# Kernel tuning notes

Hardware: AMD Instinct MI355X
Metric: run time of the kernel (lower is better)

Reference implementation:

```python
"""One inference step of a 2-layer hybrid decoder trunk with parallel head groups.

Each layer splits the mixing width into four head groups that read the same
RMS-normalised input through ONE combined input projection: S5 diagonal complex
SSM | gated DeltaNet | Mamba-2 SSD | multi-scale retention. Their outputs are
concatenated into ONE output projection, followed by a SwiGLU FFN and a gated
per-layer input embedding. The same weights serve a prompt group and a sample group.

Inputs:
  x_prompt (BATCH, SEQ, D_MODEL), x_sample (DEC_BATCH, DEC_SEQ, D_MODEL)
  p_prompt (DEPTH, BATCH, SEQ, PLE_DIM), p_sample (DEPTH, DEC_BATCH, DEC_SEQ, PLE_DIM)
  state_s5_re, state_s5_im (DEPTH, DEC_BATCH, S5_GROUPS, S5_STATE)
  state_gdn       (DEPTH, DEC_BATCH, GDN_HEADS, GDN_DK, GDN_DV)
  state_gdn_conv  (DEPTH, DEC_BATCH, CONV_W - 1, GDN_CONV_DIM)
  state_ssd       (DEPTH, DEC_BATCH, SSD_HEADS, SSD_STATE, SSD_HEADDIM)
  state_ssd_conv  (DEPTH, DEC_BATCH, CONV_W - 1, SSD_CONV_DIM)
  state_ret       (DEPTH, DEC_BATCH, RET_HEADS, RET_DK, RET_DV)
  per-layer weights stacked on a leading DEPTH axis, then norm_final (D_MODEL,).
Returns the tuple
  (y_prompt (BATCH, SEQ, D_MODEL), y_sample (DEC_BATCH, DEC_SEQ, D_MODEL),
   prompt_s5_re, prompt_s5_im, prompt_gdn, prompt_gdn_conv, prompt_ssd, prompt_ssd_conv, prompt_ret,
   sample_s5_re, sample_s5_im, sample_gdn, sample_gdn_conv, sample_ssd, sample_ssd_conv, sample_ret)
  where prompt_* have leading dims (DEPTH, BATCH, ...) and sample_* (DEPTH, DEC_BATCH, ...),
  each in the layout of the matching state_* input.
"""
import math
import jax
import jax.numpy as jnp
from jax import lax
import numpy as np

D_MODEL = 2048
BATCH = 4
SEQ = 2048
DEPTH = 2
DEC_BATCH = 128
DEC_SEQ = 4
PAST_LEN = 16384

MIX_WIDTH = D_MODEL
GROUP_WIDTH = MIX_WIDTH // 4
CONV_W = 4
EPS = 1e-6
PLE_DIM = 256
FFN_HIDDEN = ((8 * D_MODEL + 3 * 256 - 1) // (3 * 256)) * 256

S5_CH = GROUP_WIDTH
S5_GROUP_CH = 16
S5_GROUPS = S5_CH // S5_GROUP_CH
S5_STATE = 64

GDN_HEADS = 4
GDN_DK = GROUP_WIDTH // GDN_HEADS
GDN_DV = GROUP_WIDTH // GDN_HEADS
GDN_CHUNK = 64
GDN_CONV_DIM = 2 * GDN_HEADS * GDN_DK + GDN_HEADS * GDN_DV

SSD_INNER = GROUP_WIDTH
SSD_HEADDIM = 64
SSD_HEADS = SSD_INNER // SSD_HEADDIM
SSD_NGROUPS = 2
SSD_STATE = 128
SSD_CHUNK = 128
SSD_CONV_DIM = SSD_INNER + 2 * SSD_NGROUPS * SSD_STATE

RET_HEADS = 4
RET_DK = GROUP_WIDTH // RET_HEADS
RET_DV = GROUP_WIDTH // RET_HEADS
RET_CHUNK = 128
ROPE_BASE = 10000.0

IN_SIZES = (
    S5_CH,
    GDN_HEADS * GDN_DK, GDN_HEADS * GDN_DK, GDN_HEADS * GDN_DV, GDN_HEADS * GDN_DV, GDN_HEADS, GDN_HEADS,
    SSD_INNER, SSD_CONV_DIM, SSD_HEADS,
    RET_HEADS * RET_DK, RET_HEADS * RET_DK, RET_HEADS * RET_DV, RET_HEADS * RET_DV,
)
IN_TOTAL = sum(IN_SIZES)


def split_last(t, sizes):
    return jnp.split(t, [int(s) for s in np.cumsum(sizes)[:-1]], axis=-1)


def rms_norm(x, w):
    xf = x.astype(jnp.float32)
    y = xf * lax.rsqrt(jnp.mean(xf * xf, axis=-1, keepdims=True) + EPS)
    return y.astype(x.dtype) * w


def l2_normalize(x):
    xf = x.astype(jnp.float32)
    return xf * lax.rsqrt(jnp.sum(xf * xf, axis=-1, keepdims=True) + EPS)


def causal_conv(x, buf, w):
    L = x.shape[1]
    xp = jnp.concatenate([buf.astype(x.dtype), x], axis=1)
    y = xp[:, 0:L] * w[0]
    for j in range(1, CONV_W):
        y = y + xp[:, j:j + L] * w[j]
    return y, xp[:, L:]


def rotary(x, positions):
    half = x.shape[-1] // 2
    inv_freq = ROPE_BASE ** (-jnp.arange(half, dtype=jnp.float32) / half)
    ang = positions.astype(jnp.float32)[:, None] * inv_freq[None, :]
    cos = jnp.cos(ang)[None, :, None, :]
    sin = jnp.sin(ang)[None, :, None, :]
    xf = x.astype(jnp.float32)
    x1, x2 = xf[..., :half], xf[..., half:]
    return jnp.concatenate([x1 * cos - x2 * sin, x1 * sin + x2 * cos], axis=-1)


def to_chunks(t, chunk):
    L = t.shape[1]
    pad = (-L) % chunk
    t = jnp.pad(t, [(0, 0), (0, pad)] + [(0, 0)] * (t.ndim - 2))
    n = t.shape[1] // chunk
    t = t.reshape((t.shape[0], n, chunk) + t.shape[2:])
    return jnp.moveaxis(t, 2, 3)


def from_chunks(t, L):
    t = jnp.moveaxis(t, 3, 2)
    t = t.reshape((t.shape[0], t.shape[1] * t.shape[2]) + t.shape[3:])
    return t[:, :L]


def intra_decay(G):
    C = G.shape[-1]
    causal = jnp.tril(jnp.ones((C, C), dtype=bool))
    diff = G[..., :, None] - G[..., None, :]
    return jnp.where(causal, jnp.exp(jnp.where(causal, diff, 0.0)), 0.0)


def decay_linear_attention(q, k, v, log_a, s0, chunk):
    """Chunkwise form of S_t = a_t S_{t-1} + k_t v_t^T, o_t = S_t^T q_t (token t included).
    q, k (B, L, H, dk), v (B, L, H, dv), log_a (B, L, H), s0 (B, H, dk, dv)."""
    L = q.shape[1]
    C = min(chunk, L)
    qc, kc, vc = (to_chunks(t.astype(jnp.float32), C) for t in (q, k, v))
    G = jnp.cumsum(to_chunks(log_a.astype(jnp.float32), C), axis=-1)
    G_last = G[..., -1]
    scores = jnp.einsum('bnhid,bnhjd->bnhij', qc, kc) * intra_decay(G)
    intra = jnp.einsum('bnhij,bnhjv->bnhiv', scores, vc)
    chunk_states = jnp.einsum('bnhcd,bnhcv->bnhdv', kc * jnp.exp(G_last[..., None] - G)[..., None], vc)

    def step(S, inp):
        cs, gl = inp
        return S * gl[..., None, None] + cs, S

    s_final, s_prev = lax.scan(step, s0.astype(jnp.float32),
                               (jnp.moveaxis(chunk_states, 1, 0), jnp.moveaxis(jnp.exp(G_last), 1, 0)))
    s_prev = jnp.moveaxis(s_prev, 0, 1)
    inter = jnp.einsum('bnhcd,bnhdv->bnhcv', qc * jnp.exp(G)[..., None], s_prev)
    return from_chunks(intra + inter, L), s_final


def gated_delta_rule(q, k, v, beta, g, s0, chunk):
    """Chunkwise (WY) form of S_t = a_t (I - b_t k_t k_t^T) S_{t-1} + b_t k_t v_t^T, o_t = S_t^T q_t.
    q, k (B, L, H, dk), v (B, L, H, dv), beta, g=log a (B, L, H), s0 (B, H, dk, dv)."""
    L = q.shape[1]
    C = min(chunk, L)
    qc, kc, vc = (to_chunks(t.astype(jnp.float32), C) for t in (q, k, v))
    bc = to_chunks(beta.astype(jnp.float32), C)
    G = jnp.cumsum(to_chunks(g.astype(jnp.float32), C), axis=-1)
    decay = intra_decay(G)
    strict = jnp.tril(jnp.ones((C, C), dtype=bool), -1)
    kk = jnp.einsum('bnhid,bnhjd->bnhij', kc, kc)
    a_mat = jnp.where(strict, bc[..., :, None] * kk * decay, 0.0) + jnp.eye(C, dtype=jnp.float32)
    u = lax.linalg.triangular_solve(a_mat, vc * bc[..., None], left_side=True, lower=True, unit_diagonal=True)
    w = lax.linalg.triangular_solve(a_mat, kc * (bc * jnp.exp(G))[..., None], left_side=True, lower=True,
                                    unit_diagonal=True)
    scores = jnp.einsum('bnhid,bnhjd->bnhij', qc, kc) * decay
    q_dec = qc * jnp.exp(G)[..., None]
    k_dec = kc * jnp.exp(G[..., -1:] - G)[..., None]
    g_last = jnp.exp(G[..., -1])

    def step(S, inp):
        u_c, w_c, s_c, qd_c, kd_c, gl_c = inp
        v_new = u_c - jnp.einsum('bhcd,bhdv->bhcv', w_c, S)
        o = jnp.einsum('bhcd,bhdv->bhcv', qd_c, S) + jnp.einsum('bhij,bhjv->bhiv', s_c, v_new)
        S = S * gl_c[..., None, None] + jnp.einsum('bhcd,bhcv->bhdv', kd_c, v_new)
        return S, o

    xs = tuple(jnp.moveaxis(t, 1, 0) for t in (u, w, scores, q_dec, k_dec, g_last))
    s_final, o = lax.scan(step, s0.astype(jnp.float32), xs)
    return from_chunks(jnp.moveaxis(o, 0, 1), L), s_final


def complex_affine_combine(e1, e2):
    a1r, a1i, b1r, b1i = e1
    a2r, a2i, b2r, b2i = e2
    return (a2r * a1r - a2i * a1i, a2r * a1i + a2i * a1r,
            a2r * b1r - a2i * b1i + b2r, a2r * b1i + a2i * b1r + b2i)


def s5_mixer(u, h_re0, h_im0, lw):
    f32 = jnp.float32
    bsz, L, _ = u.shape
    a_re = lw['s5_a_re'].astype(f32)
    a_im = lw['s5_a_im'].astype(f32)
    step = jnp.exp(lw['s5_log_step'].astype(f32))[:, None]
    mag = jnp.exp(a_re * step)
    lam_re = mag * jnp.cos(a_im * step)
    lam_im = mag * jnp.sin(a_im * step)
    den = a_re * a_re + a_im * a_im
    coef_re = ((lam_re - 1.0) * a_re + lam_im * a_im) / den
    coef_im = (lam_im * a_re - (lam_re - 1.0) * a_im) / den
    b_re = lw['s5_b_re'].astype(f32)
    b_im = lw['s5_b_im'].astype(f32)
    bb_re = coef_re[..., None] * b_re - coef_im[..., None] * b_im
    bb_im = coef_re[..., None] * b_im + coef_im[..., None] * b_re
    ug = u.astype(f32).reshape(bsz, L, S5_GROUPS, S5_GROUP_CH)
    drive_re = jnp.einsum('blgc,gnc->blgn', ug, bb_re)
    drive_im = jnp.einsum('blgc,gnc->blgn', ug, bb_im)
    h0_re = h_re0.astype(f32)
    h0_im = h_im0.astype(f32)
    drive_re = drive_re.at[:, 0].add(lam_re * h0_re - lam_im * h0_im)
    drive_im = drive_im.at[:, 0].add(lam_re * h0_im + lam_im * h0_re)
    lam_re_b = jnp.broadcast_to(lam_re, drive_re.shape)
    lam_im_b = jnp.broadcast_to(lam_im, drive_im.shape)
    _, _, hs_re, hs_im = lax.associative_scan(complex_affine_combine, (lam_re_b, lam_im_b, drive_re, drive_im), axis=1)
    c_re = lw['s5_c_re'].astype(f32)
    c_im = lw['s5_c_im'].astype(f32)
    y = jnp.einsum('blgn,gcn->blgc', hs_re, c_re) - jnp.einsum('blgn,gcn->blgc', hs_im, c_im)
    y = y.reshape(bsz, L, S5_CH) + lw['s5_d'].astype(f32) * u.astype(f32)
    y = jax.nn.gelu(y)
    out = y * jax.nn.sigmoid(y @ lw['s5_w_glu'].astype(f32) + lw['s5_b_glu'].astype(f32))
    return out.astype(u.dtype), hs_re[:, -1], hs_im[:, -1]


def gdn_mixer(q, k, v, z, b_logit, a_logit, buf0, s0, lw):
    dt_out = z.dtype
    bsz, L, _ = q.shape
    qkv, buf = causal_conv(jnp.concatenate([q, k, v], axis=-1), buf0, lw['gdn_conv_w'])
    qkv = jax.nn.silu(qkv)
    qh, kh, vh = split_last(qkv, (GDN_HEADS * GDN_DK, GDN_HEADS * GDN_DK, GDN_HEADS * GDN_DV))
    qh = l2_normalize(qh.reshape(bsz, L, GDN_HEADS, GDN_DK)) * (GDN_DK ** -0.5)
    kh = l2_normalize(kh.reshape(bsz, L, GDN_HEADS, GDN_DK))
    vh = vh.reshape(bsz, L, GDN_HEADS, GDN_DV)
    beta = jax.nn.sigmoid(b_logit.astype(jnp.float32))
    g = -jnp.exp(lw['gdn_a_log'].astype(jnp.float32)) * jax.nn.softplus(
        a_logit.astype(jnp.float32) + lw['gdn_dt_bias'].astype(jnp.float32))
    o, s = gated_delta_rule(qh, kh, vh, beta, g, s0, GDN_CHUNK)
    o = o * lax.rsqrt(jnp.mean(o * o, axis=-1, keepdims=True) + EPS) * lw['gdn_norm_w'].astype(jnp.float32)
    o = o * jax.nn.silu(z.astype(jnp.float32).reshape(bsz, L, GDN_HEADS, GDN_DV))
    return o.reshape(bsz, L, GDN_HEADS * GDN_DV).astype(dt_out), buf, s


def ssd_mixer(z, xbc, dt_raw, buf0, s0, lw):
    f32 = jnp.float32
    bsz, L, _ = z.shape
    xbc, buf = causal_conv(xbc, buf0, lw['ssd_conv_w'])
    xbc = jax.nn.silu(xbc + lw['ssd_conv_b'])
    xs, bm, cm = split_last(xbc, (SSD_INNER, SSD_NGROUPS * SSD_STATE, SSD_NGROUPS * SSD_STATE))
    rep = SSD_HEADS // SSD_NGROUPS
    xs = xs.astype(f32).reshape(bsz, L, SSD_HEADS, SSD_HEADDIM)
    bm = jnp.repeat(bm.astype(f32).reshape(bsz, L, SSD_NGROUPS, SSD_STATE), rep, axis=2)
    cm = jnp.repeat(cm.astype(f32).reshape(bsz, L, SSD_NGROUPS, SSD_STATE), rep, axis=2)
    dt = jax.nn.softplus(dt_raw.astype(f32) + lw['ssd_dt_bias'].astype(f32))
    a = -jnp.exp(lw['ssd_a_log'].astype(f32))
    y, s = decay_linear_attention(cm, bm * dt[..., None], xs, dt * a, s0, SSD_CHUNK)
    y = y + xs * lw['ssd_d'].astype(f32)[:, None]
    y = y.reshape(bsz, L, SSD_INNER) * jax.nn.silu(z.astype(f32))
    y = y.reshape(bsz, L, SSD_NGROUPS, SSD_INNER // SSD_NGROUPS)
    y = y * lax.rsqrt(jnp.mean(y * y, axis=-1, keepdims=True) + EPS)
    y = y.reshape(bsz, L, SSD_INNER) * lw['ssd_norm_w'].astype(f32)
    return y.astype(z.dtype), buf, s


def retention_mixer(q, k, v, gate, s0, positions, lw):
    f32 = jnp.float32
    bsz, L, _ = q.shape
    qh = rotary(q.reshape(bsz, L, RET_HEADS, RET_DK), positions)
    kh = rotary(k.reshape(bsz, L, RET_HEADS, RET_DK), positions) * (RET_DK ** -0.5)
    vh = v.reshape(bsz, L, RET_HEADS, RET_DV)
    log_gamma = jnp.log(1.0 - 2.0 ** (-5.0 - jnp.arange(RET_HEADS, dtype=f32)))
    log_a = jnp.broadcast_to(log_gamma, (bsz, L, RET_HEADS))
    o, s = decay_linear_attention(qh, kh, vh, log_a, s0, RET_CHUNK)
    mu = jnp.mean(o, axis=-1, keepdims=True)
    var = jnp.mean((o - mu) ** 2, axis=-1, keepdims=True)
    o = ((o - mu) * lax.rsqrt(var + EPS)).reshape(bsz, L, RET_HEADS * RET_DV)
    o = o * lw['ret_ln_w'].astype(f32) + lw['ret_ln_b'].astype(f32)
    out = jax.nn.silu(gate.astype(f32)) * o
    return out.astype(q.dtype), s


def trunk_layer(h, p_emb, st, lw, positions):
    s5_re0, s5_im0, gdn_s0, gdn_buf0, ssd_s0, ssd_buf0, ret_s0 = st
    xn = rms_norm(h, lw['norm_mix'])
    (s5_u, g_q, g_k, g_v, g_z, g_b, g_a, c_z, c_xbc, c_dt, r_q, r_k, r_v, r_g) = split_last(
        xn @ lw['w_in'], IN_SIZES)
    out_a, s5_re, s5_im = s5_mixer(s5_u, s5_re0, s5_im0, lw)
    out_b, gdn_buf, gdn_s = gdn_mixer(g_q, g_k, g_v, g_z, g_b, g_a, gdn_buf0, gdn_s0, lw)
    out_c, ssd_buf, ssd_s = ssd_mixer(c_z, c_xbc, c_dt, ssd_buf0, ssd_s0, lw)
    out_d, ret_s = retention_mixer(r_q, r_k, r_v, r_g, ret_s0, positions, lw)
    mixed = jnp.concatenate([out_a, out_b, out_c, out_d], axis=-1)
    h = h + mixed @ lw['w_out']
    hn = rms_norm(h, lw['norm_ffn'])
    gate, up = split_last(hn @ lw['w_ffn_in'], (FFN_HIDDEN, FFN_HIDDEN))
    h = h + (jax.nn.silu(gate) * up) @ lw['w_ffn_out']
    ple_gate = jax.nn.sigmoid(rms_norm(h, lw['norm_ple']) @ lw['w_ple_gate'])
    h = h + ple_gate * (p_emb @ lw['w_ple_proj'])
    return h, (s5_re, s5_im, gdn_s, gdn_buf, ssd_s, ssd_buf, ret_s)


def run_trunk(x, p, states, layers, norm_final, positions):
    h = x
    per_layer = []
    for i in range(DEPTH):
        h, new_st = trunk_layer(h, p[i], [s[i] for s in states], layers[i], positions)
        per_layer.append(new_st)
    y = rms_norm(h, norm_final)
    stacked = [jnp.stack([st[j] for st in per_layer]) for j in range(len(states))]
    return y, stacked


def setup_inputs(seed: int = 0) -> dict:
    key = jax.random.key(seed)
    ks = iter(jax.random.split(key, 96))
    f32 = jnp.float32

    def nrm(shape, scale):
        return jax.random.normal(next(ks), shape, f32) * scale

    def unif(shape, lo, hi):
        return jax.random.uniform(next(ks), shape, f32, lo, hi)

    def gain(shape):
        return 1.0 + nrm(shape, 0.02)

    def dt_bias(shape):
        dt = jnp.exp(unif(shape, math.log(1e-3), math.log(1e-1)))
        return dt + jnp.log(-jnp.expm1(-dt))

    n_idx = jnp.arange(S5_STATE, dtype=f32)
    return {
        'x_prompt': nrm((BATCH, SEQ, D_MODEL), 1.0),
        'x_sample': nrm((DEC_BATCH, DEC_SEQ, D_MODEL), 1.0),
        'p_prompt': nrm((DEPTH, BATCH, SEQ, PLE_DIM), 1.0),
        'p_sample': nrm((DEPTH, DEC_BATCH, DEC_SEQ, PLE_DIM), 1.0),
        'state_s5_re': nrm((DEPTH, DEC_BATCH, S5_GROUPS, S5_STATE), 0.3),
        'state_s5_im': nrm((DEPTH, DEC_BATCH, S5_GROUPS, S5_STATE), 0.3),
        'state_gdn': nrm((DEPTH, DEC_BATCH, GDN_HEADS, GDN_DK, GDN_DV), 0.1),
        'state_gdn_conv': nrm((DEPTH, DEC_BATCH, CONV_W - 1, GDN_CONV_DIM), 1.0),
        'state_ssd': nrm((DEPTH, DEC_BATCH, SSD_HEADS, SSD_STATE, SSD_HEADDIM), 0.1),
        'state_ssd_conv': nrm((DEPTH, DEC_BATCH, CONV_W - 1, SSD_CONV_DIM), 1.0),
        'state_ret': nrm((DEPTH, DEC_BATCH, RET_HEADS, RET_DK, RET_DV), 0.3),
        'norm_mix': gain((DEPTH, D_MODEL)),
        'w_in': nrm((DEPTH, D_MODEL, IN_TOTAL), D_MODEL ** -0.5),
        's5_a_re': -0.5 + nrm((DEPTH, S5_GROUPS, S5_STATE), 0.01),
        's5_a_im': math.pi * n_idx + nrm((DEPTH, S5_GROUPS, S5_STATE), 0.01),
        's5_b_re': nrm((DEPTH, S5_GROUPS, S5_STATE, S5_GROUP_CH), (2 * S5_GROUP_CH) ** -0.5),
        's5_b_im': nrm((DEPTH, S5_GROUPS, S5_STATE, S5_GROUP_CH), (2 * S5_GROUP_CH) ** -0.5),
        's5_c_re': nrm((DEPTH, S5_GROUPS, S5_GROUP_CH, S5_STATE), S5_STATE ** -0.5),
        's5_c_im': nrm((DEPTH, S5_GROUPS, S5_GROUP_CH, S5_STATE), S5_STATE ** -0.5),
        's5_d': nrm((DEPTH, S5_CH), 0.5),
        's5_log_step': unif((DEPTH, S5_GROUPS), math.log(1e-3), math.log(1e-1)),
        's5_w_glu': nrm((DEPTH, S5_CH, S5_CH), S5_CH ** -0.5),
        's5_b_glu': nrm((DEPTH, S5_CH), 0.02),
        'gdn_conv_w': nrm((DEPTH, CONV_W, GDN_CONV_DIM), CONV_W ** -0.5),
        'gdn_a_log': jnp.log(unif((DEPTH, GDN_HEADS), 1.0, 16.0)),
        'gdn_dt_bias': dt_bias((DEPTH, GDN_HEADS)),
        'gdn_norm_w': gain((DEPTH, GDN_DV)),
        'ssd_conv_w': nrm((DEPTH, CONV_W, SSD_CONV_DIM), CONV_W ** -0.5),
        'ssd_conv_b': nrm((DEPTH, SSD_CONV_DIM), 0.02),
        'ssd_dt_bias': dt_bias((DEPTH, SSD_HEADS)),
        'ssd_a_log': jnp.log(unif((DEPTH, SSD_HEADS), 1.0, 16.0)),
        'ssd_d': gain((DEPTH, SSD_HEADS)),
        'ssd_norm_w': gain((DEPTH, SSD_INNER)),
        'ret_ln_w': gain((DEPTH, RET_HEADS * RET_DV)),
        'ret_ln_b': nrm((DEPTH, RET_HEADS * RET_DV), 0.02),
        'w_out': nrm((DEPTH, MIX_WIDTH, D_MODEL), MIX_WIDTH ** -0.5),
        'norm_ffn': gain((DEPTH, D_MODEL)),
        'w_ffn_in': nrm((DEPTH, D_MODEL, 2 * FFN_HIDDEN), D_MODEL ** -0.5),
        'w_ffn_out': nrm((DEPTH, FFN_HIDDEN, D_MODEL), FFN_HIDDEN ** -0.5),
        'norm_ple': gain((DEPTH, D_MODEL)),
        'w_ple_gate': nrm((DEPTH, D_MODEL, D_MODEL), D_MODEL ** -0.5),
        'w_ple_proj': nrm((DEPTH, PLE_DIM, D_MODEL), PLE_DIM ** -0.5),
        'norm_final': gain((D_MODEL,)),
    }


def reference(x_prompt, x_sample, p_prompt, p_sample, state_s5_re, state_s5_im, state_gdn, state_gdn_conv,
              state_ssd, state_ssd_conv, state_ret, norm_mix, w_in, s5_a_re, s5_a_im, s5_b_re, s5_b_im,
              s5_c_re, s5_c_im, s5_d, s5_log_step, s5_w_glu, s5_b_glu, gdn_conv_w, gdn_a_log, gdn_dt_bias,
              gdn_norm_w, ssd_conv_w, ssd_conv_b, ssd_dt_bias, ssd_a_log, ssd_d, ssd_norm_w, ret_ln_w, ret_ln_b,
              w_out, norm_ffn, w_ffn_in, w_ffn_out, norm_ple, w_ple_gate, w_ple_proj, norm_final):
    layers = [dict(
        norm_mix=norm_mix[i], w_in=w_in[i],
        s5_a_re=s5_a_re[i], s5_a_im=s5_a_im[i], s5_b_re=s5_b_re[i], s5_b_im=s5_b_im[i],
        s5_c_re=s5_c_re[i], s5_c_im=s5_c_im[i], s5_d=s5_d[i], s5_log_step=s5_log_step[i],
        s5_w_glu=s5_w_glu[i], s5_b_glu=s5_b_glu[i],
        gdn_conv_w=gdn_conv_w[i], gdn_a_log=gdn_a_log[i], gdn_dt_bias=gdn_dt_bias[i], gdn_norm_w=gdn_norm_w[i],
        ssd_conv_w=ssd_conv_w[i], ssd_conv_b=ssd_conv_b[i], ssd_dt_bias=ssd_dt_bias[i], ssd_a_log=ssd_a_log[i],
        ssd_d=ssd_d[i], ssd_norm_w=ssd_norm_w[i],
        ret_ln_w=ret_ln_w[i], ret_ln_b=ret_ln_b[i],
        w_out=w_out[i], norm_ffn=norm_ffn[i], w_ffn_in=w_ffn_in[i], w_ffn_out=w_ffn_out[i],
        norm_ple=norm_ple[i], w_ple_gate=w_ple_gate[i], w_ple_proj=w_ple_proj[i],
    ) for i in range(DEPTH)]

    bp = x_prompt.shape[0]

    def zeros(shape):
        return jnp.zeros((DEPTH, bp) + shape, jnp.float32)

    prompt_init = [zeros((S5_GROUPS, S5_STATE)), zeros((S5_GROUPS, S5_STATE)),
                   zeros((GDN_HEADS, GDN_DK, GDN_DV)), zeros((CONV_W - 1, GDN_CONV_DIM)),
                   zeros((SSD_HEADS, SSD_STATE, SSD_HEADDIM)), zeros((CONV_W - 1, SSD_CONV_DIM)),
                   zeros((RET_HEADS, RET_DK, RET_DV))]
    pos_prompt = jnp.arange(x_prompt.shape[1], dtype=jnp.int32)
    y_prompt, prompt_states = run_trunk(x_prompt, p_prompt, prompt_init, layers, norm_final, pos_prompt)
    (prompt_s5_re, prompt_s5_im, prompt_gdn, prompt_gdn_conv, prompt_ssd, prompt_ssd_conv,
     prompt_ret) = prompt_states

    sample_init = [state_s5_re, state_s5_im, state_gdn, state_gdn_conv, state_ssd, state_ssd_conv, state_ret]
    pos_sample = PAST_LEN + jnp.arange(x_sample.shape[1], dtype=jnp.int32)
    y_sample, sample_states = run_trunk(x_sample, p_sample, sample_init, layers, norm_final, pos_sample)
    (sample_s5_re, sample_s5_im, sample_gdn, sample_gdn_conv, sample_ssd, sample_ssd_conv,
     sample_ret) = sample_states

    return (y_prompt, y_sample,
            prompt_s5_re, prompt_s5_im, prompt_gdn, prompt_gdn_conv, prompt_ssd, prompt_ssd_conv, prompt_ret,
            sample_s5_re, sample_s5_im, sample_gdn, sample_gdn_conv, sample_ssd, sample_ssd_conv, sample_ret)
```

## Files before the change

kernel.hip:

```cpp
#include <hip/hip_runtime.h>
#include <cstdio>
#include <cstdint>
namespace pg8 {
#define PG8_LAS __attribute__((address_space(3)))
typedef unsigned short bf16_t;
typedef short bf16x8 __attribute__((ext_vector_type(8)));
typedef float f32x4 __attribute__((ext_vector_type(4)));
typedef unsigned u32x4 __attribute__((ext_vector_type(4)));
constexpr int BM = 256, BK = 64, HALF = 128, HTB = HALF * BK * 2  , STAGE_BYTES = 8 * HTB, NXCD = 8, WGM = 8;

__host__ __device__ __forceinline__ int lds_byte(int r, int c) { const int st = (r >> 4) * 2 + (c >> 5), rr = r & 15, cc = c & 31, ob = rr * 64 + cc * 2; return st * 1024 + (ob ^ (((ob >> 9) & 1) << 5)); }
__host__ __device__ __forceinline__ void stage_rc(int b, int& R, int& C) { const int st = b / 1024, sb = b % 1024, swz = sb ^ (((sb >> 9) & 1) << 5); R = (st >> 1) * 16 + swz / 64; C = (st & 1) * 32 + (swz % 64) / 2; }
__host__ __device__ __forceinline__ int perm32(int rho) { const int n = rho >> 4, i = rho & 15; return 8 * (i >> 2) + 4 * n + (i & 3); }

struct Unit { int pm, pn, ks; };
struct Gemm { const bf16_t* A; const bf16_t* Bt; int M, N, K, ldk; };

__device__ __forceinline__ void dep_wait(const unsigned* flag, unsigned target) {
    unsigned sp = 0;
    while (__hip_atomic_load(flag, __ATOMIC_RELAXED, __HIP_MEMORY_SCOPE_AGENT) < target) { __builtin_amdgcn_s_sleep(2); if (++sp > (1u << 21)) break; }
    __builtin_amdgcn_fence(__ATOMIC_ACQUIRE, "agent");
}
struct StaticOrder {
    int nM, nN, nwg, G, c; const unsigned* dflag = nullptr; unsigned dtarget = 0; int dpm = 1 << 30;
    __host__ __device__ void init(int M, int N, int G_, int c_) { nM = M / BM; nN = N / BM; nwg = nM * nN; G = G_; c = c_; }
    __host__ __device__ bool next(int i, Unit& u) const {
        const long L = (long)i * G + c; if (L >= nwg) return false;
        int wgid = (int)L; { const int q = nwg / NXCD, r = nwg % NXCD, xcd = wgid % NXCD, off = wgid / NXCD; wgid = (xcd < r ? xcd * (q + 1) : r * (q + 1) + (xcd - r) * q) + off; }
        const int nig = WGM * nN, gid = wgid / nig, fm = gid * WGM, gsz = (nM - fm) < WGM ? (nM - fm) : WGM;
        u.pm = fm + ((wgid % nig) % gsz); u.pn = (wgid % nig) / gsz; u.ks = 0; return true;
    }
    __device__ __forceinline__ void a_ready(const Unit& u) const { if (u.pm >= dpm) dep_wait(dflag, dtarget); }
    __device__ __forceinline__ void done(const Unit&) const {}
};
struct SliceOrder {
    int pm0, nP, nN, NS, G, c; const unsigned* dflag = nullptr; unsigned dtarget = 0; int dpm = 1 << 30;
    __host__ __device__ void init(int pm0_, int nP_, int N, int NS_, int G_, int c_) { pm0 = pm0_; nP = nP_; nN = N / BM; NS = NS_; G = G_; c = c_; }
    __host__ __device__ bool next(int i, Unit& u) const {
        const long L = (long)i * G + c; if (L >= (long)nP * nN * NS) return false;
        const int per = nN * NS, l2 = (int)L; u.pm = pm0 + l2 / per; u.pn = (l2 % per) / NS; u.ks = l2 % NS; return true;
    }
    __device__ __forceinline__ void a_ready(const Unit& u) const { if (u.pm >= dpm) dep_wait(dflag, dtarget); }
    __device__ __forceinline__ void done(const Unit&) const {}
};

typedef float f32x2v __attribute__((ext_vector_type(2)));
typedef __bf16 bf16x2v __attribute__((ext_vector_type(2)));
typedef unsigned u32x2 __attribute__((ext_vector_type(2)));
typedef unsigned long long ull_t;
__device__ __forceinline__ unsigned cvt_pk_bf16(float lo, float hi) { f32x2v v = {lo, hi}; bf16x2v b = __builtin_convertvector(v, bf16x2v); return __builtin_bit_cast(unsigned, b); }
__device__ __forceinline__ float bf_lo(unsigned w) { return __uint_as_float(w << 16); }
__device__ __forceinline__ float bf_hi(unsigned w) { return __uint_as_float(w & 0xffff0000u); }
constexpr float SSQ_SCALE = 1048576.0f;
__device__ __forceinline__ float rs_from_ssq(const ull_t* ssq, int row) { return rsqrtf((float)ssq[row] * (1.0f / (SSQ_SCALE * 2048.0f)) + 1e-6f); }
__device__ __forceinline__ float sigm(float x) { return __builtin_amdgcn_rcpf(1.0f + __builtin_amdgcn_exp2f(-1.4426950408889634f * x)); }
__device__ __forceinline__ float xor32_sum(float v) { const unsigned u = __builtin_bit_cast(unsigned, v); const auto r = __builtin_amdgcn_permlane32_swap(u, u, false, false); return __builtin_bit_cast(float, (unsigned)r[0]) + __builtin_bit_cast(float, (unsigned)r[1]); }
__device__ __forceinline__ float xor16_sum(float v) { const unsigned u = __builtin_bit_cast(unsigned, v); const auto r = __builtin_amdgcn_permlane16_swap(u, u, false, false); return __builtin_bit_cast(float, (unsigned)r[0]) + __builtin_bit_cast(float, (unsigned)r[1]); }

struct EpiProj {
    static constexpr bool PERM = true, AFTER_DRAIN = false;
    bf16_t* P; float* PS; const ull_t* ssq;
    __device__ __forceinline__ void operator()(const f32x4 (&acc)[2][2][4][2], const Unit& u, int wr, int wc, int fr, int fq) const {
        const int row0 = u.pm * BM + wr * 64 + fr;
#pragma unroll
        for (int ai = 0; ai < 2; ++ai)
#pragma unroll
            for (int m = 0; m < 4; ++m) {
                const int row = row0 + ai * HALF + m * 16; const float rs = rs_from_ssq(ssq, row);
                if (u.pn < 24) {
                    bf16_t* rowp = P + (size_t)row * 6144 + u.pn * BM + wc * 32 + 8 * fq;
#pragma unroll
                    for (int bj = 0; bj < 2; ++bj) { const f32x4 v0 = acc[ai][bj][m][0] * rs, v1 = acc[ai][bj][m][1] * rs;
                        u32x4 w; w.x = cvt_pk_bf16(v0[0], v0[1]); w.y = cvt_pk_bf16(v0[2], v0[3]); w.z = cvt_pk_bf16(v1[0], v1[1]); w.w = cvt_pk_bf16(v1[2], v1[3]);
                        *(u32x4*)(rowp + bj * HALF) = w; }
                } else if (wc == 0 && fq < 2) {
                    float* pp = PS + (size_t)row * 16 + 8 * fq;
                    *(f32x4*)pp = acc[ai][0][m][0] * rs; *(f32x4*)(pp + 4) = acc[ai][0][m][1] * rs;
                }
            }
    }
};
struct EpiSwiGLU {
    static constexpr bool PERM = true, AFTER_DRAIN = false;
    bf16_t* ACT; const ull_t* ssq;
    __device__ __forceinline__ void operator()(const f32x4 (&acc)[2][2][4][2], const Unit& u, int wr, int wc, int fr, int fq) const {
        const int row0 = u.pm * BM + wr * 64 + fr;
#pragma unroll
        for (int ai = 0; ai < 2; ++ai)
#pragma unroll
            for (int m = 0; m < 4; ++m) {
                const int row = row0 + ai * HALF + m * 16; const float rs = rs_from_ssq(ssq, row);
                bf16_t* rowp = ACT + (size_t)row * 5632 + u.pn * 128 + wc * 32 + 8 * fq;
                float a[8];
#pragma unroll
                for (int n = 0; n < 2; ++n)
#pragma unroll
                    for (int j = 0; j < 4; ++j) { const float g = acc[ai][0][m][n][j] * rs, up = acc[ai][1][m][n][j] * rs; a[4 * n + j] = g * sigm(g) * up; }
                u32x4 w; w.x = cvt_pk_bf16(a[0], a[1]); w.y = cvt_pk_bf16(a[2], a[3]); w.z = cvt_pk_bf16(a[4], a[5]); w.w = cvt_pk_bf16(a[6], a[7]);
                *(u32x4*)rowp = w;
            }
    }
};
struct EpiGlu {
    static constexpr bool PERM = true, AFTER_DRAIN = false;
    const bf16_t* Y; bf16_t* MIX; const float* bglu;
    __device__ __forceinline__ void operator()(const f32x4 (&acc)[2][2][4][2], const Unit& u, int wr, int wc, int fr, int fq) const {
        const int row0 = u.pm * BM + wr * 64 + fr;
#pragma unroll
        for (int ai = 0; ai < 2; ++ai)
#pragma unroll
            for (int m = 0; m < 4; ++m) {
                const int row = row0 + ai * HALF + m * 16;
#pragma unroll
                for (int bj = 0; bj < 2; ++bj) { const int c0 = u.pn * BM + bj * HALF + wc * 32 + 8 * fq;
                    const u32x4 yw = *(const u32x4*)(Y + (size_t)row * 512 + c0); const f32x4 b0 = *(const f32x4*)(bglu + c0), b1 = *(const f32x4*)(bglu + c0 + 4);
                    const f32x4 v0 = acc[ai][bj][m][0] + b0, v1 = acc[ai][bj][m][1] + b1;
                    u32x4 w; w.x = cvt_pk_bf16(bf_lo(yw.x) * sigm(v0[0]), bf_hi(yw.x) * sigm(v0[1])); w.y = cvt_pk_bf16(bf_lo(yw.y) * sigm(v0[2]), bf_hi(yw.y) * sigm(v0[3]));
                    w.z = cvt_pk_bf16(bf_lo(yw.z) * sigm(v1[0]), bf_hi(yw.z) * sigm(v1[1])); w.w = cvt_pk_bf16(bf_lo(yw.w) * sigm(v1[2]), bf_hi(yw.w) * sigm(v1[3]));
                    *(u32x4*)(MIX + (size_t)row * 2048 + c0) = w; }
            }
    }
};
struct EpiPlain {
    static constexpr bool PERM = true, AFTER_DRAIN = false;
    bf16_t* O; int ldc;
    __device__ __forceinline__ void operator()(const f32x4 (&acc)[2][2][4][2], const Unit& u, int wr, int wc, int fr, int fq) const {
        const int row0 = u.pm * BM + wr * 64 + fr;
#pragma unroll
        for (int ai = 0; ai < 2; ++ai)
#pragma unroll
            for (int m = 0; m < 4; ++m) {
                bf16_t* rowp = O + (size_t)(row0 + ai * HALF + m * 16) * ldc + u.pn * BM + wc * 32 + 8 * fq;
#pragma unroll
                for (int bj = 0; bj < 2; ++bj) { const f32x4 v0 = acc[ai][bj][m][0], v1 = acc[ai][bj][m][1];
                    u32x4 w; w.x = cvt_pk_bf16(v0[0], v0[1]); w.y = cvt_pk_bf16(v0[2], v0[3]); w.z = cvt_pk_bf16(v1[0], v1[1]); w.w = cvt_pk_bf16(v1[2], v1[3]);
                    *(u32x4*)(rowp + bj * HALF) = w; }
            }
    }
};
typedef _Float16 f16x2 __attribute__((ext_vector_type(2)));
__device__ __forceinline__ unsigned cvt_pk_f16(float a, float b) { f16x2 h; h[0] = (_Float16)a; h[1] = (_Float16)b; return __builtin_bit_cast(unsigned, h); }
struct EpiPartial {
    static constexpr bool PERM = true, AFTER_DRAIN = false;
    unsigned short* SL;
    __device__ __forceinline__ void operator()(const f32x4 (&acc)[2][2][4][2], const Unit& u, int wr, int wc, int fr, int fq) const {
        const int col0 = u.pn * BM + wc * 32 + 8 * fq;
#pragma unroll
        for (int ai = 0; ai < 2; ++ai)
#pragma unroll
            for (int m = 0; m < 4; ++m) {
                const int row = (u.pm - 32) * BM + ai * HALF + wr * 64 + m * 16 + fr; unsigned short* rp = SL + ((size_t)u.ks * 512 + row) * 2048 + col0;
#pragma unroll
                for (int bj = 0; bj < 2; ++bj) { const f32x4 v0 = acc[ai][bj][m][0], v1 = acc[ai][bj][m][1];
                    u32x4 w; w.x = cvt_pk_f16(v0[0], v0[1]); w.y = cvt_pk_f16(v0[2], v0[3]); w.z = cvt_pk_f16(v1[0], v1[1]); w.w = cvt_pk_f16(v1[2], v1[3]);
                    *(u32x4*)(rp + bj * HALF) = w; }
            }
    }
};
struct EpiNull {
    static constexpr bool PERM = false, AFTER_DRAIN = false;
    __device__ __forceinline__ void operator()(const f32x4 (&acc)[2][2][4][2], const Unit&, int, int, int, int) const {
#pragma unroll
        for (int ai = 0; ai < 2; ++ai)
#pragma unroll
            for (int bj = 0; bj < 2; ++bj)
#pragma unroll
                for (int m = 0; m < 4; ++m)
#pragma unroll
                    for (int n = 0; n < 2; ++n) asm volatile("" :: "v"(acc[ai][bj][m][n]));
    }
};
__device__ __forceinline__ float wave_sum_dpp(float v) {
    v += __builtin_bit_cast(float, __builtin_amdgcn_update_dpp(0, __builtin_bit_cast(int, v), 0xB1, 0xF, 0xF, true));
    v += __builtin_bit_cast(float, __builtin_amdgcn_update_dpp(0, __builtin_bit_cast(int, v), 0x4E, 0xF, 0xF, true));
    v += __builtin_bit_cast(float, __builtin_amdgcn_update_dpp(0, __builtin_bit_cast(int, v), 0x141, 0xF, 0xF, true));
    v += __builtin_bit_cast(float, __builtin_amdgcn_update_dpp(0, __builtin_bit_cast(int, v), 0x140, 0xF, 0xF, true));
    const int iv = __builtin_bit_cast(int, v);
    return (__builtin_bit_cast(float, __builtin_amdgcn_readlane(iv, 0)) + __builtin_bit_cast(float, __builtin_amdgcn_readlane(iv, 16))) + (__builtin_bit_cast(float, __builtin_amdgcn_readlane(iv, 32)) + __builtin_bit_cast(float, __builtin_amdgcn_readlane(iv, 48)));
}
__device__ __forceinline__ void stage_half(const f32x4 (&acc)[2][2][4][2], int ai, PG8_LAS unsigned char* lds, int wr, int wc, int fr, int fq) {
#pragma unroll
    for (int m = 0; m < 4; ++m)
#pragma unroll
        for (int bj = 0; bj < 2; ++bj)
#pragma unroll
            for (int n = 0; n < 2; ++n) { const int rl = wr * 64 + m * 16 + fr, ck = bj * 32 + wc * 8 + n * 4 + fq; *(PG8_LAS f32x4*)(lds + rl * 1024 + ((ck ^ fr) << 4)) = acc[ai][bj][m][n]; }
}
struct EpiResidF {
    static constexpr bool PERM = false, AFTER_DRAIN = true;
    const bf16_t* baseb; bf16_t* XO; ull_t* ssq;
    __device__ __forceinline__ void operator()(const f32x4 (&)[2][2][4][2], const Unit&, int, int, int, int) const {}
    __device__ __forceinline__ void fused(f32x4 (&acc)[2][2][4][2], const Unit& u, int wr, int wc, int fr, int fq, PG8_LAS unsigned char* lds, int wid, int lane) const {
        const int col = u.pn * BM + 4 * lane;
        u32x2 bw[2][8];
#define RF_LOAD(q) do { _Pragma("unroll") for (int i = 0; i < 8; ++i) { const int rl = wid * 16 + ((q) & 1) * 8 + i; bw[(q) & 1][i] = *(const u32x2*)(baseb + (size_t)(u.pm * BM + ((q) >> 1) * HALF + rl) * 2048 + col); } } while (0)
        RF_LOAD(0);
#pragma unroll
        for (int q = 0; q < 4; ++q) {
            const int ai = q >> 1, hb = q & 1;
            if (hb == 0) { stage_half(acc, ai, lds, wr, wc, fr, fq); asm volatile("s_waitcnt lgkmcnt(0)" ::: "memory"); __builtin_amdgcn_s_barrier(); asm volatile("" ::: "memory"); }
            if (q < 3) RF_LOAD(q + 1);
            f32x4 av[8];
#pragma unroll
// ... 280 lines not shown

__device__ __forceinline__ unsigned xb_ld(unsigned* p)              { return __hip_atomic_load(p, __ATOMIC_RELAXED, __HIP_MEMORY_SCOPE_AGENT); }
__device__ __forceinline__ unsigned xb_add(unsigned* p, unsigned v) { return __hip_atomic_fetch_add(p, v, __ATOMIC_RELAXED, __HIP_MEMORY_SCOPE_AGENT); }
__device__ __forceinline__ unsigned xb_xcc_id() { return (unsigned)__builtin_amdgcn_s_getreg((3 << 11) | 20) & 0xFu; }
#define XB_SPIN(cond, bar) do { unsigned _sp = 0; while (cond) { __builtin_amdgcn_s_sleep(1); \
    if ((++_sp & 255u) == 0u) { if (xb_ld(&(bar)[XB_TMO])) break; if (_sp > XB_SPIN_CAP) { atomicAdd(&(bar)[XB_TMO], 1u); break; } } } } while (0)

struct XcdBarrier {
    unsigned* bar; unsigned x;
    volatile LAS unsigned* st;
};

__device__ __forceinline__ XcdBarrier xcd_barrier_post(unsigned* bar, volatile LAS unsigned* st) {
    XcdBarrier b; b.bar = bar; b.x = xb_xcc_id(); b.st = st;
    if (threadIdx.x == 0) (void)xb_add(&bar[XB_XCNT(b.x)], 1u);
    return b;
}
__device__ __forceinline__ void xcd_barrier_complete(unsigned* bar, unsigned x, unsigned& nloc, unsigned& nx) {
    const unsigned G = gridDim.x * gridDim.y * gridDim.z;
    unsigned sum, cnt, mine, sp = 0u;
    for (;;) {
        sum = 0u; cnt = 0u; mine = 0u;
#pragma unroll
        for (unsigned j = 0; j < 16; ++j) { const unsigned c = xb_ld(&bar[XB_XCNT(j)]); sum += c; cnt += (c > 0u) ? 1u : 0u; mine = (j == x) ? c : mine; }
        if (sum == G) break;
        __builtin_amdgcn_s_sleep(1);
        if ((++sp & 255u) == 0u) { if (xb_ld(&bar[XB_TMO])) break; if (sp > XB_SPIN_CAP) { atomicAdd(&bar[XB_TMO], 1u); break; } }
    }
    nloc = mine > 0u ? mine : 1u; nx = cnt > 0u ? cnt : 1u;
}

__device__ __forceinline__ void xcd_barrier(const XcdBarrier& b) {
    asm volatile("s_waitcnt vmcnt(0)" ::: "memory");
    __syncthreads();
    if (threadIdx.x == 0) {
        unsigned* bar = b.bar;
        __builtin_amdgcn_s_waitcnt(0);
        unsigned nloc = b.st[0], nx = b.st[1];
        if (nloc == 0u) { xcd_barrier_complete(bar, b.x, nloc, nx); b.st[0] = nloc; b.st[1] = nx; }
        const unsigned old = xb_add(&bar[XB_XSUB(b.x)], 1u);
        const unsigned gen = old / nloc;
        if (old + 1u == (gen + 1u) * nloc) {
            __builtin_amdgcn_fence(__ATOMIC_RELEASE, "agent");
            asm volatile("s_waitcnt vmcnt(0)" ::: "memory");
            const unsigned og = xb_add(&bar[XB_TOP], 1u);
            const unsigned tg = og / nx;
            if (og + 1u == (tg + 1u) * nx) xb_add(&bar[XB_TOPGEN], 1u);
            else XB_SPIN(xb_ld(&bar[XB_TOPGEN]) == tg, bar);
            __builtin_amdgcn_fence(__ATOMIC_ACQUIRE, "agent");
            xb_add(&bar[XB_XGEN(b.x)], 1u);
            asm volatile("s_waitcnt vmcnt(0)" ::: "memory");
        } else {
            XB_SPIN(xb_ld(&bar[XB_XGEN(b.x)]) == gen, bar);
            __builtin_amdgcn_fence(__ATOMIC_ACQUIRE, "agent");
            asm volatile("s_waitcnt vmcnt(0)" ::: "memory");
        }
    }
    __syncthreads();
}
#ifndef DUP_PHASE
#define DUP_PHASE -1
#endif
#ifndef EN_PREP
#define EN_PREP 31
#endif

struct Args { const float* in[N_IN]; float* out; unsigned char* ws; int ph_lo, ph_hi; };
#define CAS __attribute__((address_space(4)))
struct Ctx {
    LAS unsigned char* lds; unsigned char* ws; float* out; const CAS Args* a;
    int tid, lane, wave, vcu, G;
};
DI LAS unsigned char* lds_base() { extern __shared__ __attribute__((aligned(16))) unsigned char lds_dyn_[]; return (LAS unsigned char*)lds_dyn_; }
#define WSP(T, off) ((T*)(C.ws + (off)))
#define INP(i) (C.a->in[i])

template <int MAP> DI int col_map(int n) {
    if (MAP == 0) return n;
    if (MAP == 1) {
        if (n < 2560) return n; if (n < 4096) return n + 8; if (n < 6144) return n + 16; if (n < 6152) return 2560 + (n - 6144); if (n < 6160) return 4104 + (n - 6152); return -1;
    }
    { const int pn = n >> 8, x = n & 255; return (x >> 7) * FF + pn * 128 + (x & 127); }
}
template <int MAP, bool KS = false> DI void p0_transpose_item(const float* W, int K, int Nsrc, int Ndst, bf16* WT, LAS float* scr, int item, int lane, const float* ks = nullptr) {
    const int nblk = Ndst / 32, kb = item / nblk, nb = item % nblk, k0 = 64 * kb, n0 = 32 * nb;
    const int sc = col_map<MAP>(n0 + (lane & 31));
    float v[32];
    const float* src = W + (size_t)(k0 + (lane >> 5)) * Nsrc + (sc >= 0 ? sc : 0);
#pragma unroll
    for (int i = 0; i < 32; ++i) v[i] = __builtin_nontemporal_load(src + (size_t)(2 * i) * Nsrc);
#pragma unroll
    for (int i = 0; i < 32; ++i) scr[(2 * i + (lane >> 5)) * 33 + (lane & 31)] = sc >= 0 ? v[i] : 0.f;
    LDS_WAIT(); asm volatile("" ::: "memory");
    const int c = lane & 7;
    f32x4 k0v = {1.f, 1.f, 1.f, 1.f}, k1v = k0v; if constexpr (KS) { k0v = *(const f32x4*)(ks + k0 + 8 * c); k1v = *(const f32x4*)(ks + k0 + 8 * c + 4); }
#pragma unroll
    for (int j = 0; j < 4; ++j) { const int n = (lane >> 3) + 8 * j; const LAS float* s = scr + (8 * c) * 33 + n;
        v4u o; o.x = pk2(s[0 * 33] * k0v[0], s[1 * 33] * k0v[1]); o.y = pk2(s[2 * 33] * k0v[2], s[3 * 33] * k0v[3]); o.z = pk2(s[4 * 33] * k1v[0], s[5 * 33] * k1v[1]); o.w = pk2(s[6 * 33] * k1v[2], s[7 * 33] * k1v[3]);
        *(GAS v4u*)(WT + (size_t)(n0 + n) * K + k0 + 8 * c) = o; }
    LDS_WAIT(); asm volatile("" ::: "memory");
}
DI void p0_prologue(const Ctx& C0) {
    Ctx C = C0; C.tid = (int)threadIdx.x; C.lane = C.tid & 63; C.lds = lds_base(); asm volatile("" : "+v"(C.tid), "+v"(C.lane), "+v"(C.lds), "+s"(C.a), "+s"(C.ws), "+s"(C.out));
    LAS float* scr = (LAS float*)(C.lds + C.wave * 16384);
    const int gw = C.vcu * NWAVES + C.wave, NGW = C.G * NWAVES, lane = C.lane;
    constexpr int NI_IN = (DM / 64) * (NINP / 32), NI_OUT = (DM / 64) * (DM / 32), NI_FI = (DM / 64) * (2 * FF / 32), NI_FO = (FF / 64) * (DM / 32), NI_PG = NI_OUT, NI_PP = (PLE / 64) * (DM / 32), NI_GLU = (512 / 64) * (512 / 32);
    constexpr int PER_LAYER = NI_IN + NI_OUT + NI_FI + NI_FO + NI_PG + NI_PP + NI_GLU;
    for (int it = gw; it < 2 * PER_LAYER; it += NGW) {
        const int l = it / PER_LAYER; int r = it % PER_LAYER; unsigned char* wl = C.ws + WS_W + (size_t)l * WL_BYTES;
        if (r < NI_IN) { p0_transpose_item<1, true>(INP(I_WIN) + (size_t)l * DM * NIN_SRC, DM, NIN_SRC, NINP, (bf16*)(wl + WO_IN), scr, r, lane, INP(I_NMIX) + (size_t)l * DM); continue; } r -= NI_IN;
        if (r < NI_OUT) { p0_transpose_item<0>(INP(I_WOUT) + (size_t)l * DM * DM, DM, DM, DM, (bf16*)(wl + WO_OUT), scr, r, lane); continue; } r -= NI_OUT;
        if (r < NI_FI) { p0_transpose_item<2, true>(INP(I_WFI) + (size_t)l * DM * 2 * FF, DM, 2 * FF, 2 * FF, (bf16*)(wl + WO_FI), scr, r, lane, INP(I_NFFN) + (size_t)l * DM); continue; } r -= NI_FI;
        if (r < NI_FO) { p0_transpose_item<0>(INP(I_WFO) + (size_t)l * FF * DM, FF, DM, DM, (bf16*)(wl + WO_FO), scr, r, lane); continue; } r -= NI_FO;
        if (r < NI_PG) { p0_transpose_item<0, true>(INP(I_WPG) + (size_t)l * DM * DM, DM, DM, DM, (bf16*)(wl + WO_PG), scr, r, lane, INP(I_NPLE) + (size_t)l * DM); continue; } r -= NI_PG;
        if (r < NI_PP) { p0_transpose_item<0>(INP(I_WPP) + (size_t)l * PLE * DM, PLE, DM, DM, (bf16*)(wl + WO_PP), scr, r, lane); continue; } r -= NI_PP;
        p0_transpose_item<0>(INP(I_S5WG) + (size_t)l * 512 * 512, 512, 512, 512, (bf16*)(wl + WO_GLU), scr, r, lane);
    }
    { bf16* XB = WSP(bf16, WS_XB); ull* ssq = WSP(ull, SSQ_OFF);
      for (int m = gw; m < M; m += NGW) {
        const float* xrow = m < MP ? INP(I_XP) + (size_t)m * DM : INP(I_XS) + (size_t)(m - MP) * DM;
        float s = 0.f;
#pragma unroll
        for (int j = 0; j < 8; ++j) { const f32x4 v = *(const f32x4*)(xrow + 256 * j + 4 * lane);
            s += (v[0] * v[0] + v[1] * v[1]) + (v[2] * v[2] + v[3] * v[3]);
            v2u o; o.x = pk2(v[0], v[1]); o.y = pk2(v[2], v[3]); *(v2u*)(XB + (size_t)m * DM + 256 * j + 4 * lane) = o; }
        s = wave_sum(s);
        if (lane == 0) ssq[m] = (ull)(s * pg8::SSQ_SCALE + 0.5f);
      } }
    { bf16* PE = WSP(bf16, WS_PEMB);
      for (int m = gw; m < 2 * M; m += NGW) { const int l = m / M, r = m % M;
        const float* prow = r < MP ? INP(I_PP) + ((size_t)l * MP + r) * PLE : INP(I_PS) + ((size_t)l * MS + (r - MP)) * PLE;
        const f32x4 v = *(const f32x4*)(prow + 4 * lane); v2u o; o.x = pk2(v[0], v[1]); o.y = pk2(v[2], v[3]); *(v2u*)(PE + (size_t)m * PLE + 4 * lane) = o; } }
    for (int e = gw * 64 + lane; e < 2 * 32 * 64; e += NGW * 64) {
        const int l = e >> 11, gn = e & 2047, g = gn >> 6;
        const double are = INP(I_S5ARE)[(size_t)l * 2048 + gn], aim = INP(I_S5AIM)[(size_t)l * 2048 + gn], step = exp((double)INP(I_S5LS)[l * 32 + g]);
        const double mag = exp(are * step), ang = aim * step, lre = mag * cos(ang), lim = mag * sin(ang), den = are * are + aim * aim;
        const double cre = ((lre - 1.0) * are + lim * aim) / den, cim = (lim * are - (lre - 1.0) * aim) / den;
        float* T = WSP(float, WS_S5T + (size_t)l * S5T_LAYER);
        T[gn * 2] = (float)lre; T[gn * 2 + 1] = (float)lim;
        float* BB = T + 32 * 64 * 2 + (size_t)gn * 32; const float* bre = INP(I_S5BRE) + ((size_t)l * 2048 + gn) * 16; const float* bim = INP(I_S5BIM) + ((size_t)l * 2048 + gn) * 16;
#pragma unroll
        for (int c = 0; c < 16; ++c) { BB[c] = (float)(cre * bre[c] - cim * bim[c]); BB[16 + c] = (float)(cre * bim[c] + cim * bre[c]); }
    }
    for (int e = gw * 64 + lane; e < 2052 * 64; e += NGW * 64) {
        const int p = e >> 6, i = e & 63; const double pos = p < 2048 ? (double)p : (double)(16384 + p - 2048);
        const double inv = exp(-(double)i * (9.210340371976184 / 64.0)), ang = pos * inv;
        double rev = ang * 0.15915494309189535; rev -= floor(rev); const float a = (float)(rev * 6.283185307179586);
        float* R = WSP(float, WS_ROT) + (size_t)e * 2; R[0] = cosf(a); R[1] = sinf(a);
    }
}

template <int W, bool CONV> DI void load_tile(const Ctx& C, LAS float* T, int ldt, int row0, bool has_prev, int col0, const float* cw, const float* cb, int ch0, int CW) {
    const bf16* P = WSP(bf16, WS_P);
    constexpr int NG = 512 / W, TPG = 64 / NG;
    const int ch = C.tid % W, t0 = (C.tid / W) * TPG;
    const bf16* src = P + (size_t)row0 * LDP + col0 + ch;
    bf16 raw[TPG + 3];
    const bool prev = CONV && (t0 > 0 || has_prev);
#pragma unroll
    for (int t = 0; t < TPG + 3; ++t) raw[t] = (t >= 3 || prev) ? src[(long)(t0 + t - 3) * LDP] : (bf16)0;
    if (CONV) {
        const float w0 = cw[ch0 + ch], w1 = cw[CW + ch0 + ch], w2 = cw[2 * CW + ch0 + ch], w3 = cw[3 * CW + ch0 + ch], bb = cb ? cb[ch0 + ch] : 0.f;
#pragma unroll
        for (int t = 0; t < TPG; ++t) { const float y = w0 * bf2f(raw[t]) + w1 * bf2f(raw[t + 1]) + w2 * bf2f(raw[t + 2]) + w3 * bf2f(raw[t + 3]) + bb; T[(t0 + t) * ldt + ch] = siluf(y); }
    } else {
#pragma unroll
        for (int t = 0; t < TPG; ++t) T[(t0 + t) * ldt + ch] = bf2f(raw[t + 3]);
    }
}
template <int W> DI void write_T(const Ctx& C, bf16* dst  , const LAS float* T, int ldt, const LAS float* rowscale) {
    for (int e = C.tid; e < W * 8; e += 512) { const int d = e % W, c0 = (e / W) * 8;
        float v[8];
#pragma unroll
        for (int i = 0; i < 8; ++i) v[i] = T[(c0 + i) * ldt + d] * (rowscale ? rowscale[c0 + i] : 1.f);
        v4u o; o.x = pk2(v[0], v[1]); o.y = pk2(v[2], v[3]); o.z = pk2(v[4], v[5]); o.w = pk2(v[6], v[7]);
        *(v4u*)(dst + d * 64 + c0) = o; }
}
template <int W> DI void write_R(const Ctx& C, bf16* dst  , const LAS float* T, int ldt) {
    for (int e = C.tid; e < 64 * W / 8; e += 512) { const int t = e / (W / 8), d0 = (e % (W / 8)) * 8; const LAS float* sp = T + t * ldt + d0;
        v4u o; o.x = pk2(sp[0], sp[1]); o.y = pk2(sp[2], sp[3]); o.z = pk2(sp[4], sp[5]); o.w = pk2(sp[6], sp[7]);
        *(v4u*)(dst + t * W + d0) = o; }
}
DI void conv_state_out(const Ctx& C, float* out  , int CW, int b, int col0, int chbase, int nch) {
    const bf16* P = WSP(bf16, WS_P);
    for (int e = C.tid; e < 3 * nch; e += 512) { const int j = e / nch, ch = e % nch; out[j * CW + chbase + ch] = bf2f(P[(size_t)(b * SEQ + SEQ - 3 + j) * LDP + col0 + ch]); }
}

DI void gdn_prep_item(const Ctx& C0, int l, int item) {
    Ctx C = C0; C.tid = (int)threadIdx.x; C.lane = C.tid & 63; C.lds = lds_base(); asm volatile("" : "+v"(C.tid), "+v"(C.lane), "+v"(C.lds), "+s"(C.a), "+s"(C.ws), "+s"(C.out));
    const int c = item & 31, bh = item >> 5, hh = bh & 3, b = bh >> 2, row0 = b * SEQ + 64 * c, tid = C.tid, lane = C.lane;
    LAS float* TQ = (LAS float*)(C.lds); LAS float* TK = (LAS float*)(C.lds + 33024); LAS float* TV = (LAS float*)(C.lds + 66048);
    LAS bf16* QB = (LAS bf16*)(C.lds + 99072); LAS bf16* KB = (LAS bf16*)(C.lds + 116480);
    LAS float* SBETA = (LAS float*)(C.lds + 133888); LAS float* SG = (LAS float*)(C.lds + 134144); LAS float* AT = TQ;
    const float* cw = INP(I_GCW) + (size_t)l * 4 * 1536;
    load_tile<128, true>(C, TQ, 129, row0, c > 0, C_GQ + hh * 128, cw, nullptr, hh * 128, 1536);
    load_tile<128, true>(C, TK, 129, row0, c > 0, C_GK + hh * 128, cw, nullptr, 512 + hh * 128, 1536);
    load_tile<128, true>(C, TV, 129, row0, c > 0, C_GV + hh * 128, cw, nullptr, 1024 + hh * 128, 1536);
    if (C.wave == 0) {
        const float* ps = WSP(float, WS_PS) + (size_t)(row0 + lane) * 16;
        const float beta = sigm(ps[hh]); const float g = -__expf(INP(I_GALOG)[l * 4 + hh]) * softplusf(ps[4 + hh] + INP(I_GDTB)[l * 4 + hh]);
        float Gc = g;
#pragma unroll
        for (int o = 1; o < 64; o <<= 1) { const float v = __shfl_up(Gc, o); if (lane >= o) Gc += v; }
        SBETA[lane] = beta; SG[lane] = Gc;
    }
    __syncthreads();
    for (int rr = 0; rr < 16; ++rr) {
        const int row = C.wave * 16 + rr;
        if (row < 64) { LAS float* T = TQ + row * 129; const float x0 = T[lane], x1 = T[lane + 64]; const float sc = rsqrtf(wave_sum(x0 * x0 + x1 * x1) + EPS) * 0.08838834764831845f;
            QB[row * 136 + lane] = (bf16)f2bf(x0 * sc); QB[row * 136 + lane + 64] = (bf16)f2bf(x1 * sc); }
        else { LAS float* T = TK + (row - 64) * 129; float x0 = T[lane], x1 = T[lane + 64]; const float sc = rsqrtf(wave_sum(x0 * x0 + x1 * x1) + EPS); x0 *= sc; x1 *= sc;
            T[lane] = x0; T[lane + 64] = x1; KB[(row - 64) * 136 + lane] = (bf16)f2bf(x0); KB[(row - 64) * 136 + lane + 64] = (bf16)f2bf(x1); }
    }
    __syncthreads();
    {
        const int w = C.wave, isq = w >> 2, ti = (w >> 1) & 1, tj = w & 1, r = lane & 31, h = lane >> 5;
        if (tj <= ti) {
            f32x16 acc = zero16();
            const LAS bf16* X = isq ? QB : KB;
#pragma unroll
            for (int s = 0; s < 8; ++s) { const bf16x8 a = *(const LAS bf16x8*)(X + (32 * ti + r) * 136 + 16 * s + 8 * h); const bf16x8 bb = *(const LAS bf16x8*)(KB + (32 * tj + r) * 136 + 16 * s + 8 * h); acc = MFMA32(a, bb, acc); }
            const int j = 32 * tj + r; const float Gj = SG[j];
            bf16* SC = WSP(bf16, WS_GSC) + (size_t)item * 4096;
#pragma unroll
            for (int reg = 0; reg < 16; ++reg) { const int i = 32 * ti + crow(reg, h); const float dec = __expf(SG[i] - Gj);
                if (!isq) AT[j * 68 + i] = (i > j) ? SBETA[i] * acc[reg] * dec : 0.f;
                else SC[i * 64 + j] = (bf16)f2bf((i >= j) ? acc[reg] * dec : 0.f); }
        }
    }
    __syncthreads();
    if (tid < 256) {
        const int col = tid & 127; const bool isW = tid >= 128;
        float x[64];
#pragma unroll
        for (int i = 0; i < 64; ++i) x[i] = isW ? TK[i * 129 + col] * SBETA[i] * __expf(SG[i]) : TV[i * 129 + col] * SBETA[i];
        f32x4 acol[2][16];
#pragma unroll
        for (int q = 0; q < 16; ++q) acol[0][q] = *(const LAS f32x4*)(AT + 4 * q);
#pragma unroll
        for (int j = 0; j < 63; ++j) {
            if (j + 1 < 63) {
#pragma unroll
                for (int q = (j + 2) / 4; q < 16; ++q) acol[(j + 1) & 1][q] = *(const LAS f32x4*)(AT + (j + 1) * 68 + 4 * q);
            }
#pragma unroll
            for (int q = (j + 1) / 4; q < 16; ++q) { const f32x4 a = acol[j & 1][q];
#pragma unroll
                for (int e = 0; e < 4; ++e) if (4 * q + e > j) x[4 * q + e] -= a[e] * x[j]; }
        }
        if (isW) { bf16* Wp = WSP(bf16, WS_GW) + (size_t)item * 8192;
#pragma unroll
            for (int i = 0; i < 64; ++i) Wp[i * 128 + col] = (bf16)f2bf(x[i]); }
        else { float* Up = WSP(float, WS_GU) + (size_t)item * 8192;
#pragma unroll
            for (int i = 0; i < 64; ++i) Up[i * 128 + col] = x[i]; }
    } else {
        const int t2 = tid - 256;
        { bf16* Qp = WSP(bf16, WS_GQ) + (size_t)item * 8192; const int row = t2 >> 2, seg = t2 & 3;
#pragma unroll
          for (int q = 0; q < 4; ++q) *(v4u*)(Qp + row * 128 + seg * 32 + 8 * q) = *(const LAS v4u*)(QB + row * 136 + seg * 32 + 8 * q); }
        { bf16* KT = WSP(bf16, WS_GKT) + (size_t)item * 8192; const int cc = t2 & 63, d0 = (t2 >> 6) * 32; const float sc = __expf(SG[63] - SG[cc]);
          for (int d = d0; d < d0 + 32; ++d) KT[d * 64 + cc] = (bf16)f2bf(TK[cc * 129 + d] * sc); }
        if (t2 < 64) WSP(float, WS_GG)[(size_t)item * 64 + t2] = SG[t2];
    }
    if (c == NCH - 1) { float* o = C.out + O_PGDNC + (size_t)(l * 4 + b) * 3 * 1536;
        conv_state_out(C, o, 1536, b, C_GQ + hh * 128, hh * 128, 128); conv_state_out(C, o, 1536, b, C_GK + hh * 128, 512 + hh * 128, 128); conv_state_out(C, o, 1536, b, C_GV + hh * 128, 1024 + hh * 128, 128); }
    __syncthreads();
}

DI void ret_prep_item(const Ctx& C0, int l, int item) {
    Ctx C = C0; C.tid = (int)threadIdx.x; C.lane = C.tid & 63; C.lds = lds_base(); asm volatile("" : "+v"(C.tid), "+v"(C.lane), "+v"(C.lds), "+s"(C.a), "+s"(C.ws), "+s"(C.out));
    const int c = item & 31, bh = item >> 5, hh = bh & 3, b = bh >> 2, row0 = b * SEQ + 64 * c, tid = C.tid;
    LAS float* TQ = (LAS float*)(C.lds); LAS float* TK = (LAS float*)(C.lds + 33024); LAS float* TV = (LAS float*)(C.lds + 66048); LAS float* SDEC = (LAS float*)(C.lds + 99072);
    load_tile<128, false>(C, TQ, 129, row0, false, C_RQ + hh * 128, nullptr, nullptr, 0, 0);
    load_tile<128, false>(C, TK, 129, row0, false, C_RK + hh * 128, nullptr, nullptr, 0, 0);
    load_tile<128, false>(C, TV, 129, row0, false, C_RV + hh * 128, nullptr, nullptr, 0, 0);
    const float lg = hh == 0 ? -3.1748698315e-02f : hh == 1 ? -1.5748356968e-02f : hh == 2 ? -7.8431774610e-03f : -3.9138993211e-03f;
    if (tid < 64) { SDEC[tid] = __expf((float)(63 - tid) * lg); WSP(float, WS_RG)[(size_t)item * 64 + tid] = (float)(tid + 1) * lg; WSP(float, WS_RDT)[(size_t)item * 64 + tid] = 1.f; }
    __syncthreads();
    { const float* ROT = WSP(float, WS_ROT);
      f32x2 csv[8];
#pragma unroll
      for (int k = 0; k < 8; ++k) { const int p = tid + 512 * k, t = p >> 6, i = p & 63; csv[k] = *(const f32x2*)(ROT + ((size_t)(64 * c + t) * 64 + i) * 2); }
#pragma unroll
      for (int k = 0; k < 8; ++k) { const int p = tid + 512 * k, t = p >> 6, i = p & 63; const f32x2 cs = csv[k];
        const float q1 = TQ[t * 129 + i], q2 = TQ[t * 129 + i + 64], k1 = TK[t * 129 + i], k2 = TK[t * 129 + i + 64];
        TQ[t * 129 + i] = q1 * cs.x - q2 * cs.y; TQ[t * 129 + i + 64] = q1 * cs.y + q2 * cs.x;
        TK[t * 129 + i] = (k1 * cs.x - k2 * cs.y) * 0.08838834764831845f; TK[t * 129 + i + 64] = (k1 * cs.y + k2 * cs.x) * 0.08838834764831845f; } }
    __syncthreads();
    write_R<128>(C, WSP(bf16, WS_RQ) + (size_t)item * 8192, TQ, 129);
    write_R<128>(C, WSP(bf16, WS_RK) + (size_t)item * 8192, TK, 129);
    write_T<128>(C, WSP(bf16, WS_RKT) + (size_t)item * 8192, TK, 129, nullptr);
    write_T<128>(C, WSP(bf16, WS_RVT) + (size_t)item * 8192, TV, 129, nullptr);
    write_T<128>(C, WSP(bf16, WS_RVD) + (size_t)item * 8192, TV, 129, SDEC);
    __syncthreads();
}

DI void ssdg_prep_item(const Ctx& C0, int l, int item) {
    Ctx C = C0; C.tid = (int)threadIdx.x; C.lane = C.tid & 63; C.lds = lds_base(); asm volatile("" : "+v"(C.tid), "+v"(C.lane), "+v"(C.lds), "+s"(C.a), "+s"(C.ws), "+s"(C.out));
    const int c = item & 31, bg = item >> 5, grp = bg & 1, b = bg >> 1, row0 = b * SEQ + 64 * c;
    LAS float* TB = (LAS float*)(C.lds); LAS float* TC = (LAS float*)(C.lds + 33024);
    const float* cw = INP(I_SCW) + (size_t)l * 4 * 1024; const float* cb = INP(I_SCB) + (size_t)l * 1024;
    load_tile<128, true>(C, TB, 129, row0, c > 0, C_XBC + 512 + grp * 128, cw, cb, 512 + grp * 128, 1024);
    load_tile<128, true>(C, TC, 129, row0, c > 0, C_XBC + 768 + grp * 128, cw, cb, 768 + grp * 128, 1024);
    __syncthreads();
    write_R<128>(C, WSP(bf16, WS_SQ) + (size_t)item * 8192, TC, 129);
    write_R<128>(C, WSP(bf16, WS_SK) + (size_t)item * 8192, TB, 129);
    write_T<128>(C, WSP(bf16, WS_SKT) + (size_t)item * 8192, TB, 129, nullptr);
    if (c == NCH - 1) { float* o = C.out + O_PSSDC + (size_t)(l * 4 + b) * 3 * 1024;
        conv_state_out(C, o, 1024, b, C_XBC + 512 + grp * 128, 512 + grp * 128, 128); conv_state_out(C, o, 1024, b, C_XBC + 768 + grp * 128, 768 + grp * 128, 128); }
    __syncthreads();
}

DI void ssdh_prep_item(const Ctx& C0, int l, int item) {
    Ctx C = C0; C.tid = (int)threadIdx.x; C.lane = C.tid & 63; C.lds = lds_base(); asm volatile("" : "+v"(C.tid), "+v"(C.lane), "+v"(C.lds), "+s"(C.a), "+s"(C.ws), "+s"(C.out));
    const int c = item & 31, bh = item >> 5, hh = bh & 7, b = bh >> 3, row0 = b * SEQ + 64 * c, tid = C.tid, lane = C.lane;
    LAS float* TX = (LAS float*)(C.lds); LAS float* SSC = (LAS float*)(C.lds + 16640);
    const float* cw = INP(I_SCW) + (size_t)l * 4 * 1024; const float* cb = INP(I_SCB) + (size_t)l * 1024;
    load_tile<64, true>(C, TX, 65, row0, c > 0, C_XBC + hh * 64, cw, cb, hh * 64, 1024);
    if (C.wave == 0) {
        const float dt = softplusf(WSP(float, WS_PS)[(size_t)(row0 + lane) * 16 + 8 + hh] + INP(I_SDTB)[l * 8 + hh]); const float g = -__expf(INP(I_SALOG)[l * 8 + hh]) * dt;
        float Gc = g;
#pragma unroll
        for (int o = 1; o < 64; o <<= 1) { const float v = __shfl_up(Gc, o); if (lane >= o) Gc += v; }
        const float Glast = __builtin_bit_cast(float, __builtin_amdgcn_readlane(__builtin_bit_cast(int, Gc), 63));
        SSC[lane] = dt * __expf(Glast - Gc); WSP(float, WS_SG)[(size_t)item * 64 + lane] = Gc; WSP(float, WS_SDT)[(size_t)item * 64 + lane] = dt;
    }
    __syncthreads();
    write_T<64>(C, WSP(bf16, WS_SVT) + (size_t)item * 4096, TX, 65, nullptr);
    write_T<64>(C, WSP(bf16, WS_SVD) + (size_t)item * 4096, TX, 65, SSC);
    { bf16* XS = WSP(bf16, WS_XS); for (int e = tid; e < 64 * 64; e += 512) { const int t = e >> 6, p = e & 63; XS[(size_t)(row0 + t) * 512 + hh * 64 + p] = (bf16)f2bf(TX[t * 65 + p]); } }
    if (c == NCH - 1) conv_state_out(C, C.out + O_PSSDC + (size_t)(l * 4 + b) * 3 * 1024, 1024, b, C_XBC + hh * 64, hh * 64, 64);
    __syncthreads();
}

DI void s5_load_consts(const Ctx& C, int l, int g, float& lre, float& lim, float (&bb)[32]) {
    const float* T = WSP(float, WS_S5T + (size_t)l * S5T_LAYER); const int gn = g * 64 + C.lane;
    lre = T[gn * 2]; lim = T[gn * 2 + 1];
    const f32x4* B4 = (const f32x4*)(T + 32 * 64 * 2 + (size_t)gn * 32);
#pragma unroll
    for (int q = 0; q < 8; ++q) { const f32x4 v = B4[q]; bb[4 * q] = v[0]; bb[4 * q + 1] = v[1]; bb[4 * q + 2] = v[2]; bb[4 * q + 3] = v[3]; }
}
DI void s5_stage_load(const bf16* P0, int nrows, int lane, v4u& u0, v4u& u1) {
    if (lane < nrows) { u0 = *(const v4u*)(P0 + (size_t)lane * LDP); u1 = *(const v4u*)(P0 + (size_t)lane * LDP + 8); }
}
DI void s5_stage_store(LAS float* US, int nrows, int lane, const v4u& u0, const v4u& u1) {
    if (lane < nrows) {
        f32x4 a, b, c, d;
        a[0] = pg8::bf_lo(u0.x); a[1] = pg8::bf_hi(u0.x); a[2] = pg8::bf_lo(u0.y); a[3] = pg8::bf_hi(u0.y); b[0] = pg8::bf_lo(u0.z); b[1] = pg8::bf_hi(u0.z); b[2] = pg8::bf_lo(u0.w); b[3] = pg8::bf_hi(u0.w);
        c[0] = pg8::bf_lo(u1.x); c[1] = pg8::bf_hi(u1.x); c[2] = pg8::bf_lo(u1.y); c[3] = pg8::bf_hi(u1.y); d[0] = pg8::bf_lo(u1.z); d[1] = pg8::bf_hi(u1.z); d[2] = pg8::bf_lo(u1.w); d[3] = pg8::bf_hi(u1.w);
        LAS f32x4* dst = (LAS f32x4*)(US + lane * 16); dst[0] = a; dst[1] = b; dst[2] = c; dst[3] = d;
    }
}
DI void s5_stage_u(LAS float* US, const bf16* P0, int nrows, int lane) { v4u u0 = {0u, 0u, 0u, 0u}, u1 = {0u, 0u, 0u, 0u}; s5_stage_load(P0, nrows, lane, u0, u1); s5_stage_store(US, nrows, lane, u0, u1); }
DI void s5_step(const LAS float* urow  , const float (&bb)[32], float lre, float lim, float& hre, float& him) {
    const LAS f32x4* u4 = (const LAS f32x4*)urow; const f32x4 a = u4[0], b = u4[1], c = u4[2], d = u4[3];
    const float uf[16] = {a[0], a[1], a[2], a[3], b[0], b[1], b[2], b[3], c[0], c[1], c[2], c[3], d[0], d[1], d[2], d[3]};
    float dr[4] = {0.f, 0.f, 0.f, 0.f}, di[4] = {0.f, 0.f, 0.f, 0.f};
#pragma unroll
    for (int k = 0; k < 16; ++k) { dr[k & 3] += bb[k] * uf[k]; di[k & 3] += bb[16 + k] * uf[k]; }
    const float dre = (dr[0] + dr[1]) + (dr[2] + dr[3]), dim = (di[0] + di[1]) + (di[2] + di[3]);
    const float nre = lre * hre - lim * him + dre, nim = lre * him + lim * hre + dim; hre = nre; him = nim;
}
DI void s5_prep_item(const Ctx& C0, int l, int item) {
    Ctx C = C0; C.tid = (int)threadIdx.x; C.lane = C.tid & 63; C.lds = lds_base(); asm volatile("" : "+v"(C.tid), "+v"(C.lane), "+v"(C.lds), "+s"(C.a), "+s"(C.ws), "+s"(C.out));
    const int g = item & 31, c = (item >> 5) & 31, b = item >> 10;
    LAS float* US = (LAS float*)(C.lds + C.wave * WAVE_LDS);
    float lre, lim, bb[32]; s5_load_consts(C, l, g, lre, lim, bb);
    s5_stage_u(US, WSP(bf16, WS_P) + (size_t)(b * SEQ + 64 * c) * LDP + C_S5U + g * 16, 64, C.lane);
    LDS_WAIT(); asm volatile("" ::: "memory");
    float hre = 0.f, him = 0.f;
#pragma unroll 8
    for (int t = 0; t < 64; ++t) s5_step(US + t * 16, bb, lre, lim, hre, him);
    f32x2 o; o.x = hre; o.y = him; *(f32x2*)(WSP(float, WS_LEND) + ((size_t)item * 64 + C.lane) * 2) = o;
    LDS_WAIT(); asm volatile("" ::: "memory");
}

DI void prep_phase(const Ctx& C, int l) {
    int oz = 0; asm volatile("" : "+s"(oz));
    for (int it = C.vcu + oz; it < 2304; it += C.G) {
        int n1 = (DUP_PHASE == 11) ? 2 : 1, n2 = (DUP_PHASE == 12) ? 2 : 1, n3 = (DUP_PHASE == 13) ? 2 : 1; asm volatile("" : "+s"(n1), "+s"(n2), "+s"(n3));
        if (it < 512) { for (int q = 0; q < n1; ++q) gdn_prep_item(C, l, it); }
        else if (it < 1024) { for (int q = 0; q < n2; ++q) ret_prep_item(C, l, it - 512); }
        else if (it < 1280) { for (int q = 0; q < n3; ++q) ssdg_prep_item(C, l, it - 1024); }
        else { for (int q = 0; q < n3; ++q) ssdh_prep_item(C, l, it - 1280); }
    }
    const int gw = C.vcu * NWAVES + C.wave + oz, NGW = C.G * NWAVES;
    { int n4 = (DUP_PHASE == 14) ? 2 : 1; asm volatile("" : "+s"(n4));
      for (int it = gw; it < 4 * 32 * 32; it += NGW) for (int q = 0; q < n4; ++q) s5_prep_item(C, l, it); }
}
#ifndef DUP_PHASE
#define DUP_PHASE -1
#endif
#ifndef OLD_DIST
#define OLD_DIST 0
#endif
#ifndef OLD_WALK
#define OLD_WALK 0
#endif
#ifndef EN_WALK
#define EN_WALK 255
#endif

template <typename T> DI T ldu(const void* ubase, unsigned loff, int cbytes) { return *(const T*)((const char*)ubase + cbytes + loff); }
template <typename T> DI void stu(void* ubase, unsigned loff, int cbytes, T v) { *(T*)((char*)ubase + cbytes + loff) = v; }
DI bf16x8 ldfu_nat(const void* ubase, unsigned loff, int cbytes) { return ldu<bf16x8>(ubase, loff, cbytes); }
DI bf16x8 ldfu_perm(const void* ubase, unsigned loff, int cbytes) { const s16x4 lo = ldu<s16x4>(ubase, loff, cbytes), hi = ldu<s16x4>(ubase, loff, cbytes + 16); return __builtin_shufflevector(lo, hi, 0, 1, 2, 3, 4, 5, 6, 7); }
constexpr int CR(int reg) { return (reg & 3) + 8 * (reg >> 2); }

DI void gdn_walk(const Ctx& C0, int l, int wi) {
    Ctx C = C0; C.tid = (int)threadIdx.x; C.lane = C.tid & 63; C.lds = lds_base(); asm volatile("" : "+v"(C.tid), "+v"(C.lane), "+v"(C.lds), "+s"(C.a), "+s"(C.ws), "+s"(C.out));
    const int slice = wi & 3, bh = wi >> 2, hh = bh & 3, b = bh >> 2, lane = C.lane, r = lane & 31, h = lane >> 5, dv0 = 32 * slice;
    const unsigned lo_a128 = (unsigned)(r * 128 + 4 * h) * 2u;
    const unsigned lo_a64 = (unsigned)(r * 64 + 4 * h) * 2u;
    const unsigned lo_u = (unsigned)(4 * h * 128 + dv0 + r) * 4u;
    const unsigned lo_g = (unsigned)(4 * h) * 4u;
    const unsigned lo_o = (unsigned)(4 * h * 1536 + hh * 128 + dv0 + r) * 4u;
    f32x16 S[4];
#pragma unroll
    for (int i = 0; i < 4; ++i) S[i] = zero16();
#pragma unroll 1
    for (int c = 0; c < NCH; ++c) {
        const size_t idx = (size_t)bh * 32 + c;
        const bf16* W = WSP(bf16, WS_GW) + idx * 8192; const bf16* Q = WSP(bf16, WS_GQ) + idx * 8192; const bf16* SC = WSP(bf16, WS_GSC) + idx * 4096; const bf16* KT = WSP(bf16, WS_GKT) + idx * 8192;
        const float* U = WSP(float, WS_GU) + idx * 8192; const float* G = WSP(float, WS_GG) + idx * 64;
        float* Oc = WSP(float, WS_O) + (size_t)(b * SEQ + 64 * c) * 1536;
        bf16x8 Sb[8];
#pragma unroll
        for (int dt = 0; dt < 4; ++dt) { Sb[2 * dt] = pack_step<0>(S[dt]); Sb[2 * dt + 1] = pack_step<1>(S[dt]); }
        f32x16 vn[2], o[2];
#pragma unroll
        for (int it = 0; it < 2; ++it) {
            f32x16 a = zero16(), q = zero16();
#pragma unroll
            for (int ks = 0; ks < 8; ++ks) {
                a = MFMA32(ldfu_perm(W, lo_a128, (32 * it * 128 + 16 * ks) * 2), Sb[ks], a);
                q = MFMA32(ldfu_perm(Q, lo_a128, (32 * it * 128 + 16 * ks) * 2), Sb[ks], q);
                if (ks & 1) __builtin_amdgcn_sched_barrier(0);
            }
#pragma unroll
            for (int reg = 0; reg < 16; ++reg) { vn[it][reg] = ldu<float>(U, lo_u, (32 * it + CR(reg)) * 128 * 4) - a[reg]; o[it][reg] = __expf(ldu<float>(G, lo_g, (32 * it + CR(reg)) * 4)) * q[reg]; }
            __builtin_amdgcn_sched_barrier(0);
        }
        bf16x8 vb[2][2]; vb[0][0] = pack_step<0>(vn[0]); vb[0][1] = pack_step<1>(vn[0]); vb[1][0] = pack_step<0>(vn[1]); vb[1][1] = pack_step<1>(vn[1]);
#pragma unroll
        for (int s = 0; s < 2; ++s) {
            o[0] = MFMA32(ldfu_perm(SC, lo_a64, (16 * s) * 2), vb[0][s], o[0]);
            o[1] = MFMA32(ldfu_perm(SC, lo_a64, (32 * 64 + 16 * s) * 2), vb[0][s], o[1]);
            o[1] = MFMA32(ldfu_perm(SC, lo_a64, (32 * 64 + 32 + 16 * s) * 2), vb[1][s], o[1]);
        }
        const float gl = __expf(ldu<float>(G, vzero(), 63 * 4));
#pragma unroll
        for (int dt = 0; dt < 4; ++dt) {
            S[dt] = S[dt] * gl;
#pragma unroll
            for (int it = 0; it < 2; ++it)
#pragma unroll
                for (int s = 0; s < 2; ++s) S[dt] = MFMA32(ldfu_perm(KT, lo_a64, (32 * dt * 64 + 32 * it + 16 * s) * 2), vb[it][s], S[dt]);
            if (dt & 1) __builtin_amdgcn_sched_barrier(0);
        }
#pragma unroll
        for (int it = 0; it < 2; ++it)
#pragma unroll
            for (int reg = 0; reg < 16; ++reg) stu<float>(Oc, lo_o, (32 * it + CR(reg)) * 1536 * 4, o[it][reg]);
    }
    float* so = C.out + O_PGDN + ((size_t)(l * 4 + b) * 4 + hh) * 128 * 128;
    const unsigned lo_s = (unsigned)(4 * h * 128 + dv0 + r) * 4u;
#pragma unroll
// ... 12 lines not shown
    const unsigned lo_o = (unsigned)(4 * h * 1536 + dv0 + r) * 4u;
    f32x16 S[4];
#pragma unroll
    for (int i = 0; i < 4; ++i) S[i] = zero16();
#pragma unroll 1
    for (int c = 0; c < NCH; ++c) {
        const bf16* Q = Qb + (size_t)c * 8192; const bf16* K = Kb + (size_t)c * 8192; const bf16* KT = KTb + (size_t)c * 8192;
        const bf16* VT = VTb + (size_t)c * DV * 64; const bf16* VD = VDb + (size_t)c * DV * 64; const float* G = Gb + c * 64; const float* DT = DTb + c * 64;
        float* Oc = O + (size_t)(64 * c) * 1536;
        f32x16 s00 = zero16(), s01 = zero16(), s11 = zero16();
#pragma unroll
        for (int ks = 0; ks < 8; ++ks) {
            const bf16x8 k0 = ldfu_nat(K, lo_n128, (16 * ks) * 2), k1 = ldfu_nat(K, lo_n128, (32 * 128 + 16 * ks) * 2), q0 = ldfu_nat(Q, lo_n128, (16 * ks) * 2), q1 = ldfu_nat(Q, lo_n128, (32 * 128 + 16 * ks) * 2);
            s00 = MFMA32(k0, q0, s00); s01 = MFMA32(k0, q1, s01); s11 = MFMA32(k1, q1, s11);
            if (ks & 1) __builtin_amdgcn_sched_barrier(0);
        }
        const float Gi0 = ldu<float>(G, lo_gi, 0), Gi1 = ldu<float>(G, lo_gi, 32 * 4);
#pragma unroll
        for (int reg = 0; reg < 16; ++reg) { const int j0 = CR(reg) + 4 * h;
            const float Gj0 = ldu<float>(G, lo_g, CR(reg) * 4), Gj1 = ldu<float>(G, lo_g, (32 + CR(reg)) * 4), d0 = ldu<float>(DT, lo_g, CR(reg) * 4), d1 = ldu<float>(DT, lo_g, (32 + CR(reg)) * 4);
            s00[reg] = (r >= j0) ? s00[reg] * d0 * __expf(Gi0 - Gj0) : 0.f;
            s01[reg] = s01[reg] * d0 * __expf(Gi1 - Gj0);
            s11[reg] = (r >= j0) ? s11[reg] * d1 * __expf(Gi1 - Gj1) : 0.f; }
        __builtin_amdgcn_sched_barrier(0);
        f32x16 o0 = zero16(), o1 = zero16();
        { const bf16x8 p00a = pack_step<0>(s00), p00b = pack_step<1>(s00), p01a = pack_step<0>(s01), p01b = pack_step<1>(s01), p11a = pack_step<0>(s11), p11b = pack_step<1>(s11);
          const bf16x8 v00 = ldfu_perm(VT, lo_vp, 0), v01 = ldfu_perm(VT, lo_vp, 32), v10 = ldfu_perm(VT, lo_vp, 64), v11 = ldfu_perm(VT, lo_vp, 96);
          o0 = MFMA32(p00a, v00, o0); o0 = MFMA32(p00b, v01, o0);
          o1 = MFMA32(p01a, v00, o1); o1 = MFMA32(p01b, v01, o1); o1 = MFMA32(p11a, v10, o1); o1 = MFMA32(p11b, v11, o1); }
        __builtin_amdgcn_sched_barrier(0);
        {
            bf16x8 Sb[8];
#pragma unroll
            for (int dt = 0; dt < 4; ++dt) { Sb[2 * dt] = pack_step<0>(S[dt]); Sb[2 * dt + 1] = pack_step<1>(S[dt]); }
            f32x16 q0 = zero16(), q1 = zero16();
#pragma unroll
            for (int ks = 0; ks < 8; ++ks) { q0 = MFMA32(ldfu_perm(Q, lo_p128, (16 * ks) * 2), Sb[ks], q0); q1 = MFMA32(ldfu_perm(Q, lo_p128, (32 * 128 + 16 * ks) * 2), Sb[ks], q1); if ((ks & 3) == 3) __builtin_amdgcn_sched_barrier(0); }
#pragma unroll
            for (int reg = 0; reg < 16; ++reg) { o0[reg] += __expf(ldu<float>(G, lo_g, CR(reg) * 4)) * q0[reg]; o1[reg] += __expf(ldu<float>(G, lo_g, (32 + CR(reg)) * 4)) * q1[reg]; }
        }
        __builtin_amdgcn_sched_barrier(0);
        const float gl = __expf(ldu<float>(G, vzero(), 63 * 4));
        { const bf16x8 d0 = ldfu_nat(VD, lo_vn, 0), d1 = ldfu_nat(VD, lo_vn, 32), d2 = ldfu_nat(VD, lo_vn, 64), d3 = ldfu_nat(VD, lo_vn, 96);
#pragma unroll
          for (int dt = 0; dt < 4; ++dt) {
            S[dt] = S[dt] * gl;
            S[dt] = MFMA32(ldfu_nat(KT, lo_n64, (32 * dt * 64) * 2), d0, S[dt]); S[dt] = MFMA32(ldfu_nat(KT, lo_n64, (32 * dt * 64 + 16) * 2), d1, S[dt]);
            S[dt] = MFMA32(ldfu_nat(KT, lo_n64, (32 * dt * 64 + 32) * 2), d2, S[dt]); S[dt] = MFMA32(ldfu_nat(KT, lo_n64, (32 * dt * 64 + 48) * 2), d3, S[dt]); if (dt & 1) __builtin_amdgcn_sched_barrier(0); } }
#pragma unroll
        for (int reg = 0; reg < 16; ++reg) { stu<float>(Oc, lo_o, CR(reg) * 1536 * 4, o0[reg]); stu<float>(Oc, lo_o, (32 + CR(reg)) * 1536 * 4, o1[reg]); }
    }
    const unsigned lo_s = (unsigned)(4 * h * DV + dv0 + r) * 4u;
#pragma unroll
    for (int dt = 0; dt < 4; ++dt)
#pragma unroll
        for (int reg = 0; reg < 16; ++reg) stu<float>(so, lo_s, (32 * dt + CR(reg)) * DV * 4, S[dt][reg]);
}
DI void ret_walk(const Ctx& C0, int l, int wi) {
    Ctx C = C0; C.tid = (int)threadIdx.x; C.lane = C.tid & 63; C.lds = lds_base(); asm volatile("" : "+v"(C.tid), "+v"(C.lane), "+v"(C.lds), "+s"(C.a), "+s"(C.ws), "+s"(C.out));
    const int slice = wi & 3, bh = wi >> 2, hh = bh & 3, b = bh >> 2; const size_t i0 = (size_t)bh * 32;
    la_walk<128>(C, WSP(bf16, WS_RQ) + i0 * 8192, WSP(bf16, WS_RK) + i0 * 8192, WSP(bf16, WS_RKT) + i0 * 8192, WSP(bf16, WS_RVT) + i0 * 8192, WSP(bf16, WS_RVD) + i0 * 8192,
            WSP(float, WS_RG) + i0 * 64, WSP(float, WS_RDT) + i0 * 64, 32 * slice, WSP(float, WS_O) + (size_t)b * SEQ * 1536 + 1024 + hh * 128,
            C.out + O_PRET + ((size_t)(l * 4 + b) * 4 + hh) * 128 * 128);
}
DI void ssd_walk(const Ctx& C0, int l, int wi) {
    Ctx C = C0; C.tid = (int)threadIdx.x; C.lane = C.tid & 63; C.lds = lds_base(); asm volatile("" : "+v"(C.tid), "+v"(C.lane), "+v"(C.lds), "+s"(C.a), "+s"(C.ws), "+s"(C.out));
    const int slice = wi & 1, bh = wi >> 1, hh = bh & 7, b = bh >> 3; const size_t ig = (size_t)(b * 2 + (hh >> 2)) * 32, ih = (size_t)bh * 32;
    la_walk<64>(C, WSP(bf16, WS_SQ) + ig * 8192, WSP(bf16, WS_SK) + ig * 8192, WSP(bf16, WS_SKT) + ig * 8192, WSP(bf16, WS_SVT) + ih * 4096, WSP(bf16, WS_SVD) + ih * 4096,
            WSP(float, WS_SG) + ih * 64, WSP(float, WS_SDT) + ih * 64, 32 * slice, WSP(float, WS_O) + (size_t)b * SEQ * 1536 + 512 + hh * 64,
            C.out + O_PSSD + ((size_t)(l * 4 + b) * 8 + hh) * 128 * 64);
}

constexpr int HS_LD = 132;
DI void s5_load_cq(const Ctx& C, int l, int g, float (&cq)[32]) {
    const int ch = C.lane & 15, kq = C.lane >> 4;
    const float* cre = INP(I_S5CRE) + (((size_t)l * 32 + g) * 16 + ch) * 64 + kq; const float* cim = INP(I_S5CIM) + (((size_t)l * 32 + g) * 16 + ch) * 64 + kq;
#pragma unroll
    for (int kk = 0; kk < 16; ++kk) { cq[kk] = cre[4 * kk]; cq[16 + kk] = -cim[4 * kk]; }
}
DI void s5_project(const Ctx& C, const float (&cq)[32], const LAS float* HS, int nt  , const LAS float* US0  , const float* dvec  , bf16* Yrow0) {
    const int ch = C.lane & 15, kq = C.lane >> 4;
    f32x4 acc = {0.f, 0.f, 0.f, 0.f}, acc2 = {0.f, 0.f, 0.f, 0.f};
    const LAS float* hp = HS + ch * HS_LD + kq;
#pragma unroll
    for (int kk = 0; kk < 32; kk += 2) { acc = __builtin_amdgcn_mfma_f32_16x16x4f32(hp[4 * kk], cq[kk], acc, 0, 0, 0); acc2 = __builtin_amdgcn_mfma_f32_16x16x4f32(hp[4 * kk + 4], cq[kk + 1], acc2, 0, 0, 0); }
    acc = acc + acc2;
    const float dv = dvec[ch];
#pragma unroll
    for (int reg = 0; reg < 4; ++reg) { const int t = 4 * kq + reg;
        if (t < nt) Yrow0[(size_t)t * 512 + ch] = (bf16)f2bf(geluf(acc[reg] + dv * US0[t * 16 + ch])); }
}
DI void s5_walk_item(const Ctx& C0, int l, int item) {
    Ctx C = C0; C.tid = (int)threadIdx.x; C.lane = C.tid & 63; C.lds = lds_base(); asm volatile("" : "+v"(C.tid), "+v"(C.lane), "+v"(C.lds), "+s"(C.a), "+s"(C.ws), "+s"(C.out));
    const int g = item & 31, cq = (item >> 5) & 7, b = item >> 8, lane = C.lane;
    LAS float* HS = (LAS float*)(C.lds + C.wave * WAVE_LDS); LAS float* US = HS + 16 * HS_LD;
    float lre, lim, bb[32], cq_[32]; s5_load_consts(C, l, g, lre, lim, bb); s5_load_cq(C, l, g, cq_);
    float pre = lre, pim = lim;
#pragma unroll
    for (int i = 0; i < 6; ++i) { const float nr = pre * pre - pim * pim, ni = 2.f * pre * pim; pre = nr; pim = ni; }
    float hre = 0.f, him = 0.f;
    { const float* LE = WSP(float, WS_LEND) + ((size_t)(b * 32) * 32 + g) * 128 + lane * 2;
      for (int q = 0; q < cq; ++q) {
        f32x2 e[4];
#pragma unroll
        for (int i = 0; i < 4; ++i) e[i] = *(const f32x2*)(LE + (size_t)(4 * q + i) * 32 * 128);
#pragma unroll
        for (int i = 0; i < 4; ++i) { const float nr = pre * hre - pim * him + e[i].x, ni = pre * him + pim * hre + e[i].y; hre = nr; him = ni; } } }
    const float* dvec = INP(I_S5D) + (size_t)l * 512 + g * 16;
    v4u un0 = {0u, 0u, 0u, 0u}, un1 = {0u, 0u, 0u, 0u};
    s5_stage_load(WSP(bf16, WS_P) + (size_t)(b * SEQ + 64 * (4 * cq)) * LDP + C_S5U + g * 16, 64, lane, un0, un1);
#pragma unroll 1
    for (int cc = 0; cc < 4; ++cc) { const int c = 4 * cq + cc;
        s5_stage_store(US, 64, lane, un0, un1);
        if (cc < 3) s5_stage_load(WSP(bf16, WS_P) + (size_t)(b * SEQ + 64 * (c + 1)) * LDP + C_S5U + g * 16, 64, lane, un0, un1);
        bf16* Y = WSP(bf16, WS_YS5) + (size_t)(b * SEQ + 64 * c) * 512 + g * 16;
        LDS_WAIT(); asm volatile("" ::: "memory");
        for (int sub = 0; sub < 4; ++sub) {
#pragma unroll
            for (int t = 0; t < 16; ++t) { s5_step(US + (16 * sub + t) * 16, bb, lre, lim, hre, him); HS[t * HS_LD + lane] = hre; HS[t * HS_LD + 64 + lane] = him; }
            LDS_WAIT(); asm volatile("" ::: "memory");
            s5_project(C, cq_, HS, 16, US + (16 * sub) * 16, dvec, Y + (size_t)(16 * sub) * 512);
            LDS_WAIT(); asm volatile("" ::: "memory");
        }
    }
    if (cq == 7) { C.out[O_PS5RE + ((size_t)(l * 4 + b) * 32 + g) * 64 + lane] = hre; C.out[O_PS5IM + ((size_t)(l * 4 + b) * 32 + g) * 64 + lane] = him; }
}
DI void s5_sample_item(const Ctx& C0, int l, int item) {
    Ctx C = C0; C.tid = (int)threadIdx.x; C.lane = C.tid & 63; C.lds = lds_base(); asm volatile("" : "+v"(C.tid), "+v"(C.lane), "+v"(C.lds), "+s"(C.a), "+s"(C.ws), "+s"(C.out));
    const int g = item & 31, b4 = item >> 5, lane = C.lane;
    LAS float* HS = (LAS float*)(C.lds + C.wave * WAVE_LDS); LAS float* US = HS + 16 * HS_LD;
    float lre, lim, bb[32], cq_[32]; s5_load_consts(C, l, g, lre, lim, bb); s5_load_cq(C, l, g, cq_);
#pragma unroll
    for (int t = ST; t < 16; ++t) { HS[t * HS_LD + lane] = 0.f; HS[t * HS_LD + 64 + lane] = 0.f; }
#pragma unroll 1
    for (int bi = 0; bi < 4; ++bi) { const int b = 4 * b4 + bi;
        s5_stage_u(US, WSP(bf16, WS_P) + (size_t)(MP + b * ST) * LDP + C_S5U + g * 16, ST, lane);
        const size_t si = ((size_t)(l * SB + b) * 32 + g) * 64 + lane;
        float hre = INP(I_S5RE)[si], him = INP(I_S5IM)[si];
        LDS_WAIT(); asm volatile("" ::: "memory");
#pragma unroll
        for (int t = 0; t < ST; ++t) { s5_step(US + t * 16, bb, lre, lim, hre, him); HS[t * HS_LD + lane] = hre; HS[t * HS_LD + 64 + lane] = him; }
        LDS_WAIT(); asm volatile("" ::: "memory");
        s5_project(C, cq_, HS, ST, US, INP(I_S5D) + (size_t)l * 512 + g * 16, WSP(bf16, WS_YS5) + (size_t)(MP + b * ST) * 512 + g * 16);
        LDS_WAIT(); asm volatile("" ::: "memory");
        C.out[O_SS5RE + si] = hre; C.out[O_SS5IM + si] = him;
    }
}

DI void sconv4(const bf16* Prow0, int col, const float* buf  , int CW, int chn, const float* cw, float bias, float* outbuf  , float (&y)[4]) {
    float x[7];
    x[0] = buf[chn]; x[1] = buf[CW + chn]; x[2] = buf[2 * CW + chn];
#pragma unroll
    for (int t = 0; t < 4; ++t) x[3 + t] = bf2f(Prow0[(size_t)t * LDP + col]);
    const float w0 = cw[chn], w1 = cw[CW + chn], w2 = cw[2 * CW + chn], w3 = cw[3 * CW + chn];
#pragma unroll
    for (int t = 0; t < 4; ++t) y[t] = siluf(w0 * x[t] + w1 * x[t + 1] + w2 * x[t + 2] + w3 * x[t + 3] + bias);
    if (outbuf) { outbuf[chn] = x[4]; outbuf[CW + chn] = x[5]; outbuf[2 * CW + chn] = x[6]; }
}
template <bool GDN> DI void sample_core(const LAS float* QS, const LAS float* KS, const LAS float* VS, const LAS float* AB, int DV, const float* S0, float* S1, float* O  , int lane) {
    const int c32 = lane & 31, hf = lane >> 5;
    for (int pass = 0; pass < DV / 32; ++pass) {
        const int col = pass * 32 + c32;
        float s[64];
#pragma unroll
        for (int d = 0; d < 64; ++d) s[d] = __builtin_nontemporal_load(S0 + (size_t)(hf * 64 + d) * DV + col);
#pragma unroll 1
        for (int t = 0; t < 4; ++t) {
            const float a = AB[2 * t], beta = AB[2 * t + 1];
            const LAS float* kp = KS + t * 128 + hf * 64; const LAS float* qp = QS + t * 128 + hf * 64;
            float cv = VS[t * DV + col];
            if (GDN) {
                float kS = 0.f;
#pragma unroll
                for (int q = 0; q < 16; ++q) { const f32x4 kv = *(const LAS f32x4*)(kp + 4 * q); kS += (kv[0] * s[4 * q] + kv[1] * s[4 * q + 1]) + (kv[2] * s[4 * q + 2] + kv[3] * s[4 * q + 3]); if ((q & 3) == 3) __builtin_amdgcn_sched_barrier(0); }
                kS = pg8::xor32_sum(kS);
                cv = beta * (cv - a * kS);
            }
            float o = 0.f;
#pragma unroll
            for (int q = 0; q < 16; ++q) { const f32x4 kv = *(const LAS f32x4*)(kp + 4 * q), qv = *(const LAS f32x4*)(qp + 4 * q);
#pragma unroll
                for (int e = 0; e < 4; ++e) { s[4 * q + e] = a * s[4 * q + e] + cv * kv[e]; o += qv[e] * s[4 * q + e]; }
                if ((q & 3) == 3) __builtin_amdgcn_sched_barrier(0); }
            o = pg8::xor32_sum(o);
            if (hf == 0) O[(size_t)t * 1536 + col] = o;
        }
#pragma unroll
        for (int d = 0; d < 64; ++d) __builtin_nontemporal_store(s[d], S1 + (size_t)(hf * 64 + d) * DV + col);
    }
}
DI void gdn_sample_item(const Ctx& C0, int l, int item) {
    Ctx C = C0; C.tid = (int)threadIdx.x; C.lane = C.tid & 63; C.lds = lds_base(); asm volatile("" : "+v"(C.tid), "+v"(C.lane), "+v"(C.lds), "+s"(C.a), "+s"(C.ws), "+s"(C.out));
    const int hh = item & 3, b = item >> 2, lane = C.lane, row0 = MP + b * ST;
    LAS float* QS = (LAS float*)(C.lds + C.wave * WAVE_LDS); LAS float* KS = QS + 512; LAS float* VS = KS + 512; LAS float* AB = VS + 512;
    const bf16* Prow0 = WSP(bf16, WS_P) + (size_t)row0 * LDP;
    const float* buf = INP(I_SGDNC) + (size_t)(l * SB + b) * 3 * 1536; float* obuf = C.out + O_SGDNC + (size_t)(l * SB + b) * 3 * 1536; const float* cw = INP(I_GCW) + (size_t)l * 4 * 1536;
    {
#pragma unroll
        for (int k = 0; k < 2; ++k) { const int d = k * 64 + lane; float y[4]; sconv4(Prow0, C_GV + hh * 128 + d, buf, 1536, 1024 + hh * 128 + d, cw, 0.f, obuf, y);
#pragma unroll
            for (int t = 0; t < 4; ++t) VS[t * 128 + d] = y[t]; }
    }
#pragma unroll
    for (int arr = 0; arr < 2; ++arr) {
        float y0[4], y1[4];
        sconv4(Prow0, (arr == 0 ? C_GQ : C_GK) + hh * 128 + lane, buf, 1536, arr * 512 + hh * 128 + lane, cw, 0.f, obuf, y0);
        sconv4(Prow0, (arr == 0 ? C_GQ : C_GK) + hh * 128 + 64 + lane, buf, 1536, arr * 512 + hh * 128 + 64 + lane, cw, 0.f, obuf, y1);
        LAS float* dst = arr == 0 ? QS : KS;
#pragma unroll
        for (int t = 0; t < 4; ++t) { const float sc = rsqrtf(wave_sum(y0[t] * y0[t] + y1[t] * y1[t]) + EPS) * (arr == 0 ? 0.08838834764831845f : 1.f); dst[t * 128 + lane] = y0[t] * sc; dst[t * 128 + 64 + lane] = y1[t] * sc; }
    }
    if (lane < 4) { const float* ps = WSP(float, WS_PS) + (size_t)(row0 + lane) * 16;
        AB[2 * lane] = __expf(-__expf(INP(I_GALOG)[l * 4 + hh]) * softplusf(ps[4 + hh] + INP(I_GDTB)[l * 4 + hh])); AB[2 * lane + 1] = sigm(ps[hh]); }
    LDS_WAIT(); asm volatile("" ::: "memory");
    sample_core<true>(QS, KS, VS, AB, 128, INP(I_SGDN) + ((size_t)(l * SB + b) * 4 + hh) * 128 * 128, C.out + O_SGDN + ((size_t)(l * SB + b) * 4 + hh) * 128 * 128,
                      WSP(float, WS_O) + (size_t)row0 * 1536 + hh * 128, lane);
    LDS_WAIT(); asm volatile("" ::: "memory");
}
DI void ret_sample_item(const Ctx& C0, int l, int item) {
    Ctx C = C0; C.tid = (int)threadIdx.x; C.lane = C.tid & 63; C.lds = lds_base(); asm volatile("" : "+v"(C.tid), "+v"(C.lane), "+v"(C.lds), "+s"(C.a), "+s"(C.ws), "+s"(C.out));
    const int hh = item & 3, b = item >> 2, lane = C.lane, row0 = MP + b * ST;
    LAS float* QS = (LAS float*)(C.lds + C.wave * WAVE_LDS); LAS float* KS = QS + 512; LAS float* VS = KS + 512; LAS float* AB = VS + 512;
    const bf16* Prow0 = WSP(bf16, WS_P) + (size_t)row0 * LDP; const float* ROT = WSP(float, WS_ROT) + (size_t)2048 * 64 * 2;
#pragma unroll
    for (int t = 0; t < 4; ++t) { const f32x2 cs = *(const f32x2*)(ROT + ((size_t)t * 64 + lane) * 2); const bf16* pr = Prow0 + (size_t)t * LDP + hh * 128;
        const float q1 = bf2f(pr[C_RQ + lane]), q2 = bf2f(pr[C_RQ + 64 + lane]), k1 = bf2f(pr[C_RK + lane]), k2 = bf2f(pr[C_RK + 64 + lane]);
        QS[t * 128 + lane] = q1 * cs.x - q2 * cs.y; QS[t * 128 + 64 + lane] = q1 * cs.y + q2 * cs.x;
        KS[t * 128 + lane] = (k1 * cs.x - k2 * cs.y) * 0.08838834764831845f; KS[t * 128 + 64 + lane] = (k1 * cs.y + k2 * cs.x) * 0.08838834764831845f;
        VS[t * 128 + lane] = bf2f(pr[C_RV + lane]); VS[t * 128 + 64 + lane] = bf2f(pr[C_RV + 64 + lane]); }
    if (lane < 4) { const float dg = hh == 0 ? 0.96875f : hh == 1 ? 0.984375f : hh == 2 ? 0.9921875f : 0.99609375f;     AB[2 * lane] = dg; AB[2 * lane + 1] = 0.f; }
    LDS_WAIT(); asm volatile("" ::: "memory");
    sample_core<false>(QS, KS, VS, AB, 128, INP(I_SRET) + ((size_t)(l * SB + b) * 4 + hh) * 128 * 128, C.out + O_SRET + ((size_t)(l * SB + b) * 4 + hh) * 128 * 128,
                       WSP(float, WS_O) + (size_t)row0 * 1536 + 1024 + hh * 128, lane);
    LDS_WAIT(); asm volatile("" ::: "memory");
}
DI void ssd_sample_item(const Ctx& C0, int l, int item) {
    Ctx C = C0; C.tid = (int)threadIdx.x; C.lane = C.tid & 63; C.lds = lds_base(); asm volatile("" : "+v"(C.tid), "+v"(C.lane), "+v"(C.lds), "+s"(C.a), "+s"(C.ws), "+s"(C.out));
    const int hh = item & 7, b = item >> 3, grp = hh >> 2, lane = C.lane, row0 = MP + b * ST;
    LAS float* CS = (LAS float*)(C.lds + C.wave * WAVE_LDS); LAS float* BS = CS + 512; LAS float* VS = BS + 512; LAS float* AB = VS + 512;
    const bf16* Prow0 = WSP(bf16, WS_P) + (size_t)row0 * LDP;
    const float* buf = INP(I_SSSDC) + (size_t)(l * SB + b) * 3 * 1024; float* obuf = C.out + O_SSSDC + (size_t)(l * SB + b) * 3 * 1024;
    const float* cw = INP(I_SCW) + (size_t)l * 4 * 1024; const float* cb = INP(I_SCB) + (size_t)l * 1024;
    float* ob_bc = (hh & 3) == 0 ? obuf : nullptr;
#pragma unroll
    for (int k = 0; k < 4; ++k) {
        const int arr = k >> 1, n = (k & 1) * 64 + lane, chn = 512 + arr * 256 + grp * 128 + n;
        float y[4]; sconv4(Prow0, C_XBC + chn, buf, 1024, chn, cw, cb[chn], ob_bc, y);
        LAS float* dst = arr == 0 ? BS : CS;
#pragma unroll
        for (int t = 0; t < 4; ++t) dst[t * 128 + n] = y[t];
    }
    { float xs[4]; const int chn = hh * 64 + lane; sconv4(Prow0, C_XBC + chn, buf, 1024, chn, cw, cb[chn], obuf, xs);
#pragma unroll
      for (int t = 0; t < 4; ++t) { const float dt = softplusf(WSP(float, WS_PS)[(size_t)(row0 + t) * 16 + 8 + hh + vzero()] + INP(I_SDTB)[l * 8 + hh]);
          VS[t * 64 + lane] = xs[t] * dt; WSP(bf16, WS_XS)[(size_t)(row0 + t) * 512 + hh * 64 + lane] = (bf16)f2bf(xs[t]);
          if (lane == 0) { AB[2 * t] = __expf(-__expf(INP(I_SALOG)[l * 8 + hh]) * dt); AB[2 * t + 1] = 0.f; } } }
    LDS_WAIT(); asm volatile("" ::: "memory");
    sample_core<false>(CS, BS, VS, AB, 64, INP(I_SSSD) + ((size_t)(l * SB + b) * 8 + hh) * 128 * 64, C.out + O_SSSD + ((size_t)(l * SB + b) * 8 + hh) * 128 * 64,
                       WSP(float, WS_O) + (size_t)row0 * 1536 + 512 + hh * 64, lane);
    LDS_WAIT(); asm volatile("" ::: "memory");
}

constexpr int LD128 = 136, LD64 = 72;
template <int NCHUNK> DI void ldg_chunks(v4u (&v)[NCHUNK], const bf16* src, int t2) {
#pragma unroll
    for (int i = 0; i < NCHUNK; ++i) v[i] = *(const v4u*)(src + (size_t)(t2 + 256 * i) * 8);
}
template <int NCHUNK, int COLS, int LD> DI void sts_chunks(const v4u (&v)[NCHUNK], LAS bf16* dst, int t2) {
#pragma unroll
    for (int i = 0; i < NCHUNK; ++i) { const int ch = t2 + 256 * i, row = ch / (COLS / 8), cc = ch % (COLS / 8); *(LAS v4u*)(dst + row * LD + cc * 8) = v[i]; }
}
DI bf16x8 lds_nat(const LAS bf16* p) { return *(const LAS bf16x8*)p; }
DI bf16x8 lds_perm(const LAS bf16* p) { const s16x4 lo = *(const LAS s16x4*)p, hi = *(const LAS s16x4*)(p + 8); return __builtin_shufflevector(lo, hi, 0, 1, 2, 3, 4, 5, 6, 7); }

constexpr int GB_W = 0, GB_Q = 64 * LD128 * 2, GB_SC = 2 * 64 * LD128 * 2, GB_KT = GB_SC + 64 * LD64 * 2, GB_G = GB_KT + 128 * LD64 * 2, GB_SIZE = GB_G + 256;
static_assert(2 * GB_SIZE <= MISC_OFF, "GDN walker LDS");
DI void gdn_walk_wg(const Ctx& C0, int l, int bh) {
    Ctx C = C0; C.tid = (int)threadIdx.x; C.lane = C.tid & 63; C.lds = lds_base(); asm volatile("" : "+v"(C.tid), "+v"(C.lane), "+v"(C.lds), "+s"(C.a), "+s"(C.ws), "+s"(C.out));
    const int lane = C.lane, r = lane & 31, h = lane >> 5, wave = C.wave, hh = bh & 3, b = bh >> 2, dv0 = 32 * wave;
    const bool walker = wave < 4;
    const size_t idx0 = (size_t)bh * 32;
    if (!walker) {
        const bf16* Wg = WSP(bf16, WS_GW) + idx0 * 8192; const bf16* Qg = WSP(bf16, WS_GQ) + idx0 * 8192; const bf16* SCg = WSP(bf16, WS_GSC) + idx0 * 4096; const bf16* KTg = WSP(bf16, WS_GKT) + idx0 * 8192;
        const float* Gg = WSP(float, WS_GG) + idx0 * 64;
        v4u w[4], q[4], sc[2], kt[4]; float gv = 0.f;
        { const int t2 = C.tid - 256; ldg_chunks<4>(w, Wg, t2); ldg_chunks<4>(q, Qg, t2); ldg_chunks<2>(sc, SCg, t2); ldg_chunks<4>(kt, KTg, t2); if (t2 < 64) gv = Gg[t2]; }
#pragma unroll 1
        for (int c = -1; c < NCH; ++c) {
            int t2 = C.tid - 256; asm volatile("" : "+v"(t2));
            if (c + 1 < NCH) {
                LAS unsigned char* Bn = C.lds + ((c + 1) & 1) * GB_SIZE;
                sts_chunks<4, 128, LD128>(w, (LAS bf16*)(Bn + GB_W), t2); sts_chunks<4, 128, LD128>(q, (LAS bf16*)(Bn + GB_Q), t2); sts_chunks<2, 64, LD64>(sc, (LAS bf16*)(Bn + GB_SC), t2); sts_chunks<4, 64, LD64>(kt, (LAS bf16*)(Bn + GB_KT), t2);
                if (t2 < 64) ((LAS float*)(Bn + GB_G))[t2] = gv;
            }
            if (c + 2 < NCH) { const size_t cn = (size_t)(c + 2);
                ldg_chunks<4>(w, Wg + cn * 8192, t2); ldg_chunks<4>(q, Qg + cn * 8192, t2); ldg_chunks<2>(sc, SCg + cn * 4096, t2); ldg_chunks<4>(kt, KTg + cn * 8192, t2); if (t2 < 64) gv = Gg[cn * 64 + t2]; }
            __syncthreads();
        }
    } else {
        const float* Ug = WSP(float, WS_GU) + idx0 * 8192;
        f32x16 S[4];
#pragma unroll
        for (int i = 0; i < 4; ++i) S[i] = zero16();
        const unsigned lo_u = (unsigned)(4 * h * 128 + dv0 + r) * 4u, lo_o = (unsigned)(4 * h * 1536 + hh * 128 + dv0 + r) * 4u;
        f32x16 vn[2];
#pragma unroll
        for (int it = 0; it < 2; ++it)
#pragma unroll
            for (int reg = 0; reg < 16; ++reg) vn[it][reg] = ldu<float>(Ug, lo_u, (32 * it + CR(reg)) * 128 * 4);
        __syncthreads();
#pragma unroll 1
        for (int c = 0; c < NCH; ++c) {
            LAS unsigned char* B = C.lds + (c & 1) * GB_SIZE;
            const LAS bf16* W = (const LAS bf16*)(B + GB_W) + r * LD128 + 4 * h; const LAS bf16* Q = (const LAS bf16*)(B + GB_Q) + r * LD128 + 4 * h;
            const LAS bf16* SC = (const LAS bf16*)(B + GB_SC) + r * LD64 + 4 * h; const LAS bf16* KT = (const LAS bf16*)(B + GB_KT) + r * LD64 + 4 * h;
            const LAS float* G = (const LAS float*)(B + GB_G) + 4 * h;
            float* Oc = WSP(float, WS_O) + (size_t)(b * SEQ + 64 * c) * 1536;
            f32x16 o[2];
            bf16x8 Sb[8];
#pragma unroll
            for (int dt = 0; dt < 4; ++dt) { Sb[2 * dt] = pack_step<0>(S[dt]); Sb[2 * dt + 1] = pack_step<1>(S[dt]); }
#pragma unroll
            for (int it = 0; it < 2; ++it) {
                f32x16 a = zero16(), q = zero16();
#pragma unroll
                for (int kh = 0; kh < 2; ++kh) {
                    bf16x8 wf[4], qf[4];
#pragma unroll
                    for (int k4 = 0; k4 < 4; ++k4) { wf[k4] = lds_perm(W + 32 * it * LD128 + 16 * (4 * kh + k4)); qf[k4] = lds_perm(Q + 32 * it * LD128 + 16 * (4 * kh + k4)); }
                    __builtin_amdgcn_sched_barrier(0);
#pragma unroll
                    for (int k4 = 0; k4 < 4; ++k4) { a = MFMA32(wf[k4], Sb[4 * kh + k4], a); q = MFMA32(qf[k4], Sb[4 * kh + k4], q); }
                    __builtin_amdgcn_sched_barrier(0);
                }
#pragma unroll
                for (int reg = 0; reg < 16; ++reg) { vn[it][reg] -= a[reg]; o[it][reg] = __expf(G[32 * it + CR(reg)]) * q[reg]; }
                __builtin_amdgcn_sched_barrier(0);
            }
            bf16x8 vb[2][2]; vb[0][0] = pack_step<0>(vn[0]); vb[0][1] = pack_step<1>(vn[0]); vb[1][0] = pack_step<0>(vn[1]); vb[1][1] = pack_step<1>(vn[1]);
            { bf16x8 sf[2][3];
#pragma unroll
              for (int s = 0; s < 2; ++s) { sf[s][0] = lds_perm(SC + 16 * s); sf[s][1] = lds_perm(SC + 32 * LD64 + 16 * s); sf[s][2] = lds_perm(SC + 32 * LD64 + 32 + 16 * s); }
              __builtin_amdgcn_sched_barrier(0);
#pragma unroll
              for (int s = 0; s < 2; ++s) { o[0] = MFMA32(sf[s][0], vb[0][s], o[0]); o[1] = MFMA32(sf[s][1], vb[0][s], o[1]); o[1] = MFMA32(sf[s][2], vb[1][s], o[1]); } }
            const float gl = __expf(G[63 - 4 * h]);
#pragma unroll
            for (int dp = 0; dp < 2; ++dp) {
                bf16x8 kf[2][2][2];
#pragma unroll
                for (int e = 0; e < 2; ++e)
#pragma unroll
                    for (int it = 0; it < 2; ++it)
#pragma unroll
                        for (int s = 0; s < 2; ++s) kf[e][it][s] = lds_perm(KT + 32 * (2 * dp + e) * LD64 + 32 * it + 16 * s);
                S[2 * dp] = S[2 * dp] * gl; S[2 * dp + 1] = S[2 * dp + 1] * gl;
                __builtin_amdgcn_sched_barrier(0);
#pragma unroll
                for (int it = 0; it < 2; ++it)
#pragma unroll
                    for (int s = 0; s < 2; ++s) { S[2 * dp] = MFMA32(kf[0][it][s], vb[it][s], S[2 * dp]); S[2 * dp + 1] = MFMA32(kf[1][it][s], vb[it][s], S[2 * dp + 1]); }
                __builtin_amdgcn_sched_barrier(0);
            }
#pragma unroll
            for (int it = 0; it < 2; ++it)
#pragma unroll
                for (int reg = 0; reg < 16; ++reg) stu<float>(Oc, lo_o, (32 * it + CR(reg)) * 1536 * 4, o[it][reg]);
            if (c + 1 < NCH) { const float* U = Ug + (size_t)(c + 1) * 8192;
#pragma unroll
                for (int it = 0; it < 2; ++it)
#pragma unroll
                    for (int reg = 0; reg < 16; ++reg) vn[it][reg] = ldu<float>(U, lo_u, (32 * it + CR(reg)) * 128 * 4); }
            __syncthreads();
        }
        float* so = C.out + O_PGDN + ((size_t)(l * 4 + b) * 4 + hh) * 128 * 128;
        const unsigned lo_s = (unsigned)(4 * h * 128 + dv0 + r) * 4u;
#pragma unroll
        for (int dt = 0; dt < 4; ++dt)
#pragma unroll
            for (int reg = 0; reg < 16; ++reg) stu<float>(so, lo_s, (32 * dt + CR(reg)) * 128 * 4, S[dt][reg]);
    }
}

constexpr int LB_Q = 0, LB_K = 64 * LD128 * 2, LB_KT = 2 * 64 * LD128 * 2, LB_SIZE = LB_KT + 128 * LD64 * 2, LV_VT = 2 * LB_SIZE, LV_VD = LV_VT + 128 * LD64 * 2, LV_G = LV_VD + 128 * LD64 * 2, LV_END = LV_G + 2 * 2 * 2 * 256;
static_assert(LV_END <= MISC_OFF, "LA walker LDS");
template <bool SSD> DI void la_walk_wg(const Ctx& C0, int l, int wg  ) {
    Ctx C = C0; C.tid = (int)threadIdx.x; C.lane = C.tid & 63; C.lds = lds_base(); asm volatile("" : "+v"(C.tid), "+v"(C.lane), "+v"(C.lds), "+s"(C.a), "+s"(C.ws), "+s"(C.out));
    const int lane = C.lane, r = lane & 31, h = lane >> 5, wave = C.wave;
    const bool walker = wave < 4;
    const int b = wg >> 2, grp = (wg >> 1) & 1, pair = wg & 1, hA = SSD ? grp * 4 + pair * 2 : (wg & 3);
    if (!walker) {
        const size_t ig = SSD ? (size_t)(b * 2 + grp) * 32 : (size_t)wg * 32, ihA = SSD ? (size_t)(b * 8 + hA) * 32 : (size_t)wg * 32;
        const bf16* Qg = SSD ? WSP(bf16, WS_SQ) + ig * 8192 : WSP(bf16, WS_RQ) + ig * 8192; const bf16* Kg = SSD ? WSP(bf16, WS_SK) + ig * 8192 : WSP(bf16, WS_RK) + ig * 8192;
        const bf16* KTg = SSD ? WSP(bf16, WS_SKT) + ig * 8192 : WSP(bf16, WS_RKT) + ig * 8192;
        const bf16* VTg = SSD ? WSP(bf16, WS_SVT) + ihA * 4096 : WSP(bf16, WS_RVT) + ihA * 8192; const bf16* VDg = SSD ? WSP(bf16, WS_SVD) + ihA * 4096 : WSP(bf16, WS_RVD) + ihA * 8192;
        const float* Gg = SSD ? WSP(float, WS_SG) + ihA * 64 : WSP(float, WS_RG) + ihA * 64; const float* DTg = SSD ? WSP(float, WS_SDT) + ihA * 64 : WSP(float, WS_RDT) + ihA * 64;
        v4u q[4], k[4], kt[4], vt[4], vd[4]; float gv = 0.f, dv = 0.f;
#define LA_LOAD_QK(cn) do { ldg_chunks<4>(q, Qg + (size_t)(cn) * 8192, t2); ldg_chunks<4>(k, Kg + (size_t)(cn) * 8192, t2); ldg_chunks<4>(kt, KTg + (size_t)(cn) * 8192, t2); \
            if (t2 < 128) { const int hd2 = t2 >> 6, j = t2 & 63; const bool ok = (hd2 == 0 || SSD); gv = ok ? Gg[(size_t)hd2 * 32 * 64 + (size_t)(cn) * 64 + j] : 0.f; dv = ok ? DTg[(size_t)hd2 * 32 * 64 + (size_t)(cn) * 64 + j] : 0.f; } } while (0)
#define LA_STORE_QK(cn) do { LAS unsigned char* Bn = C.lds + ((cn) & 1) * LB_SIZE; \
            sts_chunks<4, 128, LD128>(q, (LAS bf16*)(Bn + LB_Q), t2); sts_chunks<4, 128, LD128>(k, (LAS bf16*)(Bn + LB_K), t2); sts_chunks<4, 64, LD64>(kt, (LAS bf16*)(Bn + LB_KT), t2); \
            if (t2 < 128) { LAS float* Gn = (LAS float*)(C.lds + LV_G) + ((cn) & 1) * 128; Gn[t2] = gv; Gn[256 + t2] = dv; } } while (0)
#define LA_LOAD_V(cn) do { if (SSD) { ldg_chunks<2>(*(v4u(*)[2])&vt[0], VTg + (size_t)(cn) * 4096, t2); ldg_chunks<2>(*(v4u(*)[2])&vt[2], VTg + (size_t)32 * 4096 + (size_t)(cn) * 4096, t2); \
                                       ldg_chunks<2>(*(v4u(*)[2])&vd[0], VDg + (size_t)(cn) * 4096, t2); ldg_chunks<2>(*(v4u(*)[2])&vd[2], VDg + (size_t)32 * 4096 + (size_t)(cn) * 4096, t2); } \
            else { ldg_chunks<4>(vt, VTg + (size_t)(cn) * 8192, t2); ldg_chunks<4>(vd, VDg + (size_t)(cn) * 8192, t2); } } while (0)
#define LA_STORE_V() do { if (SSD) { sts_chunks<2, 64, LD64>(*(const v4u(*)[2])&vt[0], (LAS bf16*)(C.lds + LV_VT), t2); sts_chunks<2, 64, LD64>(*(const v4u(*)[2])&vt[2], (LAS bf16*)(C.lds + LV_VT) + 64 * LD64, t2); \
                                      sts_chunks<2, 64, LD64>(*(const v4u(*)[2])&vd[0], (LAS bf16*)(C.lds + LV_VD), t2); sts_chunks<2, 64, LD64>(*(const v4u(*)[2])&vd[2], (LAS bf16*)(C.lds + LV_VD) + 64 * LD64, t2); } \
            else { sts_chunks<4, 64, LD64>(vt, (LAS bf16*)(C.lds + LV_VT), t2); sts_chunks<4, 64, LD64>(vd, (LAS bf16*)(C.lds + LV_VD), t2); } } while (0)
        v4u* Pv = WSP(v4u, WS_MIX) + (size_t)((SSD ? 16 : 0) + wg) * 32 * 768;
#define LA_COMPUTE_P(cn) do { const int lw = wave - 4; if (lw < 3) { const LAS unsigned char* Bn = C.lds + ((cn) & 1) * LB_SIZE; \
            const LAS bf16* Kp = (const LAS bf16*)(Bn + LB_K) + r * LD128 + 8 * h + (lw == 2 ? 32 * LD128 : 0); const LAS bf16* Qp = (const LAS bf16*)(Bn + LB_Q) + r * LD128 + 8 * h + (lw == 0 ? 0 : 32 * LD128); \
            bf16x8 kf[8], qf[8];                              \
            _Pragma("unroll") for (int ks = 0; ks < 8; ++ks) { kf[ks] = lds_nat(Kp + 16 * ks); qf[ks] = lds_nat(Qp + 16 * ks); } \
            f32x16 sc = zero16(); \
            _Pragma("unroll") for (int ks = 0; ks < 8; ++ks) sc = MFMA32(kf[ks], qf[ks], sc); \
            _Pragma("unroll") for (int hd2 = 0; hd2 < (SSD ? 2 : 1); ++hd2) { const LAS float* Gh = (const LAS float*)(C.lds + LV_G) + ((cn) & 1) * 128 + hd2 * 64; const LAS float* DTh = Gh + 256; \
                const float Gi = Gh[(lw == 0 ? 0 : 32) + r]; f32x16 tt; \
                _Pragma("unroll") for (int reg = 0; reg < 16; ++reg) { const int j0 = CR(reg) + 4 * h, jj = (lw == 2 ? 32 : 0) + j0; const float v = sc[reg] * DTh[jj] * __expf(Gi - Gh[jj]); tt[reg] = (lw == 1 || r >= j0) ? v : 0.f; } \
                v4u* dst = Pv + ((size_t)(cn) * 2 + hd2) * 384 + (size_t)lw * 128 + lane; \
                dst[0] = __builtin_bit_cast(v4u, pack_step<0>(tt)); dst[64] = __builtin_bit_cast(v4u, pack_step<1>(tt)); } } } while (0)
        { int t2 = C.tid - 256; asm volatile("" : "+v"(t2));
          LA_LOAD_QK(0); LA_LOAD_V(0); LA_STORE_QK(0); LA_STORE_V(); LA_LOAD_QK(1); LA_LOAD_V(1); }
        __syncthreads();
        LA_COMPUTE_P(0); asm volatile("s_waitcnt vmcnt(0)" ::: "memory");
        __syncthreads();
#pragma unroll 1
        for (int c = 0; c < NCH; ++c) {
            int t2 = C.tid - 256; asm volatile("" : "+v"(t2));
            if (c + 1 < NCH) LA_STORE_QK(c + 1);
            if (c + 2 < NCH) LA_LOAD_QK(c + 2);
            __syncthreads();
            if (c + 1 < NCH) { LA_COMPUTE_P(c + 1); }
            asm volatile("s_waitcnt vmcnt(0)" ::: "memory");
            __syncthreads();
            if (c + 1 < NCH) LA_STORE_V();
            if (c + 2 < NCH) LA_LOAD_V(c + 2);
        }
#undef LA_LOAD_QK
#undef LA_STORE_QK
#undef LA_LOAD_V
#undef LA_STORE_V
#undef LA_COMPUTE_P
    } else {
        f32x16 S[4];
#pragma unroll
        for (int i = 0; i < 4; ++i) S[i] = zero16();
        const int hd = SSD ? (wave >> 1) & 1 : 0;
        const int ocol = SSD ? 512 + (hA + hd) * 64 + 32 * (wave & 1) : 1024 + hA * 128 + 32 * wave;
        const unsigned lo_o = (unsigned)(4 * h * 1536 + ocol + r) * 4u;
        const v4u* Pv = WSP(v4u, WS_MIX) + (size_t)((SSD ? 16 : 0) + wg) * 32 * 768;
        __syncthreads();
        __syncthreads();
#pragma unroll 1
        for (int c = 0; c < NCH; ++c) {
            LAS unsigned char* B = C.lds + (c & 1) * LB_SIZE;
            const LAS float* G = (const LAS float*)(C.lds + LV_G) + (c & 1) * 128 + hd * 64; const LAS float* DT = G + 256;
            v4u pp[6];
#pragma unroll
            for (int th = 0; th < 6; ++th) pp[th] = Pv[((size_t)c * 2 + hd) * 384 + th * 64 + lane];
            f32x16 q0 = zero16(), q1 = zero16();
            {
                const LAS bf16* Qp = (const LAS bf16*)(B + LB_Q) + r * LD128 + 4 * h;
                bf16x8 Sb[8];
#pragma unroll
                for (int dt = 0; dt < 4; ++dt) { Sb[2 * dt] = pack_step<0>(S[dt]); Sb[2 * dt + 1] = pack_step<1>(S[dt]); }
                bf16x8 qa[8], qb[8];
#pragma unroll
                for (int ks = 0; ks < 8; ++ks) { qa[ks] = lds_perm(Qp + 16 * ks); qb[ks] = lds_perm(Qp + 32 * LD128 + 16 * ks); }
                __builtin_amdgcn_sched_barrier(0);
#pragma unroll
                for (int ks = 0; ks < 8; ++ks) { q0 = MFMA32(qa[ks], Sb[ks], q0); q1 = MFMA32(qb[ks], Sb[ks], q1); }
                __builtin_amdgcn_sched_barrier(0);
#pragma unroll
                for (int reg = 0; reg < 16; ++reg) { q0[reg] *= __expf(G[CR(reg) + 4 * h]); q1[reg] *= __expf(G[32 + CR(reg) + 4 * h]); }
            }
            __syncthreads();
            {
                const LAS bf16* KT = (const LAS bf16*)(B + LB_KT) + r * LD64 + 8 * h;
                const LAS bf16* VTp = (const LAS bf16*)(C.lds + LV_VT) + (32 * wave + r) * LD64 + 4 * h; const LAS bf16* VDn = (const LAS bf16*)(C.lds + LV_VD) + (32 * wave + r) * LD64 + 8 * h;
                float* Oc = WSP(float, WS_O) + (size_t)(b * SEQ + 64 * c) * 1536;
                f32x16 o0 = q0, o1 = q1;
                { const bf16x8 p00a = __builtin_bit_cast(bf16x8, pp[0]), p00b = __builtin_bit_cast(bf16x8, pp[1]), p01a = __builtin_bit_cast(bf16x8, pp[2]), p01b = __builtin_bit_cast(bf16x8, pp[3]), p11a = __builtin_bit_cast(bf16x8, pp[4]), p11b = __builtin_bit_cast(bf16x8, pp[5]);
                  const bf16x8 v00 = lds_perm(VTp), v01 = lds_perm(VTp + 16), v10 = lds_perm(VTp + 32), v11 = lds_perm(VTp + 48);
                  o0 = MFMA32(p00a, v00, o0); o0 = MFMA32(p00b, v01, o0);
                  o1 = MFMA32(p01a, v00, o1); o1 = MFMA32(p01b, v01, o1); o1 = MFMA32(p11a, v10, o1); o1 = MFMA32(p11b, v11, o1); }
                __builtin_amdgcn_sched_barrier(0);
                const float gl = __expf(G[63]);
                { const bf16x8 d0 = lds_nat(VDn), d1 = lds_nat(VDn + 16), d2 = lds_nat(VDn + 32), d3 = lds_nat(VDn + 48);
#pragma unroll
                  for (int dp = 0; dp < 2; ++dp) {
                    bf16x8 kf[2][4];
#pragma unroll
                    for (int e = 0; e < 2; ++e)
#pragma unroll
                        for (int s4 = 0; s4 < 4; ++s4) kf[e][s4] = lds_nat(KT + 32 * (2 * dp + e) * LD64 + 16 * s4);
                    S[2 * dp] = S[2 * dp] * gl; S[2 * dp + 1] = S[2 * dp + 1] * gl;
                    __builtin_amdgcn_sched_barrier(0);
                    S[2 * dp] = MFMA32(kf[0][0], d0, S[2 * dp]); S[2 * dp + 1] = MFMA32(kf[1][0], d0, S[2 * dp + 1]); S[2 * dp] = MFMA32(kf[0][1], d1, S[2 * dp]); S[2 * dp + 1] = MFMA32(kf[1][1], d1, S[2 * dp + 1]);
                    S[2 * dp] = MFMA32(kf[0][2], d2, S[2 * dp]); S[2 * dp + 1] = MFMA32(kf[1][2], d2, S[2 * dp + 1]); S[2 * dp] = MFMA32(kf[0][3], d3, S[2 * dp]); S[2 * dp + 1] = MFMA32(kf[1][3], d3, S[2 * dp + 1]);
                    __builtin_amdgcn_sched_barrier(0); } }
#pragma unroll
                for (int reg = 0; reg < 16; ++reg) { stu<float>(Oc, lo_o, CR(reg) * 1536 * 4, o0[reg]); stu<float>(Oc, lo_o, (32 + CR(reg)) * 1536 * 4, o1[reg]); }
            }
            __syncthreads();
        }
        constexpr int DVH = SSD ? 64 : 128;
        float* so = SSD ? C.out + O_PSSD + ((size_t)(l * 4 + b) * 8 + hA + hd) * 128 * 64 : C.out + O_PRET + ((size_t)(l * 4 + b) * 4 + hA) * 128 * 128;
        const int scol = SSD ? 32 * (wave & 1) : 32 * wave;
        const unsigned lo_s = (unsigned)(4 * h * DVH + scol + r) * 4u;
#pragma unroll
        for (int dt = 0; dt < 4; ++dt)
#pragma unroll
            for (int reg = 0; reg < 16; ++reg) stu<float>(so, lo_s, (32 * dt + CR(reg)) * DVH * 4, S[dt][reg]);
    }
}

constexpr int NWALK_WG = 48;
DI void walk_phase(const Ctx& C, int l, int part = 3) {
#if OLD_DIST
    {
        const bool is_walker = (C.wave == 0 && C.vcu < 192);
        if (is_walker) { int wi = C.vcu; asm volatile("" : "+s"(wi)); if (wi < 64) gdn_walk(C, l, wi); else if (wi < 128) ret_walk(C, l, wi - 64); else ssd_walk(C, l, wi - 128); return; }
        int oz = 0; asm volatile("" : "+s"(oz));
        const int nwalk_before = C.vcu < 192 ? C.vcu + 1 : 192;
        const int gw = C.vcu * NWAVES + C.wave - nwalk_before + oz, NGW = C.G * NWAVES - 192;
        constexpr int N_GS = SB * 4, N_RS = SB * 4, N_SS = SB * 8, N_S5W = 4 * 8 * 32, N_S5S = (SB / 4) * 32, TOT = N_GS + N_RS + N_SS + N_S5W + N_S5S;
        for (int it = gw; it < TOT; it += NGW) {
            int r = it;
            if (r < N_GS) { gdn_sample_item(C, l, r); continue; } r -= N_GS;
            if (r < N_RS) { ret_sample_item(C, l, r); continue; } r -= N_RS;
            if (r < N_SS) { ssd_sample_item(C, l, r); continue; } r -= N_SS;
            if (r < N_S5W) { s5_walk_item(C, l, r); continue; } r -= N_S5W;
            s5_sample_item(C, l, r);
        }
        return;
    }
#endif
    const int bxw = (int)blockIdx.x;
    if (bxw < NWALK_WG) {
        if (!(part & 1)) return;
        int wi = bxw; asm volatile("" : "+s"(wi));
        if ((part & 4) && wi >= 16) return;
        if ((part & 8) && wi < 16) return;
        if (wi < 16) { if (OLD_WALK & 1) { if (C.wave < 4) gdn_walk(C, l, wi * 4 + C.wave); } else gdn_walk_wg(C, l, wi); }
        else if (wi < 32) { if (OLD_WALK & 2) { if (C.wave < 4) ret_walk(C, l, (wi - 16) * 4 + C.wave); } else la_walk_wg<false>(C, l, wi - 16); }
        else { if (OLD_WALK & 4) { if (C.wave < 4) { const int g2 = wi - 32, bb = g2 >> 2, hA = ((g2 >> 1) & 1) * 4 + (g2 & 1) * 2; ssd_walk(C, l, ((bb * 8 + hA + (C.wave >> 1)) * 2) + (C.wave & 1)); } } else la_walk_wg<true>(C, l, wi - 32); }
        return;
    }
    if (!(part & 2)) return;
    int oz = 0; asm volatile("" : "+s"(oz));
    const int gw = (bxw - NWALK_WG) * NWAVES + C.wave + oz, NGW = (C.G - NWALK_WG) * NWAVES;
    constexpr int N_GS = SB * 4, N_RS = SB * 4, N_SS = SB * 8, N_S5W = 4 * 8 * 32, N_S5S = (SB / 4) * 32, N_SMALL = N_GS + N_RS + N_SS + N_S5S;
    if (NGW > N_S5W + 64 && (C.G - NWALK_WG) * 5 >= N_S5W) {
        const int wgi = bxw - NWALK_WG;
        if (C.wave < 5) { const int gw5 = wgi * 5 + C.wave + oz; if (gw5 < N_S5W) { s5_walk_item(C, l, gw5); s5_sample_item(C, l, gw5); } return; }
        const int g3 = wgi * 3 + (C.wave - 5) + oz, NG3 = (C.G - NWALK_WG) * 3;
        for (int it = g3; it < N_SMALL - N_S5S; it += NG3) {
            int r = it;
            if (r < N_GS) { gdn_sample_item(C, l, r); continue; } r -= N_GS;
            if (r < N_RS) { ret_sample_item(C, l, r); continue; } r -= N_RS;
            ssd_sample_item(C, l, r);
        }
        return;
    }
    for (int it = gw; it < N_SMALL + N_S5W; it += NGW) {
        int r = it;
        if (r < N_GS) { gdn_sample_item(C, l, r); continue; } r -= N_GS;
        if (r < N_RS) { ret_sample_item(C, l, r); continue; } r -= N_RS;
        if (r < N_SS) { ssd_sample_item(C, l, r); continue; } r -= N_SS;
        if (r < N_S5W) { s5_walk_item(C, l, r); continue; } r -= N_S5W;
        s5_sample_item(C, l, r);
    }
}

DI void post_rows(const Ctx& C0, int l, int wg0  ) {
    Ctx C = C0; C.tid = (int)threadIdx.x; C.lane = C.tid & 63; C.lds = lds_base(); asm volatile("" : "+v"(C.tid), "+v"(C.lane), "+v"(C.lds), "+s"(C.a), "+s"(C.ws), "+s"(C.out));
    int oz = 0; asm volatile("" : "+s"(oz));
    const int bxr = (int)blockIdx.x;
    if (bxr < wg0) return;
    const int gw = (bxr - wg0) * NWAVES + C.wave + oz, NGW = (C.G - wg0) * NWAVES, lane = C.lane;
    const float* O = WSP(float, WS_O); const bf16* P = WSP(bf16, WS_P); bf16* MIX = WSP(bf16, WS_MIX); const bf16* XS = WSP(bf16, WS_XS);
    const float* gnw = INP(I_GNW) + (size_t)l * 128; const float* snw = INP(I_SNW) + (size_t)l * 512; const float* sd = INP(I_SD) + (size_t)l * 8;
    const float* rlw = INP(I_RLW) + (size_t)l * 512; const float* rlb = INP(I_RLB) + (size_t)l * 512;
    for (int row = gw; row < M; row += NGW) {
        const float* o = O + (size_t)row * 1536; const bf16* p = P + (size_t)row * LDP; bf16* mx = MIX + (size_t)row * DM;
        f32x2 og[4], orr[4]; unsigned zg[4], gr[4]; f32x4 os[2]; v2u xw[2], zs[2];
#pragma unroll
        for (int hh = 0; hh < 4; ++hh) { og[hh] = *(const f32x2*)(o + hh * 128 + 2 * lane); zg[hh] = *(const unsigned*)(p + C_GZ + hh * 128 + 2 * lane);
            orr[hh] = *(const f32x2*)(o + 1024 + hh * 128 + 2 * lane); gr[hh] = *(const unsigned*)(p + C_RG + hh * 128 + 2 * lane); }
#pragma unroll
        for (int grp = 0; grp < 2; ++grp) { const int ch = grp * 256 + 4 * lane; os[grp] = *(const f32x4*)(o + 512 + ch); xw[grp] = *(const v2u*)(XS + (size_t)row * 512 + ch); zs[grp] = *(const v2u*)(p + C_CZ + ch); }
#pragma unroll
        for (int hh = 0; hh < 4; ++hh) {
            const f32x2 v = og[hh]; const float rs = rsqrtf(wave_sum(v.x * v.x + v.y * v.y) * (1.f / 128.f) + EPS);
            const unsigned zw = zg[hh]; const f32x2 w = *(const f32x2*)(gnw + 2 * lane);
            *(unsigned*)(mx + 512 + hh * 128 + 2 * lane) = pk2(v.x * rs * w.x * siluf(pg8::bf_lo(zw)), v.y * rs * w.y * siluf(pg8::bf_hi(zw)));
        }
#pragma unroll
        for (int grp = 0; grp < 2; ++grp) {
            const int ch = grp * 256 + 4 * lane; const f32x4 y = os[grp]; const v2u xv = xw[grp]; const v2u zw = zs[grp];
            const float D = sd[ch >> 6];
            f32x4 t; t[0] = (y[0] + pg8::bf_lo(xv.x) * D) * siluf(pg8::bf_lo(zw.x)); t[1] = (y[1] + pg8::bf_hi(xv.x) * D) * siluf(pg8::bf_hi(zw.x));
            t[2] = (y[2] + pg8::bf_lo(xv.y) * D) * siluf(pg8::bf_lo(zw.y)); t[3] = (y[3] + pg8::bf_hi(xv.y) * D) * siluf(pg8::bf_hi(zw.y));
            const float rs = rsqrtf(wave_sum((t[0] * t[0] + t[1] * t[1]) + (t[2] * t[2] + t[3] * t[3])) * (1.f / 256.f) + EPS); const f32x4 w = *(const f32x4*)(snw + ch);
            v2u ow; ow.x = pk2(t[0] * rs * w[0], t[1] * rs * w[1]); ow.y = pk2(t[2] * rs * w[2], t[3] * rs * w[3]); *(v2u*)(mx + 1024 + ch) = ow;
        }
#pragma unroll
        for (int hh = 0; hh < 4; ++hh) {
            const int ch = hh * 128 + 2 * lane; const f32x2 v = orr[hh]; const float mu = wave_sum(v.x + v.y) * (1.f / 128.f);
            const float d0 = v.x - mu, d1 = v.y - mu; const float rs = rsqrtf(wave_sum(d0 * d0 + d1 * d1) * (1.f / 128.f) + EPS);
            const unsigned gwd = gr[hh]; const f32x2 w = *(const f32x2*)(rlw + ch), bb = *(const f32x2*)(rlb + ch);
            *(unsigned*)(mx + 1536 + ch) = pk2((d0 * rs * w.x + bb.x) * siluf(pg8::bf_lo(gwd)), (d1 * rs * w.y + bb.y) * siluf(pg8::bf_hi(gwd)));
        }
    }
}
DI void final_rows(const Ctx& C0) {
    Ctx C = C0; C.tid = (int)threadIdx.x; C.lane = C.tid & 63; C.lds = lds_base(); asm volatile("" : "+v"(C.tid), "+v"(C.lane), "+v"(C.lds), "+s"(C.a), "+s"(C.ws), "+s"(C.out));
    const int gw = C.vcu * NWAVES + C.wave, NGW = C.G * NWAVES, lane = C.lane;
    const bf16* XB = WSP(bf16, WS_XB); const ull* ssq = WSP(ull, SSQ_OFF) + (size_t)6 * M; const float* nf = INP(I_NFIN);
    for (int row0 = gw; row0 < MP; row0 += 2 * NGW) {
        v2u hw[2][8]; float rs[2];
#pragma unroll
        for (int r = 0; r < 2; ++r) { const int row = row0 + r * NGW; rs[r] = pg8::rs_from_ssq(ssq, (row < MP ? row : row0) + (int)vzero());
#pragma unroll
            for (int j = 0; j < 8; ++j) hw[r][j] = *(const v2u*)(XB + (size_t)(row < MP ? row : row0) * DM + 256 * j + 4 * lane); }
#pragma unroll
        for (int r = 0; r < 2; ++r) { const int row = row0 + r * NGW; if (row < MP) {
#pragma unroll
            for (int j = 0; j < 8; ++j) { const f32x4 w = *(const f32x4*)(nf + 256 * j + 4 * lane);
                f32x4 v; v[0] = pg8::bf_lo(hw[r][j].x); v[1] = pg8::bf_hi(hw[r][j].x); v[2] = pg8::bf_lo(hw[r][j].y); v[3] = pg8::bf_hi(hw[r][j].y); __builtin_nontemporal_store(v * rs[r] * w, (f32x4*)(C.out + (size_t)row * DM + 256 * j + 4 * lane)); } } }
    }
}

typedef _Float16 f16x4 __attribute__((ext_vector_type(4)));
DI f32x4 ld_h4(const unsigned short* p) { const f16x4 h = *(const f16x4*)p; return __builtin_convertvector(h, f32x4); }
DI void sample_reduce(const Ctx& C0, int mode, int NS, const float* base  , ull* ssq_out, const ull* ssq_in, bf16* XO, int wg0, int nwg, unsigned* flag) {
    Ctx C = C0; C.tid = (int)threadIdx.x; C.lane = C.tid & 63; C.lds = lds_base(); asm volatile("" : "+v"(C.tid), "+v"(C.lane), "+v"(C.lds), "+s"(C.a), "+s"(C.ws), "+s"(C.out));
    int oz = 0; asm volatile("" : "+s"(oz));
    const int gw = ((int)blockIdx.x - wg0) * NWAVES + C.wave + oz, NGW = nwg * NWAVES, lane = C.lane;
    const unsigned short* SL = WSP(unsigned short, WS_O); float* H = WSP(float, WS_H); const bf16* PP = WSP(bf16, WS_PP);
    for (int rr = gw; rr < MS; rr += NGW) {
        const int row = MP + rr; float ss = 0.f;
        const float rs = mode ? pg8::rs_from_ssq(ssq_in, row + (int)vzero()) : 1.f;
#pragma unroll 2
        for (int j = 0; j < 8; ++j) { const int col = 256 * j + 4 * lane;
            f32x4 a = {0.f, 0.f, 0.f, 0.f};
            for (int sl = 0; sl < NS; ++sl) a += ld_h4(SL + ((size_t)sl * 512 + rr) * 2048 + col);
            f32x4 o;
            if (mode == 0) { o = *(const f32x4*)(base + (size_t)rr * DM + col) + a; }
            else { const f32x4 hv = *(const f32x4*)(H + (size_t)row * DM + col); const v2u pw = *(const v2u*)(PP + (size_t)row * DM + col); a = a * rs;
                o[0] = hv[0] + sigm(a[0]) * pg8::bf_lo(pw.x); o[1] = hv[1] + sigm(a[1]) * pg8::bf_hi(pw.x); o[2] = hv[2] + sigm(a[2]) * pg8::bf_lo(pw.y); o[3] = hv[3] + sigm(a[3]) * pg8::bf_hi(pw.y); }
            *(f32x4*)(H + (size_t)row * DM + col) = o;
            ss += (o[0] * o[0] + o[1] * o[1]) + (o[2] * o[2] + o[3] * o[3]);
            v2u x; x.x = pk2(o[0], o[1]); x.y = pk2(o[2], o[3]); *(v2u*)(XO + (size_t)row * DM + col) = x;
        }
        ss = wave_sum(ss);
        if (lane == 0) ssq_out[row] = (ull)(ss * pg8::SSQ_SCALE + 0.5f);
    }
    asm volatile("s_waitcnt vmcnt(0)" ::: "memory"); __syncthreads();
    if (C.tid == 0) { __builtin_amdgcn_fence(__ATOMIC_RELEASE, "agent"); asm volatile("s_waitcnt vmcnt(0)" ::: "memory"); (void)__hip_atomic_fetch_add(flag, 1u, __ATOMIC_RELAXED, __HIP_MEMORY_SCOPE_AGENT); }
}
DI void sample_final(const Ctx& C0, const ull* ssq_in) {
    Ctx C = C0; C.tid = (int)threadIdx.x; C.lane = C.tid & 63; C.lds = lds_base(); asm volatile("" : "+v"(C.tid), "+v"(C.lane), "+v"(C.lds), "+s"(C.a), "+s"(C.ws), "+s"(C.out));
    int oz = 0; asm volatile("" : "+s"(oz));
    const int gw = C.vcu * NWAVES + C.wave + oz, lane = C.lane;
    if (gw >= MS) return;
    const unsigned short* SL = WSP(unsigned short, WS_O); const float* H = WSP(float, WS_H); const bf16* PP = WSP(bf16, WS_PP); const float* nf = INP(I_NFIN);
    const int rr = gw, row = MP + rr; float ss = 0.f;
    const float rs = pg8::rs_from_ssq(ssq_in, row + (int)vzero());
    f32x4 ov[8];
#pragma unroll
    for (int j = 0; j < 8; ++j) { const int col = 256 * j + 4 * lane;
        f32x4 a = {0.f, 0.f, 0.f, 0.f};
#pragma unroll
        for (int sl = 0; sl < 8; ++sl) a += ld_h4(SL + ((size_t)sl * 512 + rr) * 2048 + col);
        const f32x4 hv = *(const f32x4*)(H + (size_t)row * DM + col); const v2u pw = *(const v2u*)(PP + (size_t)row * DM + col); a = a * rs;
        f32x4 o; o[0] = hv[0] + sigm(a[0]) * pg8::bf_lo(pw.x); o[1] = hv[1] + sigm(a[1]) * pg8::bf_hi(pw.x); o[2] = hv[2] + sigm(a[2]) * pg8::bf_lo(pw.y); o[3] = hv[3] + sigm(a[3]) * pg8::bf_hi(pw.y);
        ss += (o[0] * o[0] + o[1] * o[1]) + (o[2] * o[2] + o[3] * o[3]); ov[j] = o; }
    ss = wave_sum(ss);
    const float rf = rsqrtf((float)(ull)(ss * pg8::SSQ_SCALE + 0.5f) * (1.0f / (pg8::SSQ_SCALE * 2048.0f)) + 1e-6f);
#pragma unroll
    for (int j = 0; j < 8; ++j) { const f32x4 w = *(const f32x4*)(nf + 256 * j + 4 * lane); __builtin_nontemporal_store(ov[j] * rf * w, (f32x4*)(C.out + (size_t)row * DM + 256 * j + 4 * lane)); }
}

#ifndef DUP_PHASE
#define DUP_PHASE -1
#endif
#ifndef EN_P0
#define EN_P0 1
#endif
#ifndef EN_PREP
#define EN_PREP 31
#endif
#ifndef EN_WALK
#define EN_WALK 255
#endif
#ifndef EN_POST
#define EN_POST 1
#endif
#ifndef EN_GLU
#define EN_GLU 1
#endif
#ifndef EN_PPG
#define EN_PPG 1
#endif
#ifndef EN_GEMM
#define EN_GEMM 63
#endif
__global__ void __launch_bounds__(NWAVES * 64, 2) hybrid_fwd(Args args) {
    extern __shared__ __attribute__((aligned(16))) unsigned char lds[];
    Ctx C;
    C.lds = (LAS unsigned char*)lds; C.ws = args.ws; C.out = args.out; C.a = (const CAS Args*)__builtin_amdgcn_kernarg_segment_ptr();
    C.tid = threadIdx.x; C.lane = C.tid & 63; C.wave = __builtin_amdgcn_readfirstlane(C.tid >> 6);
    C.G = gridDim.x; { const int bx = blockIdx.x; C.vcu = (C.G % 8 == 0) ? (bx % 8) * (C.G / 8) + bx / 8 : bx; }
    volatile LAS unsigned* MISC = (volatile LAS unsigned*)(C.lds + MISC_OFF);
    for (int u = C.tid; u < (LDS_BYTES - MISC_OFF) / 4; u += NWAVES * 64) ((LAS unsigned*)(C.lds + MISC_OFF))[u] = 0u;
    __syncthreads();
    XcdBarrier bar; bar.bar = (unsigned*)(C.ws) + CW_BAR; bar.x = 0; bar.st = nullptr;
    if (!MK_PER_PHASE) bar = xcd_barrier_post((unsigned*)(C.ws) + CW_BAR, MISC + 8);
    const int lo = args.ph_lo, hi = args.ph_hi;
#define IN(k) (lo <= (k) && (k) < hi)
#define SEAM(k) do { if (IN(k) && IN((k) + 1)) { xcd_barrier(bar); if (DUP_PHASE == 10) xcd_barrier(bar); } } while (0)
    const int bx = (int)blockIdx.x;

    if (EN_P0 && IN(0)) { p0_prologue(C); if (DUP_PHASE == 0) { xcd_barrier(bar); p0_prologue(C); } } SEAM(0);
#pragma unroll 1
    for (int l = 0; l < 2; ++l) {
        const int pb = 1 + 8 * l;
        if ((EN_GEMM & 1) && IN(pb + 0)) {
            unsigned char* wsq = C.ws; const CAS Args* ap = C.a; int bxq = bx, Gq = C.G; asm volatile("" : "+s"(wsq), "+s"(ap), "+s"(bxq), "+s"(Gq)); unsigned char* wl = wsq + WS_W + (size_t)l * WL_BYTES; ull* ssq = (ull*)(wsq + SSQ_OFF);
            if (l > 0 && bxq >= 192) sample_reduce(C, 1, 8, nullptr, ssq + (size_t)(3 * l) * M, ssq + (size_t)(3 * l - 1) * M, (bf16*)(wsq + WS_XB), 192, 64, (unsigned*)wsq + CW_DEP + 64 * (3 * l - 1));
            pg8::Gemm g{(const pg8::bf16_t*)(wsq + WS_XB), (const pg8::bf16_t*)(wl + WO_IN), M, NINP, DM, DM}; pg8::StaticOrder S; S.init(M, NINP, Gq, bxq);
            if (l > 0) { S.dflag = (const unsigned*)wsq + CW_DEP + 64 * (3 * l - 1); S.dtarget = 64; S.dpm = 32; }
            pg8::EpiProj E{(pg8::bf16_t*)(wsq + WS_P), (float*)(wsq + WS_PS), ssq + (size_t)(3 * l) * M};
// ... 99 lines not shown
```

Baseline: 2.690 ms.

## Batch global loads ahead of use across prologue, tiles, epilogues and reductions

Several independent changes hoist and batch global memory loads so they are in flight before being consumed. The weight-transpose prologue software-pipelines its items, the chunk-tile loaders issue all three raw loads before any conv/LDS writes, and the GLU epilogue and sample reduction prefetch their operands. The linear-attention P matrix now stays in LDS instead of going through a workspace round trip, some vmcnt waits are removed, the MFMA accumulation is split into two chains, and the small-task scheduling is restructured. The cost is higher register pressure, which may lower occupancy, and the LDS reuse and removed waits risk races.

```diff
diff --git a/kernel.hip b/kernel.hip
--- a/kernel.hip
+++ b/kernel.hip
@@ -106,19 +106,27 @@
     const bf16_t* Y; bf16_t* MIX; const float* bglu;
     __device__ __forceinline__ void operator()(const f32x4 (&acc)[2][2][4][2], const Unit& u, int wr, int wc, int fr, int fq) const {
         const int row0 = u.pm * BM + wr * 64 + fr;
-#pragma unroll
-        for (int ai = 0; ai < 2; ++ai)
+        f32x4 b0[2], b1[2];
+#pragma unroll
+        for (int bj = 0; bj < 2; ++bj) { const int c0 = u.pn * BM + bj * HALF + wc * 32 + 8 * fq; b0[bj] = *(const f32x4*)(bglu + c0); b1[bj] = *(const f32x4*)(bglu + c0 + 4); }
+#pragma unroll
+        for (int ai = 0; ai < 2; ++ai) {
+            u32x4 yw[4][2];
+#pragma unroll
+            for (int m = 0; m < 4; ++m)
+#pragma unroll
+                for (int bj = 0; bj < 2; ++bj) yw[m][bj] = *(const u32x4*)(Y + (size_t)(row0 + ai * HALF + m * 16) * 512 + u.pn * BM + bj * HALF + wc * 32 + 8 * fq);
 #pragma unroll
             for (int m = 0; m < 4; ++m) {
                 const int row = row0 + ai * HALF + m * 16;
 #pragma unroll
-                for (int bj = 0; bj < 2; ++bj) { const int c0 = u.pn * BM + bj * HALF + wc * 32 + 8 * fq;
-                    const u32x4 yw = *(const u32x4*)(Y + (size_t)row * 512 + c0); const f32x4 b0 = *(const f32x4*)(bglu + c0), b1 = *(const f32x4*)(bglu + c0 + 4);
-                    const f32x4 v0 = acc[ai][bj][m][0] + b0, v1 = acc[ai][bj][m][1] + b1;
-                    u32x4 w; w.x = cvt_pk_bf16(bf_lo(yw.x) * sigm(v0[0]), bf_hi(yw.x) * sigm(v0[1])); w.y = cvt_pk_bf16(bf_lo(yw.y) * sigm(v0[2]), bf_hi(yw.y) * sigm(v0[3]));
-                    w.z = cvt_pk_bf16(bf_lo(yw.z) * sigm(v1[0]), bf_hi(yw.z) * sigm(v1[1])); w.w = cvt_pk_bf16(bf_lo(yw.w) * sigm(v1[2]), bf_hi(yw.w) * sigm(v1[3]));
+                for (int bj = 0; bj < 2; ++bj) { const int c0 = u.pn * BM + bj * HALF + wc * 32 + 8 * fq; const u32x4 y = yw[m][bj];
+                    const f32x4 v0 = acc[ai][bj][m][0] + b0[bj], v1 = acc[ai][bj][m][1] + b1[bj];
+                    u32x4 w; w.x = cvt_pk_bf16(bf_lo(y.x) * sigm(v0[0]), bf_hi(y.x) * sigm(v0[1])); w.y = cvt_pk_bf16(bf_lo(y.y) * sigm(v0[2]), bf_hi(y.y) * sigm(v0[3]));
+                    w.z = cvt_pk_bf16(bf_lo(y.z) * sigm(v1[0]), bf_hi(y.z) * sigm(v1[1])); w.w = cvt_pk_bf16(bf_lo(y.w) * sigm(v1[2]), bf_hi(y.w) * sigm(v1[3]));
                     *(u32x4*)(MIX + (size_t)row * 2048 + c0) = w; }
             }
+        }
     }
 };
 struct EpiPlain {
@@ -565,22 +573,39 @@
     }
     { const int pn = n >> 8, x = n & 255; return (x >> 7) * FF + pn * 128 + (x & 127); }
 }
-template <int MAP, bool KS = false> DI void p0_transpose_item(const float* W, int K, int Nsrc, int Ndst, bf16* WT, LAS float* scr, int item, int lane, const float* ks = nullptr) {
-    const int nblk = Ndst / 32, kb = item / nblk, nb = item % nblk, k0 = 64 * kb, n0 = 32 * nb;
-    const int sc = col_map<MAP>(n0 + (lane & 31));
-    float v[32];
-    const float* src = W + (size_t)(k0 + (lane >> 5)) * Nsrc + (sc >= 0 ? sc : 0);
-#pragma unroll
-    for (int i = 0; i < 32; ++i) v[i] = __builtin_nontemporal_load(src + (size_t)(2 * i) * Nsrc);
-#pragma unroll
-    for (int i = 0; i < 32; ++i) scr[(2 * i + (lane >> 5)) * 33 + (lane & 31)] = sc >= 0 ? v[i] : 0.f;
+struct TItem { const float* src; size_t pitch; bf16* dst; const float* ks; int K; int ok; };
+DI TItem p0_item_setup(const Ctx& C, int it, int lane) {
+    constexpr int NI_IN = (DM / 64) * (NINP / 32), NI_OUT = (DM / 64) * (DM / 32), NI_FI = (DM / 64) * (2 * FF / 32), NI_FO = (FF / 64) * (DM / 32), NI_PG = NI_OUT, NI_PP = (PLE / 64) * (DM / 32), NI_GLU = (512 / 64) * (512 / 32);
+    constexpr int PER_LAYER = NI_IN + NI_OUT + NI_FI + NI_FO + NI_PG + NI_PP + NI_GLU;
+    const int l = it / PER_LAYER; int r = it % PER_LAYER; unsigned char* wl = C.ws + WS_W + (size_t)l * WL_BYTES;
+    const float* W; int K, Nsrc, Ndst, map = 0; bf16* WT; const float* ks = nullptr;
+    if (r < NI_IN) { W = INP(I_WIN) + (size_t)l * DM * NIN_SRC; K = DM; Nsrc = NIN_SRC; Ndst = NINP; WT = (bf16*)(wl + WO_IN); map = 1; ks = INP(I_NMIX) + (size_t)l * DM; }
+    else if ((r -= NI_IN) < NI_OUT) { W = INP(I_WOUT) + (size_t)l * DM * DM; K = DM; Nsrc = DM; Ndst = DM; WT = (bf16*)(wl + WO_OUT); }
+    else if ((r -= NI_OUT) < NI_FI) { W = INP(I_WFI) + (size_t)l * DM * 2 * FF; K = DM; Nsrc = 2 * FF; Ndst = 2 * FF; WT = (bf16*)(wl + WO_FI); map = 2; ks = INP(I_NFFN) + (size_t)l * DM; }
+    else if ((r -= NI_FI) < NI_FO) { W = INP(I_WFO) + (size_t)l * FF * DM; K = FF; Nsrc = DM; Ndst = DM; WT = (bf16*)(wl + WO_FO); }
+    else if ((r -= NI_FO) < NI_PG) { W = INP(I_WPG) + (size_t)l * DM * DM; K = DM; Nsrc = DM; Ndst = DM; WT = (bf16*)(wl + WO_PG); ks = INP(I_NPLE) + (size_t)l * DM; }
+    else if ((r -= NI_PG) < NI_PP) { W = INP(I_WPP) + (size_t)l * PLE * DM; K = PLE; Nsrc = DM; Ndst = DM; WT = (bf16*)(wl + WO_PP); }
+    else { r -= NI_PP; W = INP(I_S5WG) + (size_t)l * 512 * 512; K = 512; Nsrc = 512; Ndst = 512; WT = (bf16*)(wl + WO_GLU); }
+    const int nblk = Ndst / 32, kb = r / nblk, nb = r % nblk, k0 = 64 * kb, n0 = 32 * nb, n = n0 + (lane & 31);
+    const int sc = map == 1 ? col_map<1>(n) : map == 2 ? col_map<2>(n) : n;
+    TItem t; t.src = W + (size_t)(k0 + (lane >> 5)) * Nsrc + (sc >= 0 ? sc : 0); t.pitch = (size_t)2 * Nsrc; t.ok = sc >= 0;
+    t.dst = WT + (size_t)(n0 + (lane >> 3)) * K + k0 + 8 * (lane & 7); t.K = K; t.ks = ks ? ks + k0 + 8 * (lane & 7) : nullptr;
+    return t;
+}
+DI void p0_item_load(const TItem& t, float (&v)[32]) {
+#pragma unroll
+    for (int i = 0; i < 32; ++i) v[i] = __builtin_nontemporal_load(t.src + (size_t)i * t.pitch);
+}
+DI void p0_item_finish(const TItem& t, const float (&v)[32], LAS float* scr, int lane) {
+#pragma unroll
+    for (int i = 0; i < 32; ++i) scr[(2 * i + (lane >> 5)) * 33 + (lane & 31)] = t.ok ? v[i] : 0.f;
     LDS_WAIT(); asm volatile("" ::: "memory");
     const int c = lane & 7;
-    f32x4 k0v = {1.f, 1.f, 1.f, 1.f}, k1v = k0v; if constexpr (KS) { k0v = *(const f32x4*)(ks + k0 + 8 * c); k1v = *(const f32x4*)(ks + k0 + 8 * c + 4); }
+    f32x4 k0v = {1.f, 1.f, 1.f, 1.f}, k1v = k0v; if (t.ks) { k0v = *(const f32x4*)(t.ks); k1v = *(const f32x4*)(t.ks + 4); }
 #pragma unroll
     for (int j = 0; j < 4; ++j) { const int n = (lane >> 3) + 8 * j; const LAS float* s = scr + (8 * c) * 33 + n;
         v4u o; o.x = pk2(s[0 * 33] * k0v[0], s[1 * 33] * k0v[1]); o.y = pk2(s[2 * 33] * k0v[2], s[3 * 33] * k0v[3]); o.z = pk2(s[4 * 33] * k1v[0], s[5 * 33] * k1v[1]); o.w = pk2(s[6 * 33] * k1v[2], s[7 * 33] * k1v[3]);
-        *(GAS v4u*)(WT + (size_t)(n0 + n) * K + k0 + 8 * c) = o; }
+        *(GAS v4u*)(t.dst + (size_t)(8 * j) * t.K) = o; }
     LDS_WAIT(); asm volatile("" ::: "memory");
 }
 DI void p0_prologue(const Ctx& C0) {
@@ -589,31 +614,47 @@
     const int gw = C.vcu * NWAVES + C.wave, NGW = C.G * NWAVES, lane = C.lane;
     constexpr int NI_IN = (DM / 64) * (NINP / 32), NI_OUT = (DM / 64) * (DM / 32), NI_FI = (DM / 64) * (2 * FF / 32), NI_FO = (FF / 64) * (DM / 32), NI_PG = NI_OUT, NI_PP = (PLE / 64) * (DM / 32), NI_GLU = (512 / 64) * (512 / 32);
     constexpr int PER_LAYER = NI_IN + NI_OUT + NI_FI + NI_FO + NI_PG + NI_PP + NI_GLU;
-    for (int it = gw; it < 2 * PER_LAYER; it += NGW) {
-        const int l = it / PER_LAYER; int r = it % PER_LAYER; unsigned char* wl = C.ws + WS_W + (size_t)l * WL_BYTES;
-        if (r < NI_IN) { p0_transpose_item<1, true>(INP(I_WIN) + (size_t)l * DM * NIN_SRC, DM, NIN_SRC, NINP, (bf16*)(wl + WO_IN), scr, r, lane, INP(I_NMIX) + (size_t)l * DM); continue; } r -= NI_IN;
-        if (r < NI_OUT) { p0_transpose_item<0>(INP(I_WOUT) + (size_t)l * DM * DM, DM, DM, DM, (bf16*)(wl + WO_OUT), scr, r, lane); continue; } r -= NI_OUT;
-        if (r < NI_FI) { p0_transpose_item<2, true>(INP(I_WFI) + (size_t)l * DM * 2 * FF, DM, 2 * FF, 2 * FF, (bf16*)(wl + WO_FI), scr, r, lane, INP(I_NFFN) + (size_t)l * DM); continue; } r -= NI_FI;
-        if (r < NI_FO) { p0_transpose_item<0>(INP(I_WFO) + (size_t)l * FF * DM, FF, DM, DM, (bf16*)(wl + WO_FO), scr, r, lane); continue; } r -= NI_FO;
-        if (r < NI_PG) { p0_transpose_item<0, true>(INP(I_WPG) + (size_t)l * DM * DM, DM, DM, DM, (bf16*)(wl + WO_PG), scr, r, lane, INP(I_NPLE) + (size_t)l * DM); continue; } r -= NI_PG;
-        if (r < NI_PP) { p0_transpose_item<0>(INP(I_WPP) + (size_t)l * PLE * DM, PLE, DM, DM, (bf16*)(wl + WO_PP), scr, r, lane); continue; } r -= NI_PP;
-        p0_transpose_item<0>(INP(I_S5WG) + (size_t)l * 512 * 512, 512, 512, 512, (bf16*)(wl + WO_GLU), scr, r, lane);
+    if (gw < 2 * PER_LAYER) {
+        TItem cur = p0_item_setup(C, gw, lane); float v[32]; p0_item_load(cur, v);
+#pragma unroll 1
+        for (int it = gw; it < 2 * PER_LAYER; it += NGW) {
+            const bool hn = it + NGW < 2 * PER_LAYER;
+            TItem nxt = cur; float vn[32];
+            if (hn) { nxt = p0_item_setup(C, it + NGW, lane); p0_item_load(nxt, vn); }
+            p0_item_finish(cur, v, scr, lane);
+            cur = nxt;
+#pragma unroll
+            for (int i = 0; i < 32; ++i) v[i] = vn[i];
+        }
     }
     { bf16* XB = WSP(bf16, WS_XB); ull* ssq = WSP(ull, SSQ_OFF);
-      for (int m = gw; m < M; m += NGW) {
-        const float* xrow = m < MP ? INP(I_XP) + (size_t)m * DM : INP(I_XS) + (size_t)(m - MP) * DM;
-        float s = 0.f;
-#pragma unroll
-        for (int j = 0; j < 8; ++j) { const f32x4 v = *(const f32x4*)(xrow + 256 * j + 4 * lane);
-            s += (v[0] * v[0] + v[1] * v[1]) + (v[2] * v[2] + v[3] * v[3]);
-            v2u o; o.x = pk2(v[0], v[1]); o.y = pk2(v[2], v[3]); *(v2u*)(XB + (size_t)m * DM + 256 * j + 4 * lane) = o; }
-        s = wave_sum(s);
-        if (lane == 0) ssq[m] = (ull)(s * pg8::SSQ_SCALE + 0.5f);
+      constexpr int RPW = (M + 2047) / 2048;
+      for (int m0 = gw; m0 < M; m0 += RPW * NGW) {
+        f32x4 xv[RPW][8];
+#pragma unroll
+        for (int r = 0; r < RPW; ++r) { const int m = m0 + r * NGW, mm = m < M ? m : m0; const float* xrow = mm < MP ? INP(I_XP) + (size_t)mm * DM : INP(I_XS) + (size_t)(mm - MP) * DM;
+#pragma unroll
+            for (int j = 0; j < 8; ++j) xv[r][j] = *(const f32x4*)(xrow + 256 * j + 4 * lane); }
+#pragma unroll
+        for (int r = 0; r < RPW; ++r) { const int m = m0 + r * NGW; if (m < M) {
+            float sq = 0.f;
+#pragma unroll
+            for (int j = 0; j < 8; ++j) { const f32x4 v = xv[r][j]; sq += (v[0] * v[0] + v[1] * v[1]) + (v[2] * v[2] + v[3] * v[3]);
+                v2u o; o.x = pk2(v[0], v[1]); o.y = pk2(v[2], v[3]); *(v2u*)(XB + (size_t)m * DM + 256 * j + 4 * lane) = o; }
+            sq = wave_sum(sq);
+            if (lane == 0) ssq[m] = (ull)(sq * pg8::SSQ_SCALE + 0.5f); } }
       } }
     { bf16* PE = WSP(bf16, WS_PEMB);
-      for (int m = gw; m < 2 * M; m += NGW) { const int l = m / M, r = m % M;
-        const float* prow = r < MP ? INP(I_PP) + ((size_t)l * MP + r) * PLE : INP(I_PS) + ((size_t)l * MS + (r - MP)) * PLE;
-        const f32x4 v = *(const f32x4*)(prow + 4 * lane); v2u o; o.x = pk2(v[0], v[1]); o.y = pk2(v[2], v[3]); *(v2u*)(PE + (size_t)m * PLE + 4 * lane) = o; } }
+      constexpr int RPW2 = (2 * M + 2047) / 2048;
+      for (int m0 = gw; m0 < 2 * M; m0 += RPW2 * NGW) {
+        f32x4 pv[RPW2];
+#pragma unroll
+        for (int r = 0; r < RPW2; ++r) { const int m = m0 + r * NGW, mm = m < 2 * M ? m : m0; const int l = mm / M, rr = mm % M;
+            const float* prow = rr < MP ? INP(I_PP) + ((size_t)l * MP + rr) * PLE : INP(I_PS) + ((size_t)l * MS + (rr - MP)) * PLE;
+            pv[r] = *(const f32x4*)(prow + 4 * lane); }
+#pragma unroll
+        for (int r = 0; r < RPW2; ++r) { const int m = m0 + r * NGW; if (m < 2 * M) { const f32x4 v = pv[r]; v2u o; o.x = pk2(v[0], v[1]); o.y = pk2(v[2], v[3]); *(v2u*)(PE + (size_t)m * PLE + 4 * lane) = o; } }
+      } }
     for (int e = gw * 64 + lane; e < 2 * 32 * 64; e += NGW * 64) {
         const int l = e >> 11, gn = e & 2047, g = gn >> 6;
         const double are = INP(I_S5ARE)[(size_t)l * 2048 + gn], aim = INP(I_S5AIM)[(size_t)l * 2048 + gn], step = exp((double)INP(I_S5LS)[l * 32 + g]);
@@ -633,23 +674,30 @@
     }
 }
 
-template <int W, bool CONV> DI void load_tile(const Ctx& C, LAS float* T, int ldt, int row0, bool has_prev, int col0, const float* cw, const float* cb, int ch0, int CW) {
+template <int W> struct TileRaw { bf16 raw[64 / (512 / W) + 3]; float w0, w1, w2, w3, bb; };
+template <int W, bool CONV> DI void load_tile_ld(const Ctx& C, TileRaw<W>& r, int row0, bool has_prev, int col0, const float* cw, const float* cb, int ch0, int CW) {
     const bf16* P = WSP(bf16, WS_P);
     constexpr int NG = 512 / W, TPG = 64 / NG;
     const int ch = C.tid % W, t0 = (C.tid / W) * TPG;
     const bf16* src = P + (size_t)row0 * LDP + col0 + ch;
-    bf16 raw[TPG + 3];
     const bool prev = CONV && (t0 > 0 || has_prev);
 #pragma unroll
-    for (int t = 0; t < TPG + 3; ++t) raw[t] = (t >= 3 || prev) ? src[(long)(t0 + t - 3) * LDP] : (bf16)0;
+    for (int t = 0; t < TPG + 3; ++t) r.raw[t] = (t >= 3 || prev) ? src[(long)(t0 + t - 3) * LDP] : (bf16)0;
+    if (CONV) { r.w0 = cw[ch0 + ch]; r.w1 = cw[CW + ch0 + ch]; r.w2 = cw[2 * CW + ch0 + ch]; r.w3 = cw[3 * CW + ch0 + ch]; r.bb = cb ? cb[ch0 + ch] : 0.f; }
+}
+template <int W, bool CONV> DI void load_tile_fin(const Ctx& C, const TileRaw<W>& r, LAS float* T, int ldt) {
+    constexpr int NG = 512 / W, TPG = 64 / NG;
+    const int ch = C.tid % W, t0 = (C.tid / W) * TPG;
     if (CONV) {
-        const float w0 = cw[ch0 + ch], w1 = cw[CW + ch0 + ch], w2 = cw[2 * CW + ch0 + ch], w3 = cw[3 * CW + ch0 + ch], bb = cb ? cb[ch0 + ch] : 0.f;
-#pragma unroll
-        for (int t = 0; t < TPG; ++t) { const float y = w0 * bf2f(raw[t]) + w1 * bf2f(raw[t + 1]) + w2 * bf2f(raw[t + 2]) + w3 * bf2f(raw[t + 3]) + bb; T[(t0 + t) * ldt + ch] = siluf(y); }
+#pragma unroll
+        for (int t = 0; t < TPG; ++t) { const float y = r.w0 * bf2f(r.raw[t]) + r.w1 * bf2f(r.raw[t + 1]) + r.w2 * bf2f(r.raw[t + 2]) + r.w3 * bf2f(r.raw[t + 3]) + r.bb; T[(t0 + t) * ldt + ch] = siluf(y); }
     } else {
 #pragma unroll
-        for (int t = 0; t < TPG; ++t) T[(t0 + t) * ldt + ch] = bf2f(raw[t + 3]);
-    }
+        for (int t = 0; t < TPG; ++t) T[(t0 + t) * ldt + ch] = bf2f(r.raw[t + 3]);
+    }
+}
+template <int W, bool CONV> DI void load_tile(const Ctx& C, LAS float* T, int ldt, int row0, bool has_prev, int col0, const float* cw, const float* cb, int ch0, int CW) {
+    TileRaw<W> r; load_tile_ld<W, CONV>(C, r, row0, has_prev, col0, cw, cb, ch0, CW); load_tile_fin<W, CONV>(C, r, T, ldt);
 }
 template <int W> DI void write_T(const Ctx& C, bf16* dst  , const LAS float* T, int ldt, const LAS float* rowscale) {
     for (int e = C.tid; e < W * 8; e += 512) { const int d = e % W, c0 = (e / W) * 8;
@@ -676,9 +724,10 @@
     LAS bf16* QB = (LAS bf16*)(C.lds + 99072); LAS bf16* KB = (LAS bf16*)(C.lds + 116480);
     LAS float* SBETA = (LAS float*)(C.lds + 133888); LAS float* SG = (LAS float*)(C.lds + 134144); LAS float* AT = TQ;
     const float* cw = INP(I_GCW) + (size_t)l * 4 * 1536;
-    load_tile<128, true>(C, TQ, 129, row0, c > 0, C_GQ + hh * 128, cw, nullptr, hh * 128, 1536);
-    load_tile<128, true>(C, TK, 129, row0, c > 0, C_GK + hh * 128, cw, nullptr, 512 + hh * 128, 1536);
-    load_tile<128, true>(C, TV, 129, row0, c > 0, C_GV + hh * 128, cw, nullptr, 1024 + hh * 128, 1536);
+    { TileRaw<128> rq, rk, rv;
+      load_tile_ld<128, true>(C, rq, row0, c > 0, C_GQ + hh * 128, cw, nullptr, hh * 128, 1536); load_tile_ld<128, true>(C, rk, row0, c > 0, C_GK + hh * 128, cw, nullptr, 512 + hh * 128, 1536);
+      load_tile_ld<128, true>(C, rv, row0, c > 0, C_GV + hh * 128, cw, nullptr, 1024 + hh * 128, 1536);
+      load_tile_fin<128, true>(C, rq, TQ, 129); load_tile_fin<128, true>(C, rk, TK, 129); load_tile_fin<128, true>(C, rv, TV, 129); }
     if (C.wave == 0) {
         const float* ps = WSP(float, WS_PS) + (size_t)(row0 + lane) * 16;
         const float beta = sigm(ps[hh]); const float g = -__expf(INP(I_GALOG)[l * 4 + hh]) * softplusf(ps[4 + hh] + INP(I_GDTB)[l * 4 + hh]);
@@ -755,9 +804,10 @@
     Ctx C = C0; C.tid = (int)threadIdx.x; C.lane = C.tid & 63; C.lds = lds_base(); asm volatile("" : "+v"(C.tid), "+v"(C.lane), "+v"(C.lds), "+s"(C.a), "+s"(C.ws), "+s"(C.out));
     const int c = item & 31, bh = item >> 5, hh = bh & 3, b = bh >> 2, row0 = b * SEQ + 64 * c, tid = C.tid;
     LAS float* TQ = (LAS float*)(C.lds); LAS float* TK = (LAS float*)(C.lds + 33024); LAS float* TV = (LAS float*)(C.lds + 66048); LAS float* SDEC = (LAS float*)(C.lds + 99072);
-    load_tile<128, false>(C, TQ, 129, row0, false, C_RQ + hh * 128, nullptr, nullptr, 0, 0);
-    load_tile<128, false>(C, TK, 129, row0, false, C_RK + hh * 128, nullptr, nullptr, 0, 0);
-    load_tile<128, false>(C, TV, 129, row0, false, C_RV + hh * 128, nullptr, nullptr, 0, 0);
+    { TileRaw<128> rq, rk, rv;
+      load_tile_ld<128, false>(C, rq, row0, false, C_RQ + hh * 128, nullptr, nullptr, 0, 0); load_tile_ld<128, false>(C, rk, row0, false, C_RK + hh * 128, nullptr, nullptr, 0, 0);
+      load_tile_ld<128, false>(C, rv, row0, false, C_RV + hh * 128, nullptr, nullptr, 0, 0);
+      load_tile_fin<128, false>(C, rq, TQ, 129); load_tile_fin<128, false>(C, rk, TK, 129); load_tile_fin<128, false>(C, rv, TV, 129); }
     const float lg = hh == 0 ? -3.1748698315e-02f : hh == 1 ? -1.5748356968e-02f : hh == 2 ? -7.8431774610e-03f : -3.9138993211e-03f;
     if (tid < 64) { SDEC[tid] = __expf((float)(63 - tid) * lg); WSP(float, WS_RG)[(size_t)item * 64 + tid] = (float)(tid + 1) * lg; WSP(float, WS_RDT)[(size_t)item * 64 + tid] = 1.f; }
     __syncthreads();
@@ -784,8 +834,9 @@
     const int c = item & 31, bg = item >> 5, grp = bg & 1, b = bg >> 1, row0 = b * SEQ + 64 * c;
     LAS float* TB = (LAS float*)(C.lds); LAS float* TC = (LAS float*)(C.lds + 33024);
     const float* cw = INP(I_SCW) + (size_t)l * 4 * 1024; const float* cb = INP(I_SCB) + (size_t)l * 1024;
-    load_tile<128, true>(C, TB, 129, row0, c > 0, C_XBC + 512 + grp * 128, cw, cb, 512 + grp * 128, 1024);
-    load_tile<128, true>(C, TC, 129, row0, c > 0, C_XBC + 768 + grp * 128, cw, cb, 768 + grp * 128, 1024);
+    { TileRaw<128> rb, rc;
+      load_tile_ld<128, true>(C, rb, row0, c > 0, C_XBC + 512 + grp * 128, cw, cb, 512 + grp * 128, 1024); load_tile_ld<128, true>(C, rc, row0, c > 0, C_XBC + 768 + grp * 128, cw, cb, 768 + grp * 128, 1024);
+      load_tile_fin<128, true>(C, rb, TB, 129); load_tile_fin<128, true>(C, rc, TC, 129); }
     __syncthreads();
     write_R<128>(C, WSP(bf16, WS_SQ) + (size_t)item * 8192, TC, 129);
     write_R<128>(C, WSP(bf16, WS_SK) + (size_t)item * 8192, TB, 129);
@@ -795,12 +846,15 @@
     __syncthreads();
 }
 
-DI void ssdh_prep_item(const Ctx& C0, int l, int item) {
+DI void ssdh_ld(const Ctx& C, int l, int item, TileRaw<64>& rx) {
+    const int c = item & 31, bh = item >> 5, hh = bh & 7, b = bh >> 3, row0 = b * SEQ + 64 * c;
+    load_tile_ld<64, true>(C, rx, row0, c > 0, C_XBC + hh * 64, INP(I_SCW) + (size_t)l * 4 * 1024, INP(I_SCB) + (size_t)l * 1024, hh * 64, 1024);
+}
+DI void ssdh_prep_item(const Ctx& C0, int l, int item, TileRaw<64>& rx, int next_item) {
     Ctx C = C0; C.tid = (int)threadIdx.x; C.lane = C.tid & 63; C.lds = lds_base(); asm volatile("" : "+v"(C.tid), "+v"(C.lane), "+v"(C.lds), "+s"(C.a), "+s"(C.ws), "+s"(C.out));
     const int c = item & 31, bh = item >> 5, hh = bh & 7, b = bh >> 3, row0 = b * SEQ + 64 * c, tid = C.tid, lane = C.lane;
     LAS float* TX = (LAS float*)(C.lds); LAS float* SSC = (LAS float*)(C.lds + 16640);
-    const float* cw = INP(I_SCW) + (size_t)l * 4 * 1024; const float* cb = INP(I_SCB) + (size_t)l * 1024;
-    load_tile<64, true>(C, TX, 65, row0, c > 0, C_XBC + hh * 64, cw, cb, hh * 64, 1024);
+    load_tile_fin<64, true>(C, rx, TX, 65);
     if (C.wave == 0) {
         const float dt = softplusf(WSP(float, WS_PS)[(size_t)(row0 + lane) * 16 + 8 + hh] + INP(I_SDTB)[l * 8 + hh]); const float g = -__expf(INP(I_SALOG)[l * 8 + hh]) * dt;
         float Gc = g;
@@ -810,6 +864,7 @@
         SSC[lane] = dt * __expf(Glast - Gc); WSP(float, WS_SG)[(size_t)item * 64 + lane] = Gc; WSP(float, WS_SDT)[(size_t)item * 64 + lane] = dt;
     }
     __syncthreads();
+    if (next_item >= 0) ssdh_ld(C, l, next_item, rx);
     write_T<64>(C, WSP(bf16, WS_SVT) + (size_t)item * 4096, TX, 65, nullptr);
     write_T<64>(C, WSP(bf16, WS_SVD) + (size_t)item * 4096, TX, 65, SSC);
     { bf16* XS = WSP(bf16, WS_XS); for (int e = tid; e < 64 * 64; e += 512) { const int t = e >> 6, p = e & 63; XS[(size_t)(row0 + t) * 512 + hh * 64 + p] = (bf16)f2bf(TX[t * 65 + p]); } }
@@ -866,7 +921,11 @@
         if (it < 512) { for (int q = 0; q < n1; ++q) gdn_prep_item(C, l, it); }
         else if (it < 1024) { for (int q = 0; q < n2; ++q) ret_prep_item(C, l, it - 512); }
         else if (it < 1280) { for (int q = 0; q < n3; ++q) ssdg_prep_item(C, l, it - 1024); }
-        else { for (int q = 0; q < n3; ++q) ssdh_prep_item(C, l, it - 1280); }
+        else {
+            TileRaw<64> rx; { Ctx Cq = C; Cq.tid = (int)threadIdx.x; asm volatile("" : "+v"(Cq.tid)); ssdh_ld(Cq, l, it - 1280, rx); }
+            for (; it < 2304; it += C.G) { const int nx = it + C.G < 2304 ? it + C.G - 1280 : -1; Ctx Cq = C; Cq.tid = (int)threadIdx.x; asm volatile("" : "+v"(Cq.tid)); ssdh_prep_item(Cq, l, it - 1280, rx, nx); }
+            break;
+        }
     }
     const int gw = C.vcu * NWAVES + C.wave + oz, NGW = C.G * NWAVES;
     { int n4 = (DUP_PHASE == 14) ? 2 : 1; asm volatile("" : "+s"(n4));
@@ -1045,8 +1104,12 @@
     const int ch = C.lane & 15, kq = C.lane >> 4;
     f32x4 acc = {0.f, 0.f, 0.f, 0.f}, acc2 = {0.f, 0.f, 0.f, 0.f};
     const LAS float* hp = HS + ch * HS_LD + kq;
-#pragma unroll
-    for (int kk = 0; kk < 32; kk += 2) { acc = __builtin_amdgcn_mfma_f32_16x16x4f32(hp[4 * kk], cq[kk], acc, 0, 0, 0); acc2 = __builtin_amdgcn_mfma_f32_16x16x4f32(hp[4 * kk + 4], cq[kk + 1], acc2, 0, 0, 0); }
+    float hv[32];
+#pragma unroll
+    for (int kk = 0; kk < 32; ++kk) hv[kk] = hp[4 * kk];
+    __builtin_amdgcn_sched_barrier(0);
+#pragma unroll
+    for (int kk = 0; kk < 32; kk += 2) { acc = __builtin_amdgcn_mfma_f32_16x16x4f32(hv[kk], cq[kk], acc, 0, 0, 0); acc2 = __builtin_amdgcn_mfma_f32_16x16x4f32(hv[kk + 1], cq[kk + 1], acc2, 0, 0, 0); }
     acc = acc + acc2;
     const float dv = dvec[ch];
 #pragma unroll
@@ -1110,47 +1173,62 @@
     }
 }
 
-DI void sconv4(const bf16* Prow0, int col, const float* buf  , int CW, int chn, const float* cw, float bias, float* outbuf  , float (&y)[4]) {
-    float x[7];
-    x[0] = buf[chn]; x[1] = buf[CW + chn]; x[2] = buf[2 * CW + chn];
-#pragma unroll
-    for (int t = 0; t < 4; ++t) x[3 + t] = bf2f(Prow0[(size_t)t * LDP + col]);
-    const float w0 = cw[chn], w1 = cw[CW + chn], w2 = cw[2 * CW + chn], w3 = cw[3 * CW + chn];
-#pragma unroll
-    for (int t = 0; t < 4; ++t) y[t] = siluf(w0 * x[t] + w1 * x[t + 1] + w2 * x[t + 2] + w3 * x[t + 3] + bias);
-    if (outbuf) { outbuf[chn] = x[4]; outbuf[CW + chn] = x[5]; outbuf[2 * CW + chn] = x[6]; }
-}
-template <bool GDN> DI void sample_core(const LAS float* QS, const LAS float* KS, const LAS float* VS, const LAS float* AB, int DV, const float* S0, float* S1, float* O  , int lane) {
+struct SC4 { float x[7], w[4], bias; };
+DI void sconv4_ld(SC4& c, const bf16* Prow0, int col, const float* buf  , int CW, int chn, const float* cw, const float* cb  ) {
+    c.x[0] = buf[chn]; c.x[1] = buf[CW + chn]; c.x[2] = buf[2 * CW + chn];
+#pragma unroll
+    for (int t = 0; t < 4; ++t) c.x[3 + t] = bf2f(Prow0[(size_t)t * LDP + col]);
+    c.w[0] = cw[chn]; c.w[1] = cw[CW + chn]; c.w[2] = cw[2 * CW + chn]; c.w[3] = cw[3 * CW + chn]; c.bias = cb ? cb[chn] : 0.f;
+}
+DI void sconv4_fin(const SC4& c, int CW, int chn, float* outbuf  , float (&y)[4]) {
+#pragma unroll
+    for (int t = 0; t < 4; ++t) y[t] = siluf(c.w[0] * c.x[t] + c.w[1] * c.x[t + 1] + c.w[2] * c.x[t + 2] + c.w[3] * c.x[t + 3] + c.bias);
+    if (outbuf) { outbuf[chn] = c.x[4]; outbuf[CW + chn] = c.x[5]; outbuf[2 * CW + chn] = c.x[6]; }
+}
+template <typename T> DI T ldu_nt(const void* ubase, unsigned loff, int cbytes) { return __builtin_nontemporal_load((const T*)((const char*)ubase + cbytes + loff)); }
+template <typename T> DI void stu_nt(void* ubase, unsigned loff, int cbytes, T v) { __builtin_nontemporal_store(v, (T*)((char*)ubase + cbytes + loff)); }
+template <bool GDN, int DV> DI void sample_core_w(const LAS float* QS, const LAS float* KS, const LAS float* VS, const LAS float* AB, const float* S0, float* S1, float* O  , int lane) {
     const int c32 = lane & 31, hf = lane >> 5;
-    for (int pass = 0; pass < DV / 32; ++pass) {
-        const int col = pass * 32 + c32;
-        float s[64];
-#pragma unroll
-        for (int d = 0; d < 64; ++d) s[d] = __builtin_nontemporal_load(S0 + (size_t)(hf * 64 + d) * DV + col);
+    const unsigned lo = (unsigned)((hf * 64) * DV + c32) * 4u;
+#pragma unroll 1
+    for (int pass = 0; pass < DV / 64; ++pass) {
+        const float* S0p; float* S1p;
+        { const unsigned long long a0 = (unsigned long long)(S0 + pass * 64), a1 = (unsigned long long)(S1 + pass * 64);
+          S0p = (const float*)(((unsigned long long)(unsigned)__builtin_amdgcn_readfirstlane((int)(a0 >> 32)) << 32) | (unsigned)__builtin_amdgcn_readfirstlane((int)a0));
+          S1p = (float*)(((unsigned long long)(unsigned)__builtin_amdgcn_readfirstlane((int)(a1 >> 32)) << 32) | (unsigned)__builtin_amdgcn_readfirstlane((int)a1)); }
+        const int colA = pass * 64 + c32, colB = colA + 32;
+        float sA[64], sB[64];
+#pragma unroll
+        for (int d = 0; d < 64; ++d) { sA[d] = ldu_nt<float>(S0p, lo, d * DV * 4); sB[d] = ldu_nt<float>(S0p, lo, d * DV * 4 + 128); }
 #pragma unroll 1
         for (int t = 0; t < 4; ++t) {
             const float a = AB[2 * t], beta = AB[2 * t + 1];
             const LAS float* kp = KS + t * 128 + hf * 64; const LAS float* qp = QS + t * 128 + hf * 64;
-            float cv = VS[t * DV + col];
+            float cvA = VS[t * DV + colA], cvB = VS[t * DV + colB];
             if (GDN) {
-                float kS = 0.f;
-#pragma unroll
-                for (int q = 0; q < 16; ++q) { const f32x4 kv = *(const LAS f32x4*)(kp + 4 * q); kS += (kv[0] * s[4 * q] + kv[1] * s[4 * q + 1]) + (kv[2] * s[4 * q + 2] + kv[3] * s[4 * q + 3]); if ((q & 3) == 3) __builtin_amdgcn_sched_barrier(0); }
-                kS = pg8::xor32_sum(kS);
-                cv = beta * (cv - a * kS);
+                float kA = 0.f, kB = 0.f;
+#pragma unroll
+                for (int q = 0; q < 16; ++q) { const f32x4 kv = *(const LAS f32x4*)(kp + 4 * q);
+                    kA += (kv[0] * sA[4 * q] + kv[1] * sA[4 * q + 1]) + (kv[2] * sA[4 * q + 2] + kv[3] * sA[4 * q + 3]);
+                    kB += (kv[0] * sB[4 * q] + kv[1] * sB[4 * q + 1]) + (kv[2] * sB[4 * q + 2] + kv[3] * sB[4 * q + 3]); if ((q & 3) == 3) __builtin_amdgcn_sched_barrier(0); }
+                kA = pg8::xor32_sum(kA); kB = pg8::xor32_sum(kB);
+                cvA = beta * (cvA - a * kA); cvB = beta * (cvB - a * kB);
             }
-            float o = 0.f;
+            float oA = 0.f, oB = 0.f;
 #pragma unroll
             for (int q = 0; q < 16; ++q) { const f32x4 kv = *(const LAS f32x4*)(kp + 4 * q), qv = *(const LAS f32x4*)(qp + 4 * q);
 #pragma unroll
-                for (int e = 0; e < 4; ++e) { s[4 * q + e] = a * s[4 * q + e] + cv * kv[e]; o += qv[e] * s[4 * q + e]; }
+                for (int e = 0; e < 4; ++e) { sA[4 * q + e] = a * sA[4 * q + e] + cvA * kv[e]; oA += qv[e] * sA[4 * q + e]; sB[4 * q + e] = a * sB[4 * q + e] + cvB * kv[e]; oB += qv[e] * sB[4 * q + e]; }
                 if ((q & 3) == 3) __builtin_amdgcn_sched_barrier(0); }
-            o = pg8::xor32_sum(o);
-            if (hf == 0) O[(size_t)t * 1536 + col] = o;
-        }
-#pragma unroll
-        for (int d = 0; d < 64; ++d) __builtin_nontemporal_store(s[d], S1 + (size_t)(hf * 64 + d) * DV + col);
-    }
+            oA = pg8::xor32_sum(oA); oB = pg8::xor32_sum(oB);
+            if (hf == 0) { O[(size_t)t * 1536 + colA] = oA; O[(size_t)t * 1536 + colB] = oB; }
+        }
+#pragma unroll
+        for (int d = 0; d < 64; ++d) { stu_nt<float>(S1p, lo, d * DV * 4, sA[d]); stu_nt<float>(S1p, lo, d * DV * 4 + 128, sB[d]); }
+    }
+}
+template <bool GDN> DI void sample_core(const LAS float* QS, const LAS float* KS, const LAS float* VS, const LAS float* AB, int DV, const float* S0, float* S1, float* O, int lane) {
+    if (DV == 128) sample_core_w<GDN, 128>(QS, KS, VS, AB, S0, S1, O, lane); else sample_core_w<GDN, 64>(QS, KS, VS, AB, S0, S1, O, lane);
 }
 DI void gdn_sample_item(const Ctx& C0, int l, int item) {
     Ctx C = C0; C.tid = (int)threadIdx.x; C.lane = C.tid & 63; C.lds = lds_base(); asm volatile("" : "+v"(C.tid), "+v"(C.lane), "+v"(C.lds), "+s"(C.a), "+s"(C.ws), "+s"(C.out));
@@ -1158,17 +1236,21 @@
     LAS float* QS = (LAS float*)(C.lds + C.wave * WAVE_LDS); LAS float* KS = QS + 512; LAS float* VS = KS + 512; LAS float* AB = VS + 512;
     const bf16* Prow0 = WSP(bf16, WS_P) + (size_t)row0 * LDP;
     const float* buf = INP(I_SGDNC) + (size_t)(l * SB + b) * 3 * 1536; float* obuf = C.out + O_SGDNC + (size_t)(l * SB + b) * 3 * 1536; const float* cw = INP(I_GCW) + (size_t)l * 4 * 1536;
-    {
-#pragma unroll
-        for (int k = 0; k < 2; ++k) { const int d = k * 64 + lane; float y[4]; sconv4(Prow0, C_GV + hh * 128 + d, buf, 1536, 1024 + hh * 128 + d, cw, 0.f, obuf, y);
-#pragma unroll
-            for (int t = 0; t < 4; ++t) VS[t * 128 + d] = y[t]; }
-    }
+    SC4 cv[6];
+#pragma unroll
+    for (int k = 0; k < 2; ++k) { const int d = k * 64 + lane;
+        sconv4_ld(cv[k], Prow0, C_GV + hh * 128 + d, buf, 1536, 1024 + hh * 128 + d, cw, nullptr);
+        sconv4_ld(cv[2 + k], Prow0, C_GQ + hh * 128 + d, buf, 1536, hh * 128 + d, cw, nullptr);
+        sconv4_ld(cv[4 + k], Prow0, C_GK + hh * 128 + d, buf, 1536, 512 + hh * 128 + d, cw, nullptr); }
+#pragma unroll
+    for (int k = 0; k < 2; ++k) { const int d = k * 64 + lane; float y[4]; sconv4_fin(cv[k], 1536, 1024 + hh * 128 + d, obuf, y);
+#pragma unroll
+        for (int t = 0; t < 4; ++t) VS[t * 128 + d] = y[t]; }
 #pragma unroll
     for (int arr = 0; arr < 2; ++arr) {
         float y0[4], y1[4];
-        sconv4(Prow0, (arr == 0 ? C_GQ : C_GK) + hh * 128 + lane, buf, 1536, arr * 512 + hh * 128 + lane, cw, 0.f, obuf, y0);
-        sconv4(Prow0, (arr == 0 ? C_GQ : C_GK) + hh * 128 + 64 + lane, buf, 1536, arr * 512 + hh * 128 + 64 + lane, cw, 0.f, obuf, y1);
+        sconv4_fin(cv[2 + 2 * arr], 1536, arr * 512 + hh * 128 + lane, obuf, y0);
+        sconv4_fin(cv[3 + 2 * arr], 1536, arr * 512 + hh * 128 + 64 + lane, obuf, y1);
         LAS float* dst = arr == 0 ? QS : KS;
 #pragma unroll
         for (int t = 0; t < 4; ++t) { const float sc = rsqrtf(wave_sum(y0[t] * y0[t] + y1[t] * y1[t]) + EPS) * (arr == 0 ? 0.08838834764831845f : 1.f); dst[t * 128 + lane] = y0[t] * sc; dst[t * 128 + 64 + lane] = y1[t] * sc; }
@@ -1185,12 +1267,16 @@
     const int hh = item & 3, b = item >> 2, lane = C.lane, row0 = MP + b * ST;
     LAS float* QS = (LAS float*)(C.lds + C.wave * WAVE_LDS); LAS float* KS = QS + 512; LAS float* VS = KS + 512; LAS float* AB = VS + 512;
     const bf16* Prow0 = WSP(bf16, WS_P) + (size_t)row0 * LDP; const float* ROT = WSP(float, WS_ROT) + (size_t)2048 * 64 * 2;
-#pragma unroll
-    for (int t = 0; t < 4; ++t) { const f32x2 cs = *(const f32x2*)(ROT + ((size_t)t * 64 + lane) * 2); const bf16* pr = Prow0 + (size_t)t * LDP + hh * 128;
-        const float q1 = bf2f(pr[C_RQ + lane]), q2 = bf2f(pr[C_RQ + 64 + lane]), k1 = bf2f(pr[C_RK + lane]), k2 = bf2f(pr[C_RK + 64 + lane]);
+    f32x2 csr[4]; bf16 rw[4][6];
+#pragma unroll
+    for (int t = 0; t < 4; ++t) { csr[t] = *(const f32x2*)(ROT + ((size_t)t * 64 + lane) * 2); const bf16* pr = Prow0 + (size_t)t * LDP + hh * 128;
+        rw[t][0] = pr[C_RQ + lane]; rw[t][1] = pr[C_RQ + 64 + lane]; rw[t][2] = pr[C_RK + lane]; rw[t][3] = pr[C_RK + 64 + lane]; rw[t][4] = pr[C_RV + lane]; rw[t][5] = pr[C_RV + 64 + lane]; }
+#pragma unroll
+    for (int t = 0; t < 4; ++t) { const f32x2 cs = csr[t];
+        const float q1 = bf2f(rw[t][0]), q2 = bf2f(rw[t][1]), k1 = bf2f(rw[t][2]), k2 = bf2f(rw[t][3]);
         QS[t * 128 + lane] = q1 * cs.x - q2 * cs.y; QS[t * 128 + 64 + lane] = q1 * cs.y + q2 * cs.x;
         KS[t * 128 + lane] = (k1 * cs.x - k2 * cs.y) * 0.08838834764831845f; KS[t * 128 + 64 + lane] = (k1 * cs.y + k2 * cs.x) * 0.08838834764831845f;
-        VS[t * 128 + lane] = bf2f(pr[C_RV + lane]); VS[t * 128 + 64 + lane] = bf2f(pr[C_RV + 64 + lane]); }
+        VS[t * 128 + lane] = bf2f(rw[t][4]); VS[t * 128 + 64 + lane] = bf2f(rw[t][5]); }
     if (lane < 4) { const float dg = hh == 0 ? 0.96875f : hh == 1 ? 0.984375f : hh == 2 ? 0.9921875f : 0.99609375f;     AB[2 * lane] = dg; AB[2 * lane + 1] = 0.f; }
     LDS_WAIT(); asm volatile("" ::: "memory");
     sample_core<false>(QS, KS, VS, AB, 128, INP(I_SRET) + ((size_t)(l * SB + b) * 4 + hh) * 128 * 128, C.out + O_SRET + ((size_t)(l * SB + b) * 4 + hh) * 128 * 128,
@@ -1205,17 +1291,24 @@
     const float* buf = INP(I_SSSDC) + (size_t)(l * SB + b) * 3 * 1024; float* obuf = C.out + O_SSSDC + (size_t)(l * SB + b) * 3 * 1024;
     const float* cw = INP(I_SCW) + (size_t)l * 4 * 1024; const float* cb = INP(I_SCB) + (size_t)l * 1024;
     float* ob_bc = (hh & 3) == 0 ? obuf : nullptr;
+    SC4 cv[5];
+#pragma unroll
+    for (int k = 0; k < 4; ++k) { const int arr = k >> 1, n = (k & 1) * 64 + lane, chn = 512 + arr * 256 + grp * 128 + n; sconv4_ld(cv[k], Prow0, C_XBC + chn, buf, 1024, chn, cw, cb); }
+    sconv4_ld(cv[4], Prow0, C_XBC + hh * 64 + lane, buf, 1024, hh * 64 + lane, cw, cb);
+    float dtr[4];
+#pragma unroll
+    for (int t = 0; t < 4; ++t) dtr[t] = WSP(float, WS_PS)[(size_t)(row0 + t) * 16 + 8 + hh + vzero()];
 #pragma unroll
     for (int k = 0; k < 4; ++k) {
         const int arr = k >> 1, n = (k & 1) * 64 + lane, chn = 512 + arr * 256 + grp * 128 + n;
-        float y[4]; sconv4(Prow0, C_XBC + chn, buf, 1024, chn, cw, cb[chn], ob_bc, y);
+        float y[4]; sconv4_fin(cv[k], 1024, chn, ob_bc, y);
         LAS float* dst = arr == 0 ? BS : CS;
 #pragma unroll
         for (int t = 0; t < 4; ++t) dst[t * 128 + n] = y[t];
     }
-    { float xs[4]; const int chn = hh * 64 + lane; sconv4(Prow0, C_XBC + chn, buf, 1024, chn, cw, cb[chn], obuf, xs);
-#pragma unroll
-      for (int t = 0; t < 4; ++t) { const float dt = softplusf(WSP(float, WS_PS)[(size_t)(row0 + t) * 16 + 8 + hh + vzero()] + INP(I_SDTB)[l * 8 + hh]);
+    { float xs[4]; const int chn = hh * 64 + lane; sconv4_fin(cv[4], 1024, chn, obuf, xs);
+#pragma unroll
+      for (int t = 0; t < 4; ++t) { const float dt = softplusf(dtr[t] + INP(I_SDTB)[l * 8 + hh]);
           VS[t * 64 + lane] = xs[t] * dt; WSP(bf16, WS_XS)[(size_t)(row0 + t) * 512 + hh * 64 + lane] = (bf16)f2bf(xs[t]);
           if (lane == 0) { AB[2 * t] = __expf(-__expf(INP(I_SALOG)[l * 8 + hh]) * dt); AB[2 * t + 1] = 0.f; } } }
     LDS_WAIT(); asm volatile("" ::: "memory");
@@ -1353,6 +1446,7 @@
     const bool walker = wave < 4;
     const int b = wg >> 2, grp = (wg >> 1) & 1, pair = wg & 1, hA = SSD ? grp * 4 + pair * 2 : (wg & 3);
     if (!walker) {
+        __builtin_amdgcn_s_setprio(3);
         const size_t ig = SSD ? (size_t)(b * 2 + grp) * 32 : (size_t)wg * 32, ihA = SSD ? (size_t)(b * 8 + hA) * 32 : (size_t)wg * 32;
         const bf16* Qg = SSD ? WSP(bf16, WS_SQ) + ig * 8192 : WSP(bf16, WS_RQ) + ig * 8192; const bf16* Kg = SSD ? WSP(bf16, WS_SK) + ig * 8192 : WSP(bf16, WS_RK) + ig * 8192;
         const bf16* KTg = SSD ? WSP(bf16, WS_SKT) + ig * 8192 : WSP(bf16, WS_RKT) + ig * 8192;
@@ -1362,7 +1456,7 @@
 #define LA_LOAD_QK(cn) do { ldg_chunks<4>(q, Qg + (size_t)(cn) * 8192, t2); ldg_chunks<4>(k, Kg + (size_t)(cn) * 8192, t2); ldg_chunks<4>(kt, KTg + (size_t)(cn) * 8192, t2); \
             if (t2 < 128) { const int hd2 = t2 >> 6, j = t2 & 63; const bool ok = (hd2 == 0 || SSD); gv = ok ? Gg[(size_t)hd2 * 32 * 64 + (size_t)(cn) * 64 + j] : 0.f; dv = ok ? DTg[(size_t)hd2 * 32 * 64 + (size_t)(cn) * 64 + j] : 0.f; } } while (0)
 #define LA_STORE_QK(cn) do { LAS unsigned char* Bn = C.lds + ((cn) & 1) * LB_SIZE; \
-            sts_chunks<4, 128, LD128>(q, (LAS bf16*)(Bn + LB_Q), t2); sts_chunks<4, 128, LD128>(k, (LAS bf16*)(Bn + LB_K), t2); sts_chunks<4, 64, LD64>(kt, (LAS bf16*)(Bn + LB_KT), t2); \
+            sts_chunks<4, 128, LD128>(q, (LAS bf16*)(Bn + LB_Q), t2); sts_chunks<4, 128, LD128>(k, (LAS bf16*)(C.lds + LB_K), t2); sts_chunks<4, 64, LD64>(kt, (LAS bf16*)(Bn + LB_KT), t2); \
             if (t2 < 128) { LAS float* Gn = (LAS float*)(C.lds + LV_G) + ((cn) & 1) * 128; Gn[t2] = gv; Gn[256 + t2] = dv; } } while (0)
 #define LA_LOAD_V(cn) do { if (SSD) { ldg_chunks<2>(*(v4u(*)[2])&vt[0], VTg + (size_t)(cn) * 4096, t2); ldg_chunks<2>(*(v4u(*)[2])&vt[2], VTg + (size_t)32 * 4096 + (size_t)(cn) * 4096, t2); \
                                        ldg_chunks<2>(*(v4u(*)[2])&vd[0], VDg + (size_t)(cn) * 4096, t2); ldg_chunks<2>(*(v4u(*)[2])&vd[2], VDg + (size_t)32 * 4096 + (size_t)(cn) * 4096, t2); } \
@@ -1370,22 +1464,22 @@
 #define LA_STORE_V() do { if (SSD) { sts_chunks<2, 64, LD64>(*(const v4u(*)[2])&vt[0], (LAS bf16*)(C.lds + LV_VT), t2); sts_chunks<2, 64, LD64>(*(const v4u(*)[2])&vt[2], (LAS bf16*)(C.lds + LV_VT) + 64 * LD64, t2); \
                                       sts_chunks<2, 64, LD64>(*(const v4u(*)[2])&vd[0], (LAS bf16*)(C.lds + LV_VD), t2); sts_chunks<2, 64, LD64>(*(const v4u(*)[2])&vd[2], (LAS bf16*)(C.lds + LV_VD) + 64 * LD64, t2); } \
             else { sts_chunks<4, 64, LD64>(vt, (LAS bf16*)(C.lds + LV_VT), t2); sts_chunks<4, 64, LD64>(vd, (LAS bf16*)(C.lds + LV_VD), t2); } } while (0)
-        v4u* Pv = WSP(v4u, WS_MIX) + (size_t)((SSD ? 16 : 0) + wg) * 32 * 768;
 #define LA_COMPUTE_P(cn) do { const int lw = wave - 4; if (lw < 3) { const LAS unsigned char* Bn = C.lds + ((cn) & 1) * LB_SIZE; \
-            const LAS bf16* Kp = (const LAS bf16*)(Bn + LB_K) + r * LD128 + 8 * h + (lw == 2 ? 32 * LD128 : 0); const LAS bf16* Qp = (const LAS bf16*)(Bn + LB_Q) + r * LD128 + 8 * h + (lw == 0 ? 0 : 32 * LD128); \
+            const LAS bf16* Kp = (const LAS bf16*)(C.lds + LB_K) + r * LD128 + 8 * h + (lw == 2 ? 32 * LD128 : 0); const LAS bf16* Qp = (const LAS bf16*)(Bn + LB_Q) + r * LD128 + 8 * h + (lw == 0 ? 0 : 32 * LD128); \
             bf16x8 kf[8], qf[8];                              \
             _Pragma("unroll") for (int ks = 0; ks < 8; ++ks) { kf[ks] = lds_nat(Kp + 16 * ks); qf[ks] = lds_nat(Qp + 16 * ks); } \
-            f32x16 sc = zero16(); \
-            _Pragma("unroll") for (int ks = 0; ks < 8; ++ks) sc = MFMA32(kf[ks], qf[ks], sc); \
+            f32x16 sc = zero16(), sc2 = zero16();             \
+            _Pragma("unroll") for (int ks = 0; ks < 8; ks += 2) { sc = MFMA32(kf[ks], qf[ks], sc); sc2 = MFMA32(kf[ks + 1], qf[ks + 1], sc2); } \
+            sc = sc + sc2; \
             _Pragma("unroll") for (int hd2 = 0; hd2 < (SSD ? 2 : 1); ++hd2) { const LAS float* Gh = (const LAS float*)(C.lds + LV_G) + ((cn) & 1) * 128 + hd2 * 64; const LAS float* DTh = Gh + 256; \
                 const float Gi = Gh[(lw == 0 ? 0 : 32) + r]; f32x16 tt; \
                 _Pragma("unroll") for (int reg = 0; reg < 16; ++reg) { const int j0 = CR(reg) + 4 * h, jj = (lw == 2 ? 32 : 0) + j0; const float v = sc[reg] * DTh[jj] * __expf(Gi - Gh[jj]); tt[reg] = (lw == 1 || r >= j0) ? v : 0.f; } \
-                v4u* dst = Pv + ((size_t)(cn) * 2 + hd2) * 384 + (size_t)lw * 128 + lane; \
+                LAS v4u* dst = (LAS v4u*)(C.lds + LB_SIZE + LB_K) + hd2 * 384 + lw * 128 + lane; \
                 dst[0] = __builtin_bit_cast(v4u, pack_step<0>(tt)); dst[64] = __builtin_bit_cast(v4u, pack_step<1>(tt)); } } } while (0)
         { int t2 = C.tid - 256; asm volatile("" : "+v"(t2));
           LA_LOAD_QK(0); LA_LOAD_V(0); LA_STORE_QK(0); LA_STORE_V(); LA_LOAD_QK(1); LA_LOAD_V(1); }
         __syncthreads();
-        LA_COMPUTE_P(0); asm volatile("s_waitcnt vmcnt(0)" ::: "memory");
+        LA_COMPUTE_P(0);
         __syncthreads();
 #pragma unroll 1
         for (int c = 0; c < NCH; ++c) {
@@ -1394,11 +1488,11 @@
             if (c + 2 < NCH) LA_LOAD_QK(c + 2);
             __syncthreads();
             if (c + 1 < NCH) { LA_COMPUTE_P(c + 1); }
-            asm volatile("s_waitcnt vmcnt(0)" ::: "memory");
             __syncthreads();
             if (c + 1 < NCH) LA_STORE_V();
             if (c + 2 < NCH) LA_LOAD_V(c + 2);
         }
+        __builtin_amdgcn_s_setprio(0);
 #undef LA_LOAD_QK
 #undef LA_STORE_QK
 #undef LA_LOAD_V
@@ -1411,7 +1505,7 @@
         const int hd = SSD ? (wave >> 1) & 1 : 0;
         const int ocol = SSD ? 512 + (hA + hd) * 64 + 32 * (wave & 1) : 1024 + hA * 128 + 32 * wave;
         const unsigned lo_o = (unsigned)(4 * h * 1536 + ocol + r) * 4u;
-        const v4u* Pv = WSP(v4u, WS_MIX) + (size_t)((SSD ? 16 : 0) + wg) * 32 * 768;
+        const LAS v4u* PL = (const LAS v4u*)(C.lds + LB_SIZE + LB_K) + hd * 384 + lane;
         __syncthreads();
         __syncthreads();
 #pragma unroll 1
@@ -1420,7 +1514,7 @@
             const LAS float* G = (const LAS float*)(C.lds + LV_G) + (c & 1) * 128 + hd * 64; const LAS float* DT = G + 256;
             v4u pp[6];
 #pragma unroll
-            for (int th = 0; th < 6; ++th) pp[th] = Pv[((size_t)c * 2 + hd) * 384 + th * 64 + lane];
+            for (int th = 0; th < 6; ++th) pp[th] = PL[th * 64];
             f32x16 q0 = zero16(), q1 = zero16();
             {
                 const LAS bf16* Qp = (const LAS bf16*)(B + LB_Q) + r * LD128 + 4 * h;
@@ -1514,15 +1608,17 @@
     int oz = 0; asm volatile("" : "+s"(oz));
     const int gw = (bxw - NWALK_WG) * NWAVES + C.wave + oz, NGW = (C.G - NWALK_WG) * NWAVES;
     constexpr int N_GS = SB * 4, N_RS = SB * 4, N_SS = SB * 8, N_S5W = 4 * 8 * 32, N_S5S = (SB / 4) * 32, N_SMALL = N_GS + N_RS + N_SS + N_S5S;
-    if (NGW > N_S5W + 64 && (C.G - NWALK_WG) * 5 >= N_S5W) {
-        const int wgi = bxw - NWALK_WG;
-        if (C.wave < 5) { const int gw5 = wgi * 5 + C.wave + oz; if (gw5 < N_S5W) { s5_walk_item(C, l, gw5); s5_sample_item(C, l, gw5); } return; }
-        const int g3 = wgi * 3 + (C.wave - 5) + oz, NG3 = (C.G - NWALK_WG) * 3;
-        for (int it = g3; it < N_SMALL - N_S5S; it += NG3) {
-            int r = it;
-            if (r < N_GS) { gdn_sample_item(C, l, r); continue; } r -= N_GS;
-            if (r < N_RS) { ret_sample_item(C, l, r); continue; } r -= N_RS;
-            ssd_sample_item(C, l, r);
+    if (NGW > N_S5W + 64) {
+        constexpr int NX = 0;
+        if (gw < N_S5W) { int nr5 = (DUP_PHASE == 6) ? 2 : 1; asm volatile("" : "+s"(nr5)); for (int q = 0; q < nr5; ++q) s5_walk_item(C, l, gw);
+            if (N_S5S == N_S5W) { s5_sample_item(C, l, gw); if (gw < NX) ssd_sample_item(C, l, N_SS - 1 - gw); return; } }
+        const int g2 = gw - N_S5W, NG2 = NGW - N_S5W;
+        for (int it = g2; it < (N_S5S == N_S5W ? N_SMALL - N_S5S - NX : N_SMALL); it += NG2) {
+            int r = it; int nrs = (DUP_PHASE == 7) ? 2 : 1; asm volatile("" : "+s"(nrs));
+            if (r < N_GS) { for (int q = 0; q < nrs; ++q) gdn_sample_item(C, l, r); continue; } r -= N_GS;
+            if (r < N_RS) { for (int q = 0; q < nrs; ++q) ret_sample_item(C, l, r); continue; } r -= N_RS;
+            if (r < N_SS) { for (int q = 0; q < nrs; ++q) ssd_sample_item(C, l, r); continue; } r -= N_SS;
+            s5_sample_item(C, l, r);
         }
         return;
     }
@@ -1605,14 +1701,25 @@
     for (int rr = gw; rr < MS; rr += NGW) {
         const int row = MP + rr; float ss = 0.f;
         const float rs = mode ? pg8::rs_from_ssq(ssq_in, row + (int)vzero()) : 1.f;
-#pragma unroll 2
+        f32x4 a[8];
+#pragma unroll
+        for (int j = 0; j < 8; ++j) a[j] = (f32x4){0.f, 0.f, 0.f, 0.f};
+#pragma unroll 4
+        for (int sl = 0; sl < NS; ++sl) {
+#pragma unroll
+            for (int j = 0; j < 8; ++j) a[j] += ld_h4(SL + ((size_t)sl * 512 + rr) * 2048 + 256 * j + 4 * lane);
+        }
+        f32x4 bv[8]; v2u pw[8];
+#pragma unroll
         for (int j = 0; j < 8; ++j) { const int col = 256 * j + 4 * lane;
-            f32x4 a = {0.f, 0.f, 0.f, 0.f};
-            for (int sl = 0; sl < NS; ++sl) a += ld_h4(SL + ((size_t)sl * 512 + rr) * 2048 + col);
+            if (mode == 0) bv[j] = *(const f32x4*)(base + (size_t)rr * DM + col);
+            else { bv[j] = *(const f32x4*)(H + (size_t)row * DM + col); pw[j] = *(const v2u*)(PP + (size_t)row * DM + col); } }
+#pragma unroll
+        for (int j = 0; j < 8; ++j) { const int col = 256 * j + 4 * lane;
             f32x4 o;
-            if (mode == 0) { o = *(const f32x4*)(base + (size_t)rr * DM + col) + a; }
-            else { const f32x4 hv = *(const f32x4*)(H + (size_t)row * DM + col); const v2u pw = *(const v2u*)(PP + (size_t)row * DM + col); a = a * rs;
-                o[0] = hv[0] + sigm(a[0]) * pg8::bf_lo(pw.x); o[1] = hv[1] + sigm(a[1]) * pg8::bf_hi(pw.x); o[2] = hv[2] + sigm(a[2]) * pg8::bf_lo(pw.y); o[3] = hv[3] + sigm(a[3]) * pg8::bf_hi(pw.y); }
+            if (mode == 0) { o = bv[j] + a[j]; }
+            else { const f32x4 hv = bv[j]; const f32x4 g = a[j] * rs;
+                o[0] = hv[0] + sigm(g[0]) * pg8::bf_lo(pw[j].x); o[1] = hv[1] + sigm(g[1]) * pg8::bf_hi(pw[j].x); o[2] = hv[2] + sigm(g[2]) * pg8::bf_lo(pw[j].y); o[3] = hv[3] + sigm(g[3]) * pg8::bf_hi(pw[j].y); }
             *(f32x4*)(H + (size_t)row * DM + col) = o;
             ss += (o[0] * o[0] + o[1] * o[1]) + (o[2] * o[2] + o[3] * o[3]);
             v2u x; x.x = pk2(o[0], o[1]); x.y = pk2(o[2], o[3]); *(v2u*)(XO + (size_t)row * DM + col) = x;
```

After: 2.601 ms. -3.3%, faster.
